# Optimization experiments

Measured on AMD Instinct MI355X. Metric: run time of the kernel, lower is better.

The kernel has to match this reference:

```python
"""One inference step of a hybrid diffusion / flow-matching backbone (4 interleaved layers) for two request groups sharing the same weights.

Layer i uses token mixer (i mod 3): 0 = multi-head latent attention (DeepSeek-V3 style, low-rank KV, decoupled rotary key, QK-norm, 2-D axial rotary on latent tokens); 1 = Conformer convolution module; 2 = bidirectional Mamba-2 SSD (grouped heads, chunked scan). Every layer is followed by a SwiGLU FFN. Every sub-layer: pre-RMSNorm, adaLN shift/scale from SiLU(cond) through a per-layer linear map, gated residual. Context tokens use cond = c_ctx and read only context tokens; latent tokens use cond = c and read cached context + all latent tokens.

Inputs:
  x_prompt  (BATCH, SEQ, D_MODEL)          context tokens of new requests (group i)
  x_sample  (DEC_BATCH, DEC_SEQ, D_MODEL)  noisy latent tokens, grid width GRID_W (group ii)
  cache_ckv (DEC_BATCH, N_MLA, PAST_LEN, KV_LORA)   cached normalised compressed context KV latents
  cache_kpe (DEC_BATCH, N_MLA, PAST_LEN, QK_ROPE)   cached context decoupled rotary keys (no position)
  state_ssm (DEC_BATCH, N_SSD, 2, SSD_HEADS, SSD_HEADDIM, SSD_STATE)  final context scan states (fwd, bwd)
  c (DEC_BATCH, D_MODEL), c_ctx (D_MODEL,) conditioning vectors; then the weights.
Output tuple:
  (y_prompt (BATCH, SEQ, D_MODEL), y_sample (DEC_BATCH, DEC_SEQ, D_MODEL),
   new_ckv (BATCH, N_MLA, SEQ, KV_LORA), new_kpe (BATCH, N_MLA, SEQ, QK_ROPE),
   new_ssm (BATCH, N_SSD, 2, SSD_HEADS, SSD_HEADDIM, SSD_STATE))
"""
import jax, jax.numpy as jnp
from jax import lax
import numpy as np

D_MODEL = 1024
BATCH = 16
SEQ = 256
DEPTH = 4
DEC_BATCH = 4
DEC_SEQ = 1024
PAST_LEN = 256

GRID_W = 64
N_MIXERS = 3
N_MLA = (DEPTH + 2) // N_MIXERS
N_CONV = (DEPTH + 1) // N_MIXERS
N_SSD = DEPTH // N_MIXERS

MLA_HEADS = 16
QK_NOPE = 64
QK_ROPE = 32
QK_DIM = QK_NOPE + QK_ROPE
V_HEAD = 64
Q_LORA = 384
KV_LORA = 256
ROPE_AXIS = QK_ROPE // 2
ROPE_BASE = 10000.0
Q_BLOCK = 128

CONV_WIDTH = 31

SSD_INNER = 2 * D_MODEL
SSD_HEADDIM = 64
SSD_HEADS = SSD_INNER // SSD_HEADDIM
SSD_GROUPS = 4
SSD_STATE = 128
SSD_CONV = 5
SSD_CONV_DIM = SSD_INNER + 2 * SSD_GROUPS * SSD_STATE
SSD_IN_DIM = SSD_INNER + SSD_CONV_DIM + 2 * SSD_HEADS
CHUNK = 128

FFN_HIDDEN = ((8 * D_MODEL + 3 * 256 - 1) // (3 * 256)) * 256
EPS = 1e-6


def rmsnorm(x, g):
    x32 = x.astype(jnp.float32)
    y = x32 * lax.rsqrt(jnp.mean(x32 * x32, axis=-1, keepdims=True) + EPS)
    return (y * g.astype(jnp.float32)).astype(x.dtype)


def layernorm(x, g, b):
    x32 = x.astype(jnp.float32)
    xc = x32 - jnp.mean(x32, axis=-1, keepdims=True)
    y = xc * lax.rsqrt(jnp.mean(xc * xc, axis=-1, keepdims=True) + EPS)
    return (y * g.astype(jnp.float32) + b.astype(jnp.float32)).astype(x.dtype)


def adaln(cond, w, b):
    return jnp.split(jax.nn.silu(cond) @ w + b, 6, axis=-1)


def modulate(h, shift, scale):
    return h * (1 + scale) + shift


def swiglu(h, w_in, w_out):
    a, u = jnp.split(h @ w_in, 2, axis=-1)
    return (jax.nn.silu(a) * u) @ w_out


def axial_angles(n_tok):
    rows = n_tok // GRID_W
    row = jnp.repeat(jnp.arange(rows, dtype=jnp.float32), GRID_W)
    col = jnp.tile(jnp.arange(GRID_W, dtype=jnp.float32), rows)
    inv = ROPE_BASE ** (-jnp.arange(0, ROPE_AXIS, 2, dtype=jnp.float32) / ROPE_AXIS)
    return row[:, None] * inv, col[:, None] * inv


def rotate_half(x, ang):
    m = ang.shape[-1]
    cos = jnp.cos(ang)[:, None, :].astype(x.dtype)
    sin = jnp.sin(ang)[:, None, :].astype(x.dtype)
    x1, x2 = x[..., :m], x[..., m:]
    return jnp.concatenate([x1 * cos - x2 * sin, x2 * cos + x1 * sin], axis=-1)


def axial_rope(x, ang_r, ang_c):
    pe = x[..., QK_NOPE:]
    return jnp.concatenate([x[..., :QK_NOPE], rotate_half(pe[..., :ROPE_AXIS], ang_r),
                            rotate_half(pe[..., ROPE_AXIS:], ang_c)], axis=-1)


def attention(q, k, v):
    b, tq, h, dk = q.shape
    scale = dk ** -0.5
    qb = q.reshape(b, tq // Q_BLOCK, Q_BLOCK, h, dk).transpose(1, 0, 2, 3, 4)

    def block(qi):
        s = jnp.einsum('bqhd,bkhd->bhqk', qi, k).astype(jnp.float32) * scale
        p = jax.nn.softmax(s, axis=-1).astype(v.dtype)
        return jnp.einsum('bhqk,bkhd->bqhd', p, v)

    o = lax.map(block, qb)
    return o.transpose(1, 0, 2, 3, 4).reshape(b, tq, h, v.shape[-1])


def mla_queries(h, w_dq, g_q, w_uq, g_qn):
    b, t, _ = h.shape
    q = (rmsnorm(h @ w_dq, g_q) @ w_uq).reshape(b, t, MLA_HEADS, QK_DIM)
    return rmsnorm(q, g_qn)


def mla_kv_latent(h, w_dkv, g_kv):
    kv = h @ w_dkv
    return rmsnorm(kv[..., :KV_LORA], g_kv), kv[..., KV_LORA:]


def mla_keys_values(ckv, kpe, w_ukv, g_kn):
    b, s, _ = ckv.shape
    kv = (ckv @ w_ukv).reshape(b, s, MLA_HEADS, QK_NOPE + V_HEAD)
    k_pe = jnp.broadcast_to(kpe[:, :, None, :], (b, s, MLA_HEADS, QK_ROPE))
    k = jnp.concatenate([kv[..., :QK_NOPE], k_pe], axis=-1)
    return rmsnorm(k, g_kn), kv[..., QK_NOPE:]


def mla_output(q, k, v, w_o):
    b, t = q.shape[:2]
    return attention(q, k, v).reshape(b, t, MLA_HEADS * V_HEAD) @ w_o


def mla_context(h, w_dq, g_q, w_uq, w_dkv, g_kv, w_ukv, g_qn, g_kn, w_o):
    q = mla_queries(h, w_dq, g_q, w_uq, g_qn)
    ckv, kpe = mla_kv_latent(h, w_dkv, g_kv)
    k, v = mla_keys_values(ckv, kpe, w_ukv, g_kn)
    return mla_output(q, k, v, w_o), ckv, kpe


def mla_latent(h, ckv_ctx, kpe_ctx, ang_r, ang_c, w_dq, g_q, w_uq, w_dkv, g_kv, w_ukv, g_qn, g_kn, w_o):
    q = axial_rope(mla_queries(h, w_dq, g_q, w_uq, g_qn), ang_r, ang_c)
    ckv, kpe = mla_kv_latent(h, w_dkv, g_kv)
    k_l, v_l = mla_keys_values(ckv, kpe, w_ukv, g_kn)
    k_l = axial_rope(k_l, ang_r, ang_c)
    k_c, v_c = mla_keys_values(ckv_ctx, kpe_ctx, w_ukv, g_kn)
    k = jnp.concatenate([k_c, k_l], axis=1)
    v = jnp.concatenate([v_c, v_l], axis=1)
    return mla_output(q, k, v, w_o)


def depthwise_conv(x, w, b):
    pad = (w.shape[0] - 1) // 2
    y = lax.conv_general_dilated(x, w[:, None, :], window_strides=(1,), padding=[(pad, pad)],
                                 dimension_numbers=('NWC', 'WIO', 'NWC'),
                                 feature_group_count=x.shape[-1])
    return y + b


def conv_module(h, w_pw1, b_pw1, w_dw, b_dw, g_ln, b_ln, w_pw2, b_pw2):
    a, g = jnp.split(h @ w_pw1 + b_pw1, 2, axis=-1)
    u = a * jax.nn.sigmoid(g)
    u = jax.nn.silu(layernorm(depthwise_conv(u, w_dw, b_dw), g_ln, b_ln))
    return u @ w_pw2 + b_pw2


def ssd_scan(x, dt, a, bm, cm, d_skip, h0):
    '''Chunked SSD. x (b,L,H,P), dt (b,L,H) float32, a (H,) negative, bm/cm (b,L,G,N),
    d_skip (H,), h0 (b,H,P,N). Returns y (b,L,H,P) and final state (b,H,P,N).'''
    f32 = jnp.float32
    b, L, H, P = x.shape
    G, N = bm.shape[-2:]
    R = H // G
    nc = L // CHUNK
    xr = x.astype(f32).reshape(b, nc, CHUNK, G, R, P)
    dtr = dt.reshape(b, nc, CHUNK, G, R)
    br = bm.astype(f32).reshape(b, nc, CHUNK, G, N)
    cr = cm.astype(f32).reshape(b, nc, CHUNK, G, N)
    a_cum = jnp.cumsum(dtr * a.reshape(G, R), axis=2)
    xdt = xr * dtr[..., None]
    ac = jnp.moveaxis(a_cum, 2, -1)
    seg = ac[..., :, None] - ac[..., None, :]
    lower = jnp.tril(jnp.ones((CHUNK, CHUNK), dtype=bool))
    lmat = jnp.exp(jnp.where(lower, seg, -jnp.inf))
    cb = jnp.einsum('bcign,bcjgn->bcgij', cr, br)
    y_diag = jnp.einsum('bcgrij,bcjgrp->bcigrp', cb[:, :, :, None] * lmat, xdt)
    decay_in = jnp.exp(a_cum[:, :, -1:] - a_cum)
    states = jnp.einsum('bcjgn,bcjgrp->bcgrpn', br, xdt * decay_in[..., None])
    chunk_decay = jnp.exp(a_cum[:, :, -1])

    def step(hc, inp):
        st, dec = inp
        return hc * dec[..., None, None] + st, hc

    h_fin, h_prev = lax.scan(step, h0.astype(f32).reshape(b, G, R, P, N),
                             (jnp.moveaxis(states, 1, 0), jnp.moveaxis(chunk_decay, 1, 0)))
    h_prev = jnp.moveaxis(h_prev, 0, 1)
    y_off = jnp.einsum('bcign,bcgrpn->bcigrp', cr, h_prev) * jnp.exp(a_cum)[..., None]
    y = y_diag + y_off + xr * d_skip.astype(f32).reshape(G, R)[..., None]
    return y.reshape(b, L, H, P).astype(x.dtype), h_fin.reshape(b, H, P, N).astype(x.dtype)


def ssd_mixer(h, h0, w_in, w_conv, b_conv, dt_bias, a_log, d_skip, g_norm, w_out):
    b, t, _ = h.shape
    zxbcdt = h @ w_in
    z = zxbcdt[..., :SSD_INNER]
    xbc = jax.nn.silu(depthwise_conv(zxbcdt[..., SSD_INNER:SSD_INNER + SSD_CONV_DIM], w_conv, b_conv))
    dt_raw = zxbcdt[..., SSD_INNER + SSD_CONV_DIM:].reshape(b, t, 2, SSD_HEADS).astype(jnp.float32)
    gn = SSD_GROUPS * SSD_STATE
    x = xbc[..., :SSD_INNER].reshape(b, t, SSD_HEADS, SSD_HEADDIM)
    bm = xbc[..., SSD_INNER:SSD_INNER + gn].reshape(b, t, SSD_GROUPS, SSD_STATE)
    cm = xbc[..., SSD_INNER + gn:].reshape(b, t, SSD_GROUPS, SSD_STATE)
    dt = jax.nn.softplus(dt_raw + dt_bias.astype(jnp.float32))
    a = -jnp.exp(a_log.astype(jnp.float32))
    flip = lambda u: jnp.flip(u, axis=1)
    y_f, s_f = ssd_scan(x, dt[:, :, 0], a[0], bm, cm, d_skip[0], h0[:, 0])
    y_b, s_b = ssd_scan(flip(x), flip(dt[:, :, 1]), a[1], flip(bm), flip(cm), d_skip[1], h0[:, 1])
    y = (y_f + flip(y_b)).reshape(b, t, SSD_INNER)
    yz = (y * jax.nn.silu(z)).reshape(b, t, SSD_GROUPS, SSD_INNER // SSD_GROUPS)
    y = rmsnorm(yz, g_norm.reshape(SSD_GROUPS, SSD_INNER // SSD_GROUPS)).reshape(b, t, SSD_INNER)
    return y @ w_out, jnp.stack([s_f, s_b], axis=1)


def setup_inputs(seed: int = 0) -> dict:
    key = jax.random.key(seed)
    ks = iter(jax.random.split(key, 48))
    f32 = jnp.float32
    D = D_MODEL

    def nrm(shape, scale=1.0):
        return jax.random.normal(next(ks), shape, f32) * scale

    def gain(shape):
        return 1.0 + nrm(shape, 0.05)

    dt0 = jnp.exp(jax.random.uniform(next(ks), (N_SSD, 2, SSD_HEADS), f32,
                                     minval=np.log(0.001), maxval=np.log(0.1)))
    return {
        'x_prompt': nrm((BATCH, SEQ, D)),
        'x_sample': nrm((DEC_BATCH, DEC_SEQ, D)),
        'cache_ckv': nrm((DEC_BATCH, N_MLA, PAST_LEN, KV_LORA)),
        'cache_kpe': nrm((DEC_BATCH, N_MLA, PAST_LEN, QK_ROPE)),
        'state_ssm': nrm((DEC_BATCH, N_SSD, 2, SSD_HEADS, SSD_HEADDIM, SSD_STATE), 0.1),
        'c': nrm((DEC_BATCH, D)),
        'c_ctx': nrm((D,)),
        'w_ada': nrm((DEPTH, D, 6 * D), 0.5 * D ** -0.5),
        'b_ada': nrm((DEPTH, 6 * D), 0.02),
        'g_norm1': gain((DEPTH, D)),
        'g_norm2': gain((DEPTH, D)),
        'mla_w_dq': nrm((N_MLA, D, Q_LORA), D ** -0.5),
        'mla_g_q': gain((N_MLA, Q_LORA)),
        'mla_w_uq': nrm((N_MLA, Q_LORA, MLA_HEADS * QK_DIM), Q_LORA ** -0.5),
        'mla_w_dkv': nrm((N_MLA, D, KV_LORA + QK_ROPE), D ** -0.5),
        'mla_g_kv': gain((N_MLA, KV_LORA)),
        'mla_w_ukv': nrm((N_MLA, KV_LORA, MLA_HEADS * (QK_NOPE + V_HEAD)), KV_LORA ** -0.5),
        'mla_g_qn': gain((N_MLA, QK_DIM)),
        'mla_g_kn': gain((N_MLA, QK_DIM)),
        'mla_w_o': nrm((N_MLA, MLA_HEADS * V_HEAD, D), (MLA_HEADS * V_HEAD) ** -0.5),
        'cv_w_pw1': nrm((N_CONV, D, 2 * D), D ** -0.5),
        'cv_b_pw1': nrm((N_CONV, 2 * D), 0.02),
        'cv_w_dw': nrm((N_CONV, CONV_WIDTH, D), CONV_WIDTH ** -0.5),
        'cv_b_dw': nrm((N_CONV, D), 0.02),
        'cv_g_ln': gain((N_CONV, D)),
        'cv_b_ln': nrm((N_CONV, D), 0.02),
        'cv_w_pw2': nrm((N_CONV, D, D), D ** -0.5),
        'cv_b_pw2': nrm((N_CONV, D), 0.02),
        'ssd_w_in': nrm((N_SSD, D, SSD_IN_DIM), D ** -0.5),
        'ssd_w_conv': nrm((N_SSD, SSD_CONV, SSD_CONV_DIM), SSD_CONV ** -0.5),
        'ssd_b_conv': nrm((N_SSD, SSD_CONV_DIM), 0.02),
        'ssd_dt_bias': dt0 + jnp.log(-jnp.expm1(-dt0)),
        'ssd_a_log': jnp.log(jax.random.uniform(next(ks), (N_SSD, 2, SSD_HEADS), f32, minval=1.0, maxval=16.0)),
        'ssd_d': gain((N_SSD, 2, SSD_HEADS)),
        'ssd_g_norm': gain((N_SSD, SSD_INNER)),
        'ssd_w_out': nrm((N_SSD, SSD_INNER, D), SSD_INNER ** -0.5),
        'ffn_w_in': nrm((DEPTH, D, 2 * FFN_HIDDEN), D ** -0.5),
        'ffn_w_out': nrm((DEPTH, FFN_HIDDEN, D), FFN_HIDDEN ** -0.5),
    }


def reference(x_prompt, x_sample, cache_ckv, cache_kpe, state_ssm, c, c_ctx,
              w_ada, b_ada, g_norm1, g_norm2,
              mla_w_dq, mla_g_q, mla_w_uq, mla_w_dkv, mla_g_kv, mla_w_ukv, mla_g_qn, mla_g_kn, mla_w_o,
              cv_w_pw1, cv_b_pw1, cv_w_dw, cv_b_dw, cv_g_ln, cv_b_ln, cv_w_pw2, cv_b_pw2,
              ssd_w_in, ssd_w_conv, ssd_b_conv, ssd_dt_bias, ssd_a_log, ssd_d, ssd_g_norm, ssd_w_out,
              ffn_w_in, ffn_w_out):
    ang_r, ang_c = axial_angles(x_sample.shape[1])
    cond_ctx = c_ctx[None, None, :]
    cond_lat = c[:, None, :]
    xp, xs = x_prompt, x_sample
    ckv_list, kpe_list, ssm_list = [], [], []
    for i in range(DEPTH):
        kind, j = i % N_MIXERS, i // N_MIXERS
        p_sh1, p_sc1, p_g1, p_sh2, p_sc2, p_g2 = adaln(cond_ctx, w_ada[i], b_ada[i])
        s_sh1, s_sc1, s_g1, s_sh2, s_sc2, s_g2 = adaln(cond_lat, w_ada[i], b_ada[i])
        hp = modulate(rmsnorm(xp, g_norm1[i]), p_sh1, p_sc1)
        hs = modulate(rmsnorm(xs, g_norm1[i]), s_sh1, s_sc1)
        if kind == 0:
            mw = (mla_w_dq[j], mla_g_q[j], mla_w_uq[j], mla_w_dkv[j], mla_g_kv[j],
                  mla_w_ukv[j], mla_g_qn[j], mla_g_kn[j], mla_w_o[j])
            op, ckv, kpe = mla_context(hp, *mw)
            os_ = mla_latent(hs, cache_ckv[:, j], cache_kpe[:, j], ang_r, ang_c, *mw)
            ckv_list.append(ckv)
            kpe_list.append(kpe)
        elif kind == 1:
            cw = (cv_w_pw1[j], cv_b_pw1[j], cv_w_dw[j], cv_b_dw[j], cv_g_ln[j], cv_b_ln[j],
                  cv_w_pw2[j], cv_b_pw2[j])
            op = conv_module(hp, *cw)
            os_ = conv_module(hs, *cw)
        else:
            sw = (ssd_w_in[j], ssd_w_conv[j], ssd_b_conv[j], ssd_dt_bias[j], ssd_a_log[j],
                  ssd_d[j], ssd_g_norm[j], ssd_w_out[j])
            h0 = jnp.zeros((xp.shape[0], 2, SSD_HEADS, SSD_HEADDIM, SSD_STATE), xp.dtype)
            op, st = ssd_mixer(hp, h0, *sw)
            os_, _ = ssd_mixer(hs, state_ssm[:, j], *sw)
            ssm_list.append(st)
        xp = xp + p_g1 * op
        xs = xs + s_g1 * os_
        hp = modulate(rmsnorm(xp, g_norm2[i]), p_sh2, p_sc2)
        hs = modulate(rmsnorm(xs, g_norm2[i]), s_sh2, s_sc2)
        xp = xp + p_g2 * swiglu(hp, ffn_w_in[i], ffn_w_out[i])
        xs = xs + s_g2 * swiglu(hs, ffn_w_in[i], ffn_w_out[i])
    new_ckv = jnp.stack(ckv_list, axis=1)
    new_kpe = jnp.stack(kpe_list, axis=1)
    new_ssm = jnp.stack(ssm_list, axis=1)
    return (xp, xs, new_ckv, new_kpe, new_ssm)
```

## Files before the change

### kernel.hip

```cpp
#include <hip/hip_runtime.h>
#include <cstdint>
#include <cstdio>

constexpr int DM = 1024, T = 8192, TP = 4096;
constexpr int NCTX = 1024;
constexpr int QL = 384, KVL = 256, ROPE = 32, NOPE = 64, QKD = 96, VH = 64, NH = 16;
constexpr int FFH = 2816;
constexpr int SSI = 2048, SSH = 32, SSP = 64, SSN = 128, SSG = 4, SSCD = 3072, SSIN = 5184;
constexpr float EPS = 1e-6f;
constexpr size_t OUT_YP = 0, OUT_CKV = 8388608, OUT_KPE = 10485760, OUT_SSM = 10747904;

__device__ __forceinline__ int cond_of_row(int r) { return r < TP ? 0 : 1 + ((r - TP) >> 10); }
__device__ __forceinline__ void row_pos(int r, int& t, int& L) { if (r < TP) { t = r & 255; L = 256; } else { t = (r - TP) & 1023; L = 1024; } }
__device__ __forceinline__ float silu_f(float x) { return x / (1.f + expf(-x)); }
__device__ __forceinline__ float sigmoid_f(float x) { return 1.f / (1.f + expf(-x)); }
__device__ __forceinline__ float softplus_f(float x) { return fmaxf(x, 0.f) + log1pf(expf(-fabsf(x))); }
__device__ __forceinline__ float wave_sum(float v) {
#pragma unroll
    for (int o = 1; o < 64; o <<= 1) v += __shfl_xor(v, o);
    return v;
}

__global__ void __launch_bounds__(256) nk_adaln(const float* __restrict__ c, const float* __restrict__ cctx, const float* __restrict__ w, const float* __restrict__ b, float* __restrict__ mods) {
    __shared__ float s[5][DM];
    const int l = blockIdx.y, n = blockIdx.x * 256 + threadIdx.x;
    for (int i = threadIdx.x; i < 5 * DM; i += 256) { const int cc = i / DM, k = i % DM; const float v = cc == 0 ? cctx[k] : c[(cc - 1) * DM + k]; s[cc][k] = silu_f(v); }
    __syncthreads();
    const float* W = w + (size_t)l * DM * 6144;
    float acc[5] = {0.f, 0.f, 0.f, 0.f, 0.f};
    for (int k = 0; k < DM; ++k) { const float wv = W[(size_t)k * 6144 + n];
#pragma unroll
        for (int cc = 0; cc < 5; ++cc) acc[cc] += s[cc][k] * wv; }
#pragma unroll
    for (int cc = 0; cc < 5; ++cc) mods[((size_t)l * 5 + cc) * 6144 + n] = acc[cc] + b[l * 6144 + n];
}

__global__ void __launch_bounds__(256) nk_copy_x(const float* __restrict__ xp, const float* __restrict__ xs, float* __restrict__ x) {
    const size_t i = (size_t)blockIdx.x * 256 + threadIdx.x;
    const size_t half = (size_t)TP * DM / 4;
    ((float4*)x)[i] = i < half ? ((const float4*)xp)[i] : ((const float4*)xs)[i - half];
}

__global__ void __launch_bounds__(256) nk_normmod(const float* __restrict__ x, const float* __restrict__ g, const float* __restrict__ mods_l, int sh_off, int sc_off, float* __restrict__ h) {
    const int row = blockIdx.x * 4 + (threadIdx.x >> 6), lane = threadIdx.x & 63;
    const float* xr = x + (size_t)row * DM; float v[16]; float ss = 0.f;
#pragma unroll
    for (int i = 0; i < 16; ++i) { v[i] = xr[lane + 64 * i]; ss += v[i] * v[i]; }
    ss = wave_sum(ss); const float r = rsqrtf(ss * (1.f / DM) + EPS);
    const float* m = mods_l + (size_t)cond_of_row(row) * 6144;
#pragma unroll
    for (int i = 0; i < 16; ++i) { const int k = lane + 64 * i; h[(size_t)row * DM + k] = v[i] * r * g[k] * (1.f + m[sc_off + k]) + m[sh_off + k]; }
}

template <int GLU>
__global__ void __launch_bounds__(256) nk_gemm(const float* __restrict__ A, int lda, const float* __restrict__ B, int ldb, float* __restrict__ C, int ldc, int M, int N, int K, const float* __restrict__ bias) {
    __shared__ float As[16][65], Bs[16][65], Us[16][65];
    const int tx = threadIdx.x & 15, ty = threadIdx.x >> 4, m0 = blockIdx.y * 64, n0 = blockIdx.x * 64;
    float acc[4][4] = {}, acu[4][4] = {};
    for (int k0 = 0; k0 < K; k0 += 16) {
        for (int i = threadIdx.x; i < 1024; i += 256) { const int r = i >> 4, kk = i & 15; As[kk][r] = A[(size_t)(m0 + r) * lda + k0 + kk]; }
        for (int i = threadIdx.x; i < 1024; i += 256) { const int kk = i >> 6, cc = i & 63; const bool ok = n0 + cc < N; Bs[kk][cc] = ok ? B[(size_t)(k0 + kk) * ldb + n0 + cc] : 0.f;
            if (GLU) Us[kk][cc] = ok ? B[(size_t)(k0 + kk) * ldb + N + n0 + cc] : 0.f; }
        __syncthreads();
#pragma unroll
        for (int kk = 0; kk < 16; ++kk) { float a[4], b[4], u[4];
#pragma unroll
            for (int i = 0; i < 4; ++i) { a[i] = As[kk][ty * 4 + i]; b[i] = Bs[kk][tx * 4 + i]; u[i] = GLU ? Us[kk][tx * 4 + i] : 0.f; }
#pragma unroll
            for (int i = 0; i < 4; ++i)
#pragma unroll
                for (int j = 0; j < 4; ++j) { acc[i][j] += a[i] * b[j]; if (GLU) acu[i][j] += a[i] * u[j]; } }
        __syncthreads();
    }
#pragma unroll
    for (int i = 0; i < 4; ++i)
#pragma unroll
        for (int j = 0; j < 4; ++j) { const int n = n0 + tx * 4 + j; if (n < N) {
            float v = acc[i][j] + (bias ? bias[n] : 0.f);
            if (GLU) { const float u = acu[i][j] + (bias ? bias[N + n] : 0.f); v = GLU == 1 ? silu_f(v) * u : v * sigmoid_f(u); }
            C[(size_t)(m0 + ty * 4 + i) * ldc + n] = v; } }
}

__global__ void __launch_bounds__(256) nk_resid(float* __restrict__ x, const float* __restrict__ o, const float* __restrict__ mods_l, int g_off) {
    const size_t i = (size_t)blockIdx.x * 256 + threadIdx.x; const int row = (int)(i >> 10), k = (int)(i & 1023);
    x[i] += mods_l[(size_t)cond_of_row(row) * 6144 + g_off + k] * o[i];
}

__global__ void __launch_bounds__(256) nk_mla_fin1(const float* __restrict__ latq, const float* __restrict__ latkv, const float* __restrict__ gq, const float* __restrict__ gkv,
                                                   const float* __restrict__ cache_ckv_j  , float* __restrict__ qn, float* __restrict__ ckv, float* __restrict__ out, int j) {
    const int row = blockIdx.x * 4 + (threadIdx.x >> 6), lane = threadIdx.x & 63;
    if (row >= T) { const int b = (row - T) >> 8, s = (row - T) & 255;
#pragma unroll
        for (int i = 0; i < 4; ++i) ckv[(size_t)row * KVL + lane + 64 * i] = cache_ckv_j[((size_t)b * 2 * 256 + s) * 256 + lane + 64 * i];
        return; }
    float v[6]; float ss = 0.f;
#pragma unroll
    for (int i = 0; i < 6; ++i) { v[i] = latq[(size_t)row * QL + lane + 64 * i]; ss += v[i] * v[i]; }
    ss = wave_sum(ss); float r = rsqrtf(ss * (1.f / QL) + EPS);
#pragma unroll
    for (int i = 0; i < 6; ++i) qn[(size_t)row * QL + lane + 64 * i] = v[i] * r * gq[lane + 64 * i];
    ss = 0.f;
#pragma unroll
    for (int i = 0; i < 4; ++i) { v[i] = latkv[(size_t)row * 288 + lane + 64 * i]; ss += v[i] * v[i]; }
    ss = wave_sum(ss); r = rsqrtf(ss * (1.f / KVL) + EPS);
#pragma unroll
    for (int i = 0; i < 4; ++i) { const float c = v[i] * r * gkv[lane + 64 * i]; ckv[(size_t)row * KVL + lane + 64 * i] = c;
        if (row < TP) out[OUT_CKV + (((size_t)(row >> 8) * 2 + j) * 256 + (row & 255)) * 256 + lane + 64 * i] = c; }
    if (row < TP && lane < 32) out[OUT_KPE + (((size_t)(row >> 8) * 2 + j) * 256 + (row & 255)) * 32 + lane] = latkv[(size_t)row * 288 + 256 + lane];
}

__device__ __forceinline__ float rope_inv(int i) { return i == 0 ? 1.f : i == 1 ? 0.31622776601683794f : i == 2 ? 0.1f : i == 3 ? 0.031622776601683794f : i == 4 ? 0.01f : i == 5 ? 0.0031622776601683794f : i == 6 ? 0.001f : 0.00031622776601683794f; }
__device__ __forceinline__ void rope32(float* pe, int t) {
    const int rr = t >> 6, cc = t & 63;
#pragma unroll
    for (int i = 0; i < 8; ++i) {
        const float inv = rope_inv(i);
        float a = (float)rr * inv, s = sinf(a), c = cosf(a);
        float x1 = pe[i], x2 = pe[i + 8]; pe[i] = x1 * c - x2 * s; pe[i + 8] = x2 * c + x1 * s;
        a = (float)cc * inv; s = sinf(a); c = cosf(a);
        x1 = pe[16 + i]; x2 = pe[24 + i]; pe[16 + i] = x1 * c - x2 * s; pe[24 + i] = x2 * c + x1 * s;
    }
}
__global__ void __launch_bounds__(256) nk_mla_fin2(const float* __restrict__ qraw, const float* __restrict__ kvraw, const float* __restrict__ latkv, const float* __restrict__ cache_kpe_j,
                                                   const float* __restrict__ gqn, const float* __restrict__ gkn, float* __restrict__ Q, float* __restrict__ K) {
    const int idx = blockIdx.x * 256 + threadIdx.x, row = idx >> 4, h = idx & 15;
    const bool latent = row >= TP && row < T; const int tl = (row - TP) & 1023;
    if (row < T) {
        float q[96]; float ss = 0.f;
#pragma unroll
        for (int d = 0; d < 96; ++d) { q[d] = qraw[(size_t)row * 1536 + h * 96 + d]; ss += q[d] * q[d]; }
        const float r = rsqrtf(ss * (1.f / 96) + EPS);
#pragma unroll
        for (int d = 0; d < 96; ++d) q[d] = q[d] * r * gqn[d];
        if (latent) rope32(q + 64, tl);
#pragma unroll
        for (int d = 0; d < 96; ++d) Q[((size_t)row * 16 + h) * 96 + d] = q[d];
    }
    float k[96]; float ss = 0.f;
#pragma unroll
    for (int d = 0; d < 64; ++d) { k[d] = kvraw[(size_t)row * 2048 + h * 128 + d]; ss += k[d] * k[d]; }
#pragma unroll
    for (int d = 0; d < 32; ++d) { k[64 + d] = row < T ? latkv[(size_t)row * 288 + 256 + d] : cache_kpe_j[((size_t)((row - T) >> 8) * 2 * 256 + ((row - T) & 255)) * 32 + d]; ss += k[64 + d] * k[64 + d]; }
    const float r = rsqrtf(ss * (1.f / 96) + EPS);
#pragma unroll
    for (int d = 0; d < 96; ++d) k[d] = k[d] * r * gkn[d];
    if (latent) rope32(k + 64, tl);
#pragma unroll
    for (int d = 0; d < 96; ++d) K[((size_t)row * 16 + h) * 96 + d] = k[d];
}

__global__ void __launch_bounds__(64) nk_attn(const float* __restrict__ Q, const float* __restrict__ K, const float* __restrict__ KV  , float* __restrict__ O) {
    __shared__ float Ks[32][96], Vs[32][64];
    const int h = blockIdx.y, row = blockIdx.x * 64 + threadIdx.x;
    float q[96];
#pragma unroll
    for (int d = 0; d < 96; ++d) q[d] = Q[((size_t)row * 16 + h) * 96 + d];
    float o[64];
#pragma unroll
    for (int d = 0; d < 64; ++d) o[d] = 0.f;
    float m = -INFINITY, l = 0.f;
    int nkeys, kbase0, kbase1, n0;
    const int r0 = blockIdx.x * 64;
    if (r0 < TP) { nkeys = 256; n0 = 256; kbase0 = r0 & ~255; kbase1 = 0; }
    else { const int b = (r0 - TP) >> 10; nkeys = 1280; n0 = 256; kbase0 = T + b * 256; kbase1 = TP + b * 1024; }
    const float scale = rsqrtf(96.f);
    for (int k0 = 0; k0 < nkeys; k0 += 32) {
        __syncthreads();
        for (int i = threadIdx.x; i < 32 * 96; i += 64) { const int kk = i / 96, d = i % 96; const int key = k0 + kk; const int kr = key < n0 ? kbase0 + key : kbase1 + key - n0; Ks[kk][d] = K[((size_t)kr * 16 + h) * 96 + d]; }
        for (int i = threadIdx.x; i < 32 * 64; i += 64) { const int kk = i / 64, d = i % 64; const int key = k0 + kk; const int kr = key < n0 ? kbase0 + key : kbase1 + key - n0; Vs[kk][d] = KV[(size_t)kr * 2048 + h * 128 + 64 + d]; }
        __syncthreads();
        for (int kk = 0; kk < 32; ++kk) {
            float s = 0.f;
#pragma unroll
            for (int d = 0; d < 96; ++d) s += q[d] * Ks[kk][d];
            s *= scale;
            const float mn = fmaxf(m, s), a = expf(m - mn), p = expf(s - mn);
            l = l * a + p;
#pragma unroll
            for (int d = 0; d < 64; ++d) o[d] = o[d] * a + p * Vs[kk][d];
            m = mn;
        }
    }
    const float il = 1.f / l;
#pragma unroll
    for (int d = 0; d < 64; ++d) O[(size_t)row * DM + h * 64 + d] = o[d] * il;
}

__global__ void __launch_bounds__(256) nk_dwconv_ln(const float* __restrict__ u, const float* __restrict__ wdw, const float* __restrict__ bdw, const float* __restrict__ gln, const float* __restrict__ bln, float* __restrict__ v) {
    const int row = blockIdx.x * 4 + (threadIdx.x >> 6), lane = threadIdx.x & 63;
    int t, L; row_pos(row, t, L);
    float y[16]; float s = 0.f;
#pragma unroll
    for (int i = 0; i < 16; ++i) { const int c = lane + 64 * i; float a = bdw[c];
        for (int k = 0; k < 31; ++k) { const int tt = t + k - 15; if (tt >= 0 && tt < L) a += u[(size_t)(row + k - 15) * DM + c] * wdw[k * DM + c]; }
        y[i] = a; s += a; }
    const float mean = wave_sum(s) * (1.f / DM); float q = 0.f;
#pragma unroll
    for (int i = 0; i < 16; ++i) { y[i] -= mean; q += y[i] * y[i]; }
    const float r = rsqrtf(wave_sum(q) * (1.f / DM) + EPS);
#pragma unroll
    for (int i = 0; i < 16; ++i) { const int c = lane + 64 * i; v[(size_t)row * DM + c] = silu_f(y[i] * r * gln[c] + bln[c]); }
}

__global__ void __launch_bounds__(256) nk_ssd_conv(const float* __restrict__ xpre  , const float* __restrict__ dtraw  , const float* __restrict__ wc, const float* __restrict__ bc, const float* __restrict__ dtb, float* __restrict__ xbc, float* __restrict__ dt) {
    const size_t i = (size_t)blockIdx.x * 256 + threadIdx.x; const int row = (int)(i / 3136), c = (int)(i % 3136);
    int t, L; row_pos(row, t, L);
    if (c < SSCD) { float a = bc[c];
#pragma unroll
        for (int k = 0; k < 5; ++k) { const int tt = t + k - 2; if (tt >= 0 && tt < L) a += xpre[(size_t)(row + k - 2) * SSCD + c] * wc[k * SSCD + c]; }
        xbc[(size_t)row * SSCD + c] = silu_f(a);
    } else { const int e = c - SSCD; dt[(size_t)row * 64 + e] = softplus_f(dtraw[(size_t)row * 64 + e] + dtb[e]); }
}
__global__ void __launch_bounds__(64) nk_ssd_scan(const float* __restrict__ xbc, const float* __restrict__ dt, const float* __restrict__ alog, const float* __restrict__ dsk, const float* __restrict__ st0  ,
                                                  float* __restrict__ y  , float* __restrict__ out, int dir) {
    const int h = blockIdx.x, seq = blockIdx.y, p = threadIdx.x, g = h >> 3;
    int r0, L; if (seq < 16) { r0 = seq * 256; L = 256; } else { r0 = TP + (seq - 16) * 1024; L = 1024; }
    const float a = -expf(alog[dir * 32 + h]), dd = dsk[dir * 32 + h];
    float hs[128];
    if (seq < 16) {
#pragma unroll
        for (int n = 0; n < 128; ++n) hs[n] = 0.f;
    } else { const float* s0 = st0 + ((((size_t)(seq - 16) * 2 + dir) * 32 + h) * 64 + p) * 128;
#pragma unroll
        for (int n = 0; n < 128; ++n) hs[n] = s0[n]; }
    for (int s = 0; s < L; ++s) {
        const int row = r0 + (dir == 0 ? s : L - 1 - s);
        const float dtv = dt[(size_t)row * 64 + dir * 32 + h], da = expf(dtv * a), xv = xbc[(size_t)row * SSCD + h * 64 + p], dtx = dtv * xv;
        const float* Bp = xbc + (size_t)row * SSCD + SSI + g * 128; const float* Cp = Bp + 512;
        float acc = 0.f;
#pragma unroll
        for (int n = 0; n < 128; ++n) { hs[n] = hs[n] * da + dtx * Bp[n]; acc += Cp[n] * hs[n]; }
        float* yp = y + (size_t)row * SSI + h * 64 + p; const float yv = acc + xv * dd; *yp = dir == 0 ? yv : *yp + yv;
    }
    if (seq < 16) { float* o = out + OUT_SSM + ((((size_t)seq * 2 + dir) * 32 + h) * 64 + p) * 128;
#pragma unroll
        for (int n = 0; n < 128; ++n) o[n] = hs[n]; }
}
__global__ void __launch_bounds__(256) nk_ssd_gate(const float* __restrict__ y, const float* __restrict__ z  , const float* __restrict__ gn, float* __restrict__ yn) {
    const int row = blockIdx.x * 4 + (threadIdx.x >> 6), lane = threadIdx.x & 63;
#pragma unroll
    for (int g = 0; g < 4; ++g) { float v[8]; float ss = 0.f;
#pragma unroll
        for (int i = 0; i < 8; ++i) { const int c = g * 512 + lane + 64 * i; v[i] = y[(size_t)row * SSI + c] * silu_f(z[(size_t)row * SSI + c]); ss += v[i] * v[i]; }
        const float r = rsqrtf(wave_sum(ss) * (1.f / 512) + EPS);
#pragma unroll
        for (int i = 0; i < 8; ++i) { const int c = g * 512 + lane + 64 * i; yn[(size_t)row * SSI + c] = v[i] * r * gn[c]; } }
}

struct In {
    const float *x_prompt, *x_sample, *cache_ckv, *cache_kpe, *state_ssm, *c, *c_ctx, *w_ada, *b_ada, *g_norm1, *g_norm2,
        *mla_w_dq, *mla_g_q, *mla_w_uq, *mla_w_dkv, *mla_g_kv, *mla_w_ukv, *mla_g_qn, *mla_g_kn, *mla_w_o,
        *cv_w_pw1, *cv_b_pw1, *cv_w_dw, *cv_b_dw, *cv_g_ln, *cv_b_ln, *cv_w_pw2, *cv_b_pw2,
        *ssd_w_in, *ssd_w_conv, *ssd_b_conv, *ssd_dt_bias, *ssd_a_log, *ssd_d, *ssd_g_norm, *ssd_w_out, *ffn_w_in, *ffn_w_out;
};

template <int GLU>
static void ngemm(hipStream_t s, const float* A, int lda, const float* B, int ldb, float* C, int ldc, int M, int N, int K, const float* bias) {
    nk_gemm<GLU><<<dim3((N + 63) / 64, M / 64), 256, 0, s>>>(A, lda, B, ldb, C, ldc, M, N, K, bias);
}

static void naive_forward(const In& I, float* out, float* ws, hipStream_t s, int start_sub) {
    size_t off = 0; auto take = [&](size_t n) { float* p = ws + off; off += (n + 255) & ~(size_t)255; return p; };
    float* mods = take(4 * 5 * 6144);
    float* h = take((size_t)T * DM);
    float* t2 = take((size_t)T * DM);
    float* latkv = take((size_t)T * 288);
    float* qn = take((size_t)T * QL);
    float* ckv = take((size_t)(T + NCTX) * KVL);
    float* dtb = take((size_t)T * 64);
    float* dtraw = take((size_t)T * 64);
    float* arena = ws + off;
    float* latq = arena; float* qraw = latq + (size_t)T * QL; float* kvraw = qraw + (size_t)T * 1536; float* Qb = kvraw + (size_t)(T + NCTX) * 2048; float* Kb = Qb + (size_t)T * 1536;
    float* t1 = arena;
    float* zb = arena; float* xpre = zb + (size_t)T * SSI; float* xbc = xpre + (size_t)T * SSCD; float* yb = xpre;
    float* x = out + OUT_YP;
    nk_adaln<<<dim3(24, 4), 256, 0, s>>>(I.c, I.c_ctx, I.w_ada, I.b_ada, mods);
    if (start_sub == 0) nk_copy_x<<<T * DM / 4 / 256, 256, 0, s>>>(I.x_prompt, I.x_sample, x);
    for (int i = start_sub / 2; i < 4; ++i) {
        const int kind = i % 3, j = i / 3; const float* ml = mods + (size_t)i * 5 * 6144;
        if (2 * i >= start_sub) {
        nk_normmod<<<T / 4, 256, 0, s>>>(x, I.g_norm1 + i * DM, ml, 0, 1024, h);
        if (kind == 0) {
            ngemm<0>(s, h, DM, I.mla_w_dq + (size_t)j * DM * QL, QL, latq, QL, T, QL, DM, nullptr);
            ngemm<0>(s, h, DM, I.mla_w_dkv + (size_t)j * DM * 288, 288, latkv, 288, T, 288, DM, nullptr);
            nk_mla_fin1<<<(T + NCTX) / 4, 256, 0, s>>>(latq, latkv, I.mla_g_q + j * QL, I.mla_g_kv + j * KVL, I.cache_ckv + (size_t)j * 65536, qn, ckv, out, j);
            ngemm<0>(s, qn, QL, I.mla_w_uq + (size_t)j * QL * 1536, 1536, qraw, 1536, T, 1536, QL, nullptr);
            ngemm<0>(s, ckv, KVL, I.mla_w_ukv + (size_t)j * KVL * 2048, 2048, kvraw, 2048, T + NCTX, 2048, KVL, nullptr);
            nk_mla_fin2<<<(T + NCTX) * 16 / 256, 256, 0, s>>>(qraw, kvraw, latkv, I.cache_kpe + (size_t)j * 8192, I.mla_g_qn + j * 96, I.mla_g_kn + j * 96, Qb, Kb);
            nk_attn<<<dim3(T / 64, 16), 64, 0, s>>>(Qb, Kb, kvraw, h);
            ngemm<0>(s, h, DM, I.mla_w_o + (size_t)j * DM * DM, DM, t2, DM, T, DM, DM, nullptr);
        } else if (kind == 1) {
            ngemm<2>(s, h, DM, I.cv_w_pw1, 2048, t1, DM, T, DM, DM, I.cv_b_pw1);
            nk_dwconv_ln<<<T / 4, 256, 0, s>>>(t1, I.cv_w_dw, I.cv_b_dw, I.cv_g_ln, I.cv_b_ln, h);
            ngemm<0>(s, h, DM, I.cv_w_pw2, DM, t2, DM, T, DM, DM, I.cv_b_pw2);
        } else {
            ngemm<0>(s, h, DM, I.ssd_w_in, SSIN, zb, SSI, T, SSI, DM, nullptr);
            ngemm<0>(s, h, DM, I.ssd_w_in + SSI, SSIN, xpre, SSCD, T, SSCD, DM, nullptr);
            ngemm<0>(s, h, DM, I.ssd_w_in + SSI + SSCD, SSIN, dtraw, 64, T, 64, DM, nullptr);
            nk_ssd_conv<<<T * 3136 / 256, 256, 0, s>>>(xpre, dtraw, I.ssd_w_conv, I.ssd_b_conv, I.ssd_dt_bias, xbc, dtb);
            nk_ssd_scan<<<dim3(32, 20), 64, 0, s>>>(xbc, dtb, I.ssd_a_log, I.ssd_d, I.state_ssm, yb, out, 0);
            nk_ssd_scan<<<dim3(32, 20), 64, 0, s>>>(xbc, dtb, I.ssd_a_log, I.ssd_d, I.state_ssm, yb, out, 1);
            nk_ssd_gate<<<T / 4, 256, 0, s>>>(yb, zb, I.ssd_g_norm, xbc);
            ngemm<0>(s, xbc, SSI, I.ssd_w_out, DM, t2, DM, T, DM, SSI, nullptr);
        }
        nk_resid<<<T * DM / 256, 256, 0, s>>>(x, t2, ml, 2048);
        }
        nk_normmod<<<T / 4, 256, 0, s>>>(x, I.g_norm2 + i * DM, ml, 3072, 4096, h);
        ngemm<1>(s, h, DM, I.ffn_w_in + (size_t)i * DM * 5632, 5632, t1, FFH, T, FFH, DM, nullptr);
        ngemm<0>(s, t1, FFH, I.ffn_w_out + (size_t)i * FFH * DM, DM, t2, DM, T, DM, FFH, nullptr);
        nk_resid<<<T * DM / 256, 256, 0, s>>>(x, t2, ml, 5120);
    }
}


__device__ __forceinline__ int olane() { int l; asm volatile("v_mbcnt_lo_u32_b32 %0, -1, 0\n\tv_mbcnt_hi_u32_b32 %0, -1, %0" : "=v"(l)); return l; }
__device__ __forceinline__ int obid() { int b = blockIdx.x; asm volatile("" : "+s"(b)); return b; }
namespace pg8 {
#define PG8_LAS __attribute__((address_space(3)))
typedef unsigned short bf16_t;
typedef short bf16x8 __attribute__((ext_vector_type(8)));
typedef float f32x4 __attribute__((ext_vector_type(4)));
typedef unsigned u32x4 __attribute__((ext_vector_type(4)));
constexpr int BM = 256, BK = 64, HALF = 128, HTB = HALF * BK * 2  , STAGE_BYTES = 8 * HTB, NXCD = 8, WGM = 8;

__host__ __device__ __forceinline__ int lds_byte(int r, int c) { const int st = (r >> 4) * 2 + (c >> 5), rr = r & 15, cc = c & 31, ob = rr * 64 + cc * 2; return st * 1024 + (ob ^ (((ob >> 9) & 1) << 5)); }
__host__ __device__ __forceinline__ void stage_rc(int b, int& R, int& C) { const int st = b / 1024, sb = b % 1024, swz = sb ^ (((sb >> 9) & 1) << 5); R = (st >> 1) * 16 + swz / 64; C = (st & 1) * 32 + (swz % 64) / 2; }
__host__ __device__ __forceinline__ int perm32(int rho) { const int n = rho >> 4, i = rho & 15; return 8 * (i >> 2) + 4 * n + (i & 3); }

struct Unit { int pm, pn; };
struct Gemm { const bf16_t* A; const bf16_t* Bt; int M, N, K; };

struct StaticOrder {
    int nM, nN, nwg, G, c;
    __host__ __device__ void init(int M, int N, int G_, int c_) { nM = M / BM; nN = N / BM; nwg = nM * nN; G = G_; c = c_; }
    __host__ __device__ bool next(int i, Unit& u) const {
        const long L = (long)i * G + c; if (L >= nwg) return false;
        int wgid = (int)L; { const int q = nwg / NXCD, r = nwg % NXCD, xcd = wgid % NXCD, off = wgid / NXCD; wgid = (xcd < r ? xcd * (q + 1) : r * (q + 1) + (xcd - r) * q) + off; }
        const int nig = WGM * nN, gid = wgid / nig, fm = gid * WGM, gsz = (nM - fm) < WGM ? (nM - fm) : WGM;
        u.pm = fm + ((wgid % nig) % gsz); u.pn = (wgid % nig) / gsz; return true;
    }
    __device__ __forceinline__ void a_ready(const Unit&) const {}
    __device__ __forceinline__ void done(const Unit&) const {}
};
__device__ __forceinline__ unsigned cvt_pk_bf16(float lo, float hi) { unsigned r; asm volatile("v_cvt_pk_bf16_f32 %0, %1, %2" : "=v"(r) : "v"(lo), "v"(hi)); return r; }
typedef unsigned u32x2 __attribute__((ext_vector_type(2)));
#ifndef MK_WT
#define MK_WT 0
#endif
__device__ __forceinline__ void st16(void* p, u32x4 v) { if (MK_WT) asm volatile("global_store_dwordx4 %0, %1, off sc1\n\ts_nop 1" :: "v"(p), "v"(v) : "memory"); else *(u32x4*)p = v; }
__device__ __forceinline__ void st16f(void* p, f32x4 v) { if (MK_WT) asm volatile("global_store_dwordx4 %0, %1, off sc1\n\ts_nop 1" :: "v"(p), "v"(v) : "memory"); else *(f32x4*)p = v; }
__device__ __forceinline__ void st8(void* p, u32x2 v) { if (MK_WT) asm volatile("global_store_dwordx2 %0, %1, off sc1\n\ts_nop 1" :: "v"(p), "v"(v) : "memory"); else *(u32x2*)p = v; }
__device__ __forceinline__ float fast_sigmoid(float x) { return __builtin_amdgcn_rcpf(1.f + __builtin_amdgcn_exp2f(-1.4426950408889634f * x)); }

constexpr int SW_LD = 5632;
__device__ __forceinline__ int cond_of_pm(int pm) { return pm < 16 ? 0 : 1 + ((pm - 16) >> 2); }
template <int NBJ> struct EpiF32 {
    static constexpr bool PERM = false, AFTER_DRAIN = false;
    float* C; int ldc; const float* rstat; const float* sw;
    __device__ __forceinline__ void operator()(const f32x4 (&acc)[2][2][4][2], const Unit& u, int wr_, int wc_, int fr_, int fq_) const {
        const int t_ = olane(), wr = wr_, wc = wc_, fr = t_ & 15, fq = t_ >> 4; (void)fr_; (void)fq_;
        const int row0 = u.pm * BM + wr * 64 + fr, col0 = u.pn * (HALF * NBJ) + wc * 32 + 4 * fq;
#pragma unroll
        for (int ai = 0; ai < 2; ++ai)
#pragma unroll
            for (int m = 0; m < 4; ++m) { float* rowp = C + (size_t)(row0 + ai * HALF + m * 16) * ldc + col0;
                const float rs = rstat ? rsqrtf(rstat[row0 + ai * HALF + m * 16] * (1.f / 1024) + 1e-6f) : 1.f; const float* swp = sw ? sw + (size_t)cond_of_pm(u.pm) * SW_LD + col0 : nullptr;
#pragma unroll
                for (int bj = 0; bj < NBJ; ++bj)
#pragma unroll
                    for (int n = 0; n < 2; ++n) { f32x4 v = acc[ai][bj][m][n] * rs; if (swp) v += *(const f32x4*)(swp + bj * HALF + n * 16); st16f(rowp + bj * HALF + n * 16, v); } }
    }
};
struct EpiBf16P {
    static constexpr bool PERM = true, AFTER_DRAIN = false;
    bf16_t* O; int ldc;
    __device__ __forceinline__ void operator()(const f32x4 (&acc)[2][2][4][2], const Unit& u, int wr_, int wc_, int fr_, int fq_) const {
        const int t_ = olane(), wr = wr_, wc = wc_, fr = t_ & 15, fq = t_ >> 4; (void)fr_; (void)fq_;
        const int row0 = u.pm * BM + wr * 64 + fr, col0 = u.pn * BM + wc * 32 + 8 * fq;
#pragma unroll
        for (int ai = 0; ai < 2; ++ai)
#pragma unroll
            for (int m = 0; m < 4; ++m) { bf16_t* rowp = O + (size_t)(row0 + ai * HALF + m * 16) * ldc + col0;
#pragma unroll
                for (int bj = 0; bj < 2; ++bj) { const f32x4 v0 = acc[ai][bj][m][0], v1 = acc[ai][bj][m][1]; u32x4 w;
                    w.x = cvt_pk_bf16(v0[0], v0[1]); w.y = cvt_pk_bf16(v0[2], v0[3]); w.z = cvt_pk_bf16(v1[0], v1[1]); w.w = cvt_pk_bf16(v1[2], v1[3]);
                    st16(rowp + bj * HALF, w); } }
    }
};
struct EpiSsdIn {
    static constexpr bool PERM = true, AFTER_DRAIN = false;
    bf16_t* Z; bf16_t* XP; float* DT; const float* rstat; const float* sw;
    __device__ __forceinline__ void operator()(const f32x4 (&acc)[2][2][4][2], const Unit& u, int wr_, int wc_, int fr_, int fq_) const {
        const int t_ = olane(), wr = wr_, wc = wc_, fr = t_ & 15, fq = t_ >> 4; (void)fr_; (void)fq_;
        const int row0 = u.pm * BM + wr * 64 + fr;
        const float* swp = sw + (size_t)cond_of_pm(u.pm) * SW_LD + u.pn * BM + wc * 32 + 8 * fq;
        if (u.pn < 20) {
            bf16_t* base = u.pn < 8 ? Z : XP; const int ld = u.pn < 8 ? 2048 : 3072, colt = (u.pn < 8 ? u.pn : u.pn - 8) * BM, col0 = colt + wc * 32 + 8 * fq;
#pragma unroll
            for (int ai = 0; ai < 2; ++ai)
#pragma unroll
                for (int m = 0; m < 4; ++m) { bf16_t* rowp = base + (size_t)(row0 + ai * HALF + m * 16) * ld + col0;
                    const float rs = rsqrtf(rstat[row0 + ai * HALF + m * 16] * (1.f / 1024) + 1e-6f);
#pragma unroll
                    for (int bj = 0; bj < 2; ++bj) { const f32x4 v0 = acc[ai][bj][m][0] * rs + *(const f32x4*)(swp + bj * HALF), v1 = acc[ai][bj][m][1] * rs + *(const f32x4*)(swp + bj * HALF + 4); u32x4 w;
                        w.x = cvt_pk_bf16(v0[0], v0[1]); w.y = cvt_pk_bf16(v0[2], v0[3]); w.z = cvt_pk_bf16(v1[0], v1[1]); w.w = cvt_pk_bf16(v1[2], v1[3]);
                        st16(rowp + bj * HALF, w); } }
        } else if (wc < 2) {
#pragma unroll
            for (int ai = 0; ai < 2; ++ai)
#pragma unroll
                for (int m = 0; m < 4; ++m) { float* rp = DT + (size_t)(row0 + ai * HALF + m * 16) * 64 + wc * 32 + 8 * fq;
                    const float rs = rsqrtf(rstat[row0 + ai * HALF + m * 16] * (1.f / 1024) + 1e-6f);
                    st16f(rp, acc[ai][0][m][0] * rs + *(const f32x4*)swp); st16f(rp + 4, acc[ai][0][m][1] * rs + *(const f32x4*)(swp + 4)); }
        }
    }
};
template <int MODE> struct EpiGlu {
    static constexpr bool PERM = false, AFTER_DRAIN = false;
    bf16_t* O; int ldo; const float* bias; int H; const float* rstat; const float* sw;
    __device__ __forceinline__ void operator()(const f32x4 (&acc)[2][2][4][2], const Unit& u, int wr_, int wc_, int fr_, int fq_) const {
        const int t_ = olane(), wr = wr_, wc = wc_, fr = t_ & 15, fq = t_ >> 4; (void)fr_; (void)fq_;
        const int row0 = u.pm * BM + wr * 64 + fr;
#pragma unroll
        for (int bj = 0; bj < 2; ++bj) {
            const int f0 = 16 * (8 * u.pn + 4 * bj + wc) + 4 * fq;
            f32x4 ba = (f32x4){0.f, 0.f, 0.f, 0.f}, bu = ba;
            if (MODE == 1) { ba = *(const f32x4*)(bias + f0); bu = *(const f32x4*)(bias + H + f0); }
            { const float* swp = sw + (size_t)cond_of_pm(u.pm) * SW_LD + u.pn * BM + bj * HALF + wc * 32 + 4 * fq; ba += *(const f32x4*)swp; bu += *(const f32x4*)(swp + 16); }
#pragma unroll
            for (int ai = 0; ai < 2; ++ai)
#pragma unroll
                for (int m = 0; m < 4; ++m) { const float rs = rsqrtf(rstat[row0 + ai * HALF + m * 16] * (1.f / 1024) + 1e-6f);
                    const f32x4 a = acc[ai][bj][m][0] * rs + ba, g = acc[ai][bj][m][1] * rs + bu; float o[4];
#pragma unroll
                    for (int j = 0; j < 4; ++j) o[j] = MODE == 0 ? a[j] * fast_sigmoid(a[j]) * g[j] : a[j] * fast_sigmoid(g[j]);
                    u32x2 w; w.x = cvt_pk_bf16(o[0], o[1]); w.y = cvt_pk_bf16(o[2], o[3]);
                    st8(O + (size_t)(row0 + ai * HALF + m * 16) * ldo + f0, w); }
        }
    }
};
template <int NBJ> struct EpiResid {
    static constexpr bool PERM = false, AFTER_DRAIN = false;
    const float* xlo; const float* xhi; float* xout; const float* mods_l; int g_off; const float* bias;
    bf16_t* XG; const float* GT; float* stat;
    __device__ __forceinline__ void operator()(const f32x4 (&acc)[2][2][4][2], const Unit& u, int wr_, int wc_, int fr_, int fq_) const {
        const int t_ = olane(), wr = wr_, wc = wc_, fr = t_ & 15, fq = t_ >> 4; (void)fr_; (void)fq_;
        const int cond = u.pm < 16 ? 0 : 1 + ((u.pm - 16) >> 2);
        const float* gate = mods_l + (size_t)cond * 6144 + g_off; const float* xin = u.pm < 16 ? xlo : xhi;
        const int row0 = u.pm * BM + wr * 64 + fr, col0 = u.pn * (HALF * NBJ) + wc * 32 + 4 * fq;
        float ss[2][4];
#pragma unroll
        for (int ai = 0; ai < 2; ++ai)
#pragma unroll
            for (int m = 0; m < 4; ++m) ss[ai][m] = 0.f;
        const float* gt = XG ? GT + (size_t)cond * 1024 : nullptr;
#pragma unroll
        for (int bj = 0; bj < NBJ; ++bj)
#pragma unroll
            for (int n = 0; n < 2; ++n) { const int c = col0 + bj * HALF + n * 16; const f32x4 g4 = *(const f32x4*)(gate + c);
                const f32x4 b4 = bias ? *(const f32x4*)(bias + c) : (f32x4){0.f, 0.f, 0.f, 0.f};
                f32x4 G4 = (f32x4){0.f, 0.f, 0.f, 0.f}; if (XG) G4 = *(const f32x4*)(gt + c);
#pragma unroll
                for (int ai = 0; ai < 2; ++ai)
#pragma unroll
                    for (int m = 0; m < 4; ++m) { const size_t off = (size_t)(row0 + ai * HALF + m * 16) * 1024 + c;
                        const f32x4 xo = *(const f32x4*)(xin + off); const f32x4 xn = xo + g4 * (acc[ai][bj][m][n] + b4); st16f(xout + off, xn);
                        if (XG) { const f32x4 xg = xn * G4; u32x2 w; w.x = cvt_pk_bf16(xg[0], xg[1]); w.y = cvt_pk_bf16(xg[2], xg[3]); st8(XG + off, w);
                            ss[ai][m] += (xn[0] * xn[0] + xn[1] * xn[1]) + (xn[2] * xn[2] + xn[3] * xn[3]); } } }
        if (XG) {
#pragma unroll
            for (int ai = 0; ai < 2; ++ai)
#pragma unroll
                for (int m = 0; m < 4; ++m) { float s = ss[ai][m];
                    s += __builtin_bit_cast(float, __builtin_amdgcn_ds_bpermute((t_ ^ 16) << 2, __builtin_bit_cast(int, s)));
                    s += __builtin_bit_cast(float, __builtin_amdgcn_ds_bpermute((t_ ^ 32) << 2, __builtin_bit_cast(int, s)));
                    if (fq == 0) atomicAdd(stat + row0 + ai * HALF + m * 16, s); }
        }
    }
};
template <class Epi, class Sched, bool ALIGN_EPI = false, bool SP2 = false, bool HALFN = false>
__device__ __forceinline__ void gemm_phase(PG8_LAS unsigned char* lds, const Gemm g, const Sched& S, const Epi& E, const int wave_in) {
    const int tid = wave_in * 64 + olane(), wid = __builtin_amdgcn_readfirstlane(tid >> 6), lane = tid & 63, wr = wid >> 2, wc = wid & 3, fr = lane & 15, fq = lane >> 4;
    const int K = g.K, nt = K / BK;
    unsigned voffA[2], voffB[2];
#pragma unroll
    for (int i = 0; i < 2; ++i) { int R, C; stage_rc(tid * 16 + i * 8192, R, C); const int Rb = Epi::PERM ? ((R & ~31) + perm32(R & 31)) : R;
        voffA[i] = (unsigned)(R * K + C) * 2u; voffB[i] = (unsigned)(Rb * K + C) * 2u; }
    const size_t kstep = (size_t)(BK * 2);
    const size_t hstep = (size_t)HALF * K * 2;
    const size_t tstep = 2 * hstep;
    const size_t bstep = HALFN ? hstep : tstep;
    static_assert(!HALFN || SP2, "HALFN is written for the SP2 loop only");
    const unsigned ldsw = (unsigned)wid * 1024u;
    const int aoff = lds_byte(wr * 64 + fr, fq * 8), boff = lds_byte(wc * 32 + fr, fq * 8);
#define PG8_SA(b, h) (((b) * 2 + (h)) * HTB)
#define PG8_SB(b, h) ((4 + (b) * 2 + (h)) * HTB)
#define PG8_STAGE(bufoff, gbase, voff) do { _Pragma("unroll") for (int _i = 0; _i < 2; ++_i) \
        __builtin_amdgcn_global_load_lds((const unsigned*)((const char*)(gbase) + (voff)[_i]), (PG8_LAS unsigned*)(lds + (bufoff) + ldsw + _i * 8192), 16, 0, 0); } while (0)
#define PG8_LDA(dst, b, h) do { _Pragma("unroll") for (int m = 0; m < 4; ++m) _Pragma("unroll") for (int k = 0; k < 2; ++k) dst[m][k] = *(const PG8_LAS bf16x8*)(lds + PG8_SA(b, h) + aoff + m * 2048 + k * 1024); } while (0)
#define PG8_LDB(dst, b, h) do { _Pragma("unroll") for (int n = 0; n < 2; ++n) _Pragma("unroll") for (int k = 0; k < 2; ++k) dst[n][k] = *(const PG8_LAS bf16x8*)(lds + PG8_SB(b, h) + boff + n * 2048 + k * 1024); } while (0)
#define PG8_MMA(ai, bj, At, Bt) do { __builtin_amdgcn_s_setprio(1); _Pragma("unroll") for (int m = 0; m < 4; ++m) _Pragma("unroll") for (int n = 0; n < 2; ++n) _Pragma("unroll") for (int k = 0; k < 2; ++k) \
        acc[ai][bj][m][n] = __builtin_amdgcn_mfma_f32_16x16x32_bf16(Bt[n][k], At[m][k], acc[ai][bj][m][n], 0, 0, 0); __builtin_amdgcn_s_setprio(0); } while (0)
#define PG8_WAIT_V(n) asm volatile("s_waitcnt vmcnt(" #n ")" ::: "memory")
#define PG8_WAIT_L(n) asm volatile("s_waitcnt lgkmcnt(" #n ")" ::: "memory")
#define PG8_BAR __builtin_amdgcn_s_barrier()
#define PG8_SCHED __builtin_amdgcn_sched_barrier(0)
    Unit cur, nxt; int ui = 0;
    if (!S.next(0, cur)) return;
    f32x4 acc[2][2][4][2];
#pragma unroll
    for (int a = 0; a < 2; ++a)
#pragma unroll
        for (int b = 0; b < 2; ++b)
#pragma unroll
            for (int m = 0; m < 4; ++m)
#pragma unroll
                for (int n = 0; n < 2; ++n) acc[a][b][m][n] = (f32x4){0.f, 0.f, 0.f, 0.f};
    bf16x8 At[4][2], B0[2][2], B1[2][2];
    const char* cA = (const char*)g.A + (size_t)cur.pm * tstep; const char* cB = (const char*)g.Bt + (size_t)cur.pn * bstep;
    S.a_ready(cur);
    if constexpr (HALFN) {
        PG8_STAGE(PG8_SB(0, 0), cB, voffB); PG8_STAGE(PG8_SA(0, 0), cA, voffA); PG8_STAGE(PG8_SA(0, 1), cA + hstep, voffA);
        if (wr == 1) PG8_BAR;
        PG8_WAIT_V(2); PG8_BAR;
        PG8_STAGE(PG8_SB(1, 0), cB + kstep, voffB); PG8_STAGE(PG8_SA(1, 0), cA + kstep, voffA);
        PG8_WAIT_V(4); PG8_BAR;
    } else if constexpr (SP2) {
        PG8_STAGE(PG8_SB(0, 0), cB, voffB); PG8_STAGE(PG8_SB(0, 1), cB + hstep, voffB); PG8_STAGE(PG8_SA(0, 0), cA, voffA); PG8_STAGE(PG8_SA(0, 1), cA + hstep, voffA);
        if (wr == 1) PG8_BAR;
        PG8_WAIT_V(2); PG8_BAR;
        PG8_STAGE(PG8_SB(1, 0), cB + kstep, voffB); PG8_STAGE(PG8_SA(1, 0), cA + kstep, voffA); PG8_STAGE(PG8_SB(1, 1), cB + hstep + kstep, voffB);
        PG8_WAIT_V(6); PG8_BAR;
    } else {
        PG8_STAGE(PG8_SB(0, 0), cB, voffB); PG8_STAGE(PG8_SA(0, 0), cA, voffA); PG8_STAGE(PG8_SB(0, 1), cB + hstep, voffB); PG8_STAGE(PG8_SA(0, 1), cA + hstep, voffA);
        if (wr == 1) PG8_BAR;
        PG8_WAIT_V(4); PG8_BAR;
        PG8_STAGE(PG8_SB(1, 0), cB + kstep, voffB); PG8_STAGE(PG8_SA(1, 0), cA + kstep, voffA); PG8_STAGE(PG8_SB(1, 1), cB + hstep + kstep, voffB);
        PG8_WAIT_V(6); PG8_BAR;
    }
    for (;;) {
        const bool has_next = S.next(ui + 1, nxt);
        const char* nA = has_next ? (const char*)g.A + (size_t)nxt.pm * tstep : cA; const char* nB = has_next ? (const char*)g.Bt + (size_t)nxt.pn * bstep : cB;
        for (int t = 0; t < nt; t += 2) {
            const bool last = (t == nt - 2);
            const char* a1 = cA + (size_t)(t + 1) * kstep;
            const char* a2 = last ? nA : cA + (size_t)(t + 2) * kstep; const char* b2 = last ? nB : cB + (size_t)(t + 2) * kstep;
            const char* a3 = a2 + kstep; const char* b3 = b2 + kstep;
            if (last && has_next) S.a_ready(nxt);
            if constexpr (HALFN) {
            PG8_LDB(B0, 0, 0); PG8_SCHED; PG8_LDA(At, 0, 0); PG8_STAGE(PG8_SA(1, 1), a1 + hstep, voffA);
            PG8_WAIT_V(6); PG8_WAIT_L(0); PG8_BAR; PG8_MMA(0, 0, At, B0); PG8_BAR; PG8_SCHED;
            PG8_LDA(At, 0, 1); PG8_STAGE(PG8_SB(0, 0), b2, voffB); PG8_STAGE(PG8_SA(0, 0), a2, voffA);
            PG8_WAIT_V(6); PG8_WAIT_L(0); PG8_BAR; PG8_MMA(1, 0, At, B0); PG8_BAR; PG8_SCHED;
            PG8_LDB(B0, 1, 0); PG8_SCHED; PG8_LDA(At, 1, 0); PG8_STAGE(PG8_SA(0, 1), a2 + hstep, voffA);
            PG8_WAIT_V(6); PG8_WAIT_L(0); PG8_BAR; PG8_MMA(0, 0, At, B0); PG8_BAR; PG8_SCHED;
            PG8_LDA(At, 1, 1); PG8_STAGE(PG8_SB(1, 0), b3, voffB); PG8_STAGE(PG8_SA(1, 0), a3, voffA);
            PG8_WAIT_V(6); PG8_WAIT_L(0); PG8_BAR; PG8_MMA(1, 0, At, B0); PG8_BAR; PG8_SCHED;
            } else if constexpr (SP2) {
            PG8_LDB(B0, 0, 0); PG8_LDB(B1, 0, 1); PG8_SCHED; PG8_LDA(At, 0, 0); PG8_STAGE(PG8_SA(1, 1), a1 + hstep, voffA);
            PG8_WAIT_V(8); PG8_WAIT_L(0); PG8_BAR; PG8_MMA(0, 0, At, B0); PG8_MMA(0, 1, At, B1); PG8_BAR; PG8_SCHED;
            PG8_LDA(At, 0, 1); PG8_STAGE(PG8_SB(0, 0), b2, voffB); PG8_STAGE(PG8_SB(0, 1), b2 + hstep, voffB); PG8_STAGE(PG8_SA(0, 0), a2, voffA);
            PG8_WAIT_V(8); PG8_WAIT_L(0); PG8_BAR; PG8_MMA(1, 0, At, B0); PG8_MMA(1, 1, At, B1); PG8_BAR; PG8_SCHED;
            PG8_LDB(B0, 1, 0); PG8_LDB(B1, 1, 1); PG8_SCHED; PG8_LDA(At, 1, 0); PG8_STAGE(PG8_SA(0, 1), a2 + hstep, voffA);
            PG8_WAIT_V(8); PG8_WAIT_L(0); PG8_BAR; PG8_MMA(0, 0, At, B0); PG8_MMA(0, 1, At, B1); PG8_BAR; PG8_SCHED;
            PG8_LDA(At, 1, 1); PG8_STAGE(PG8_SB(1, 0), b3, voffB); PG8_STAGE(PG8_SB(1, 1), b3 + hstep, voffB); PG8_STAGE(PG8_SA(1, 0), a3, voffA);
            PG8_WAIT_V(8); PG8_WAIT_L(0); PG8_BAR; PG8_MMA(1, 0, At, B0); PG8_MMA(1, 1, At, B1); PG8_BAR; PG8_SCHED;
            } else {
            PG8_LDB(B0, 0, 0); PG8_SCHED; PG8_LDA(At, 0, 0); PG8_STAGE(PG8_SA(1, 1), a1 + hstep, voffA);
            PG8_WAIT_L(8); PG8_BAR; PG8_WAIT_L(0); PG8_MMA(0, 0, At, B0); PG8_BAR; PG8_SCHED;
            PG8_LDB(B1, 0, 1); PG8_STAGE(PG8_SB(0, 0), b2, voffB);
            PG8_BAR; PG8_WAIT_L(0); PG8_MMA(0, 1, At, B1); PG8_BAR;
            PG8_LDA(At, 0, 1); PG8_STAGE(PG8_SA(0, 0), a2, voffA);
            PG8_BAR; PG8_WAIT_L(0); PG8_MMA(1, 0, At, B0); PG8_BAR; PG8_SCHED;
            PG8_STAGE(PG8_SB(0, 1), b2 + hstep, voffB);
            PG8_WAIT_V(6); PG8_BAR; PG8_MMA(1, 1, At, B1); PG8_BAR;
            PG8_LDB(B0, 1, 0); PG8_SCHED; PG8_LDA(At, 1, 0); PG8_STAGE(PG8_SA(0, 1), a2 + hstep, voffA);
            PG8_WAIT_L(8); PG8_BAR; PG8_WAIT_L(0); PG8_MMA(0, 0, At, B0); PG8_BAR; PG8_SCHED;
            PG8_LDB(B1, 1, 1); PG8_STAGE(PG8_SB(1, 0), b3, voffB);
            PG8_BAR; PG8_WAIT_L(0); PG8_MMA(0, 1, At, B1); PG8_BAR;
            PG8_LDA(At, 1, 1); PG8_STAGE(PG8_SA(1, 0), a3, voffA);
            PG8_BAR; PG8_WAIT_L(0); PG8_MMA(1, 0, At, B0); PG8_BAR; PG8_SCHED;
            PG8_STAGE(PG8_SB(1, 1), b3 + hstep, voffB);
            PG8_WAIT_V(6); PG8_BAR; PG8_MMA(1, 1, At, B1); PG8_BAR;
            }
        }
        if constexpr (ALIGN_EPI) { if (wr == 0) PG8_BAR; }
        if constexpr (!Epi::AFTER_DRAIN) { E(acc, cur, wr, wc, fr, fq); S.done(cur); }
        if (!has_next) break;
#pragma unroll
        for (int a = 0; a < 2; ++a)
#pragma unroll
            for (int b = 0; b < 2; ++b)
#pragma unroll
                for (int m = 0; m < 4; ++m)
#pragma unroll
                    for (int n = 0; n < 2; ++n) acc[a][b][m][n] = (f32x4){0.f, 0.f, 0.f, 0.f};
        cur = nxt; cA = nA; cB = nB; ++ui;
        if constexpr (ALIGN_EPI) { if (wr == 1) PG8_BAR; }
    }
    PG8_WAIT_V(0);
    if constexpr (!ALIGN_EPI) { if (wr == 0) PG8_BAR; }
    PG8_BAR;
    if constexpr (Epi::AFTER_DRAIN) { E.fused(acc, cur, wr, wc, fr, fq, lds, wid, lane); S.done(cur); }
#undef PG8_SA
#undef PG8_SB
#undef PG8_STAGE
#undef PG8_LDA
#undef PG8_LDB
#undef PG8_MMA
#undef PG8_WAIT_V
#undef PG8_WAIT_L
#undef PG8_BAR
#undef PG8_SCHED
}
}
constexpr int NWAVES = 8, NTHR = 512;
constexpr size_t MiB = 1u << 20;
constexpr size_t WS_CTL = 0, CTL_ZERO_BYTES = 1 * MiB;
constexpr size_t WS_MODS = 256 * 1024;
constexpr size_t WS_STAT = 768 * 1024;
constexpr size_t WS_SW = 372 * MiB, WS_GT = 374 * MiB;
constexpr size_t WS_ROPE = 1 * MiB;
constexpr size_t WS_W = 2 * MiB;
constexpr size_t W_MLA = WS_W, MLA_WB = 5898240;
constexpr size_t MW_CAT = 0, MW_UQ = 1572864, MW_UKV = 2752512, MW_O = 3801088;
constexpr size_t W_CV1 = WS_W + 2 * MLA_WB, W_CV2 = W_CV1 + 4 * MiB;
constexpr size_t W_SSI = W_CV2 + 2 * MiB, W_SSO = W_SSI + 11010048;
constexpr size_t W_FF = W_SSO + 4 * MiB, FF_WB = 17301504, FW_IN = 0, FW_OUT = 11534336;
static_assert(W_FF + 4 * FF_WB <= 102 * MiB, "weights region");
constexpr size_t WS_H = 102 * MiB;
constexpr size_t WS_CKV = 118 * MiB, CKV_B = (size_t)(T + NCTX) * KVL * 2;
constexpr size_t WS_AR = 128 * MiB;
constexpr size_t A_LAT = WS_AR, A_QN = A_LAT + 24 * MiB, A_QRAW = A_QN + 6 * MiB, A_KVRAW = A_QRAW + 24 * MiB, A_QB = A_KVRAW + 36 * MiB, A_KB = A_QB + 24 * MiB, A_AO = A_KB + 27 * MiB;
constexpr size_t A_U = WS_AR, A_V = A_U + 16 * MiB;
constexpr size_t A_Z = WS_AR, A_XPRE = A_Z + 32 * MiB, A_DTRAW = A_XPRE + 48 * MiB, A_XBC = A_DTRAW + 2 * MiB, A_DT = A_XBC + 48 * MiB, A_Y = A_DT + 2 * MiB, A_YN = A_XPRE, A_ACUM = A_Y + 64 * MiB;
constexpr size_t A_ACT = WS_AR + 200 * MiB;
static_assert(A_AO + 16 * MiB <= A_ACT && A_ACUM + 2 * MiB <= A_ACT && A_ACT + 44 * MiB <= 384 * MiB, "arena map");
constexpr int CW_BAR = 4096;
constexpr int LDS_BYTES = 163840, RING_BYTES = 131072, MISC_OFF = 163840 - 256, PTAB_OFF_C = MISC_OFF - 512;

#define GAS __attribute__((address_space(1)))
#define LAS __attribute__((address_space(3)))
typedef unsigned short bf16;
typedef unsigned v4u __attribute__((ext_vector_type(4)));
typedef unsigned v2u __attribute__((ext_vector_type(2)));
typedef float v4f __attribute__((ext_vector_type(4)));
typedef float v2f __attribute__((ext_vector_type(2)));
typedef GAS unsigned gu32;
#define LDS_WAIT() asm volatile("s_waitcnt lgkmcnt(0)" ::: "memory")
#define LDS_BARRIER() do { asm volatile("s_waitcnt lgkmcnt(0)" ::: "memory"); __builtin_amdgcn_s_barrier(); asm volatile("" ::: "memory"); } while (0)
#define VM_WAIT() asm volatile("s_waitcnt vmcnt(0)" ::: "memory")
__device__ __forceinline__ unsigned f2bf(float f) { unsigned u = __builtin_bit_cast(unsigned, f); return (u + 0x7fffu + ((u >> 16) & 1u)) >> 16; }
__device__ __forceinline__ unsigned pk2(float lo, float hi) { return f2bf(lo) | (f2bf(hi) << 16); }
__device__ __forceinline__ float bflo(unsigned u) { return __builtin_bit_cast(float, u << 16); }
__device__ __forceinline__ float bfhi(unsigned u) { return __builtin_bit_cast(float, u & 0xffff0000u); }
__device__ __forceinline__ float bf2f(bf16 b) { return __builtin_bit_cast(float, (unsigned)b << 16); }

#define XB_TMO      128
#define XB_XCNT(j)  (256  + 64 * (j))
#define XB_XSUB(j)  (1280 + 64 * (j))
#define XB_XGEN(j)  (2304 + 64 * (j))
#define XB_TOP      3328
#define XB_TOPGEN   3392
#define XCD_BAR_WORDS 3456
#define XB_SPIN_CAP (1u << 18)

__device__ __forceinline__ unsigned xb_ld(unsigned* p)              { return __hip_atomic_load(p, __ATOMIC_RELAXED, __HIP_MEMORY_SCOPE_AGENT); }
__device__ __forceinline__ unsigned xb_add(unsigned* p, unsigned v) { return __hip_atomic_fetch_add(p, v, __ATOMIC_RELAXED, __HIP_MEMORY_SCOPE_AGENT); }
__device__ __forceinline__ unsigned xb_xcc_id() { return (unsigned)__builtin_amdgcn_s_getreg((3 << 11) | 20) & 0xFu; }
#define XB_SPIN(cond, bar) do { unsigned _sp = 0; while (cond) { __builtin_amdgcn_s_sleep(1); \
    if ((++_sp & 255u) == 0u) { if (xb_ld(&(bar)[XB_TMO])) break; if (_sp > XB_SPIN_CAP) { atomicAdd(&(bar)[XB_TMO], 1u); break; } } } } while (0)

struct XcdBarrier {
    unsigned* bar; unsigned x;
    volatile LAS unsigned* st;
};

__device__ __forceinline__ XcdBarrier xcd_barrier_post(unsigned* bar, volatile LAS unsigned* st) {
    XcdBarrier b; b.bar = bar; b.x = xb_xcc_id(); b.st = st;
    if (threadIdx.x == 0) (void)xb_add(&bar[XB_XCNT(b.x)], 1u);
    return b;
}
__device__ __forceinline__ void xcd_barrier_complete(unsigned* bar, unsigned x, unsigned& nloc, unsigned& nx) {
    const unsigned G = gridDim.x * gridDim.y * gridDim.z;
    unsigned sum, cnt, mine, sp = 0u;
    for (;;) {
        sum = 0u; cnt = 0u; mine = 0u;
#pragma unroll
        for (unsigned j = 0; j < 16; ++j) { const unsigned c = xb_ld(&bar[XB_XCNT(j)]); sum += c; cnt += (c > 0u) ? 1u : 0u; mine = (j == x) ? c : mine; }
        if (sum == G) break;
        __builtin_amdgcn_s_sleep(1);
        if ((++sp & 255u) == 0u) { if (xb_ld(&bar[XB_TMO])) break; if (sp > XB_SPIN_CAP) { atomicAdd(&bar[XB_TMO], 1u); break; } }
    }
    nloc = mine > 0u ? mine : 1u; nx = cnt > 0u ? cnt : 1u;
}

__device__ __forceinline__ void xcd_barrier(const XcdBarrier& b) {
    asm volatile("s_waitcnt vmcnt(0)" ::: "memory");
    __syncthreads();
    if (threadIdx.x == 0) {
        unsigned* bar = b.bar;
        __builtin_amdgcn_s_waitcnt(0);
        unsigned nloc = b.st[0], nx = b.st[1];
        if (nloc == 0u) { xcd_barrier_complete(bar, b.x, nloc, nx); b.st[0] = nloc; b.st[1] = nx; }
        const unsigned old = xb_add(&bar[XB_XSUB(b.x)], 1u);
        const unsigned gen = old / nloc;
        if (old + 1u == (gen + 1u) * nloc) {
            __builtin_amdgcn_fence(__ATOMIC_RELEASE, "agent");
            asm volatile("s_waitcnt vmcnt(0)" ::: "memory");
            const unsigned og = xb_add(&bar[XB_TOP], 1u);
            const unsigned tg = og / nx;
            if (og + 1u == (tg + 1u) * nx) xb_add(&bar[XB_TOPGEN], 1u);
            else XB_SPIN(xb_ld(&bar[XB_TOPGEN]) == tg, bar);
            __builtin_amdgcn_fence(__ATOMIC_ACQUIRE, "agent");
            xb_add(&bar[XB_XGEN(b.x)], 1u);
            asm volatile("s_waitcnt vmcnt(0)" ::: "memory");
        } else {
            XB_SPIN(xb_ld(&bar[XB_XGEN(b.x)]) == gen, bar);
            __builtin_amdgcn_fence(__ATOMIC_ACQUIRE, "agent");
            asm volatile("s_waitcnt vmcnt(0)" ::: "memory");
        }
    }
    __syncthreads();
}

struct Frame {
    LAS unsigned char* lds; int tid, lane, wave, vcu, G, gw, NGW, bx;
    volatile LAS unsigned* PT;
};
constexpr int PT_OUT = 38, PT_WS = 39;
__device__ __forceinline__ const float* ldp(volatile LAS unsigned* PT, int k) {
    const unsigned lo = __builtin_amdgcn_readfirstlane(PT[2 * k]), hi = __builtin_amdgcn_readfirstlane(PT[2 * k + 1]);
    return (const float*)(((unsigned long long)hi << 32) | lo);
}
#define INP(k) ldp(F.PT, (k))
#define WSP ((unsigned char*)ldp(F.PT, PT_WS))
#define OUTP ((float*)ldp(F.PT, PT_OUT))
enum InIdx { I_XP = 0, I_XS, I_CCKV, I_CKPE, I_SSM, I_C, I_CCTX, I_WADA, I_BADA, I_GN1, I_GN2, I_WDQ, I_GQ, I_WUQ, I_WDKV, I_GKV, I_WUKV, I_GQN, I_GKN, I_WO,
             I_CVW1, I_CVB1, I_CVWD, I_CVBD, I_CVGL, I_CVBL, I_CVW2, I_CVB2, I_SSWI, I_SSWC, I_SSBC, I_SSDTB, I_SSAL, I_SSD, I_SSGN, I_SSWO, I_FFWI, I_FFWO };
__device__ __forceinline__ float shx(float v, int lane, int o) { return __builtin_bit_cast(float, __builtin_amdgcn_ds_bpermute((lane ^ o) << 2, __builtin_bit_cast(int, v))); }
__device__ __forceinline__ float wsum(float v, int lane) {
#pragma unroll
    for (int o = 1; o < 64; o <<= 1) v += shx(v, lane, o);
    return v;
}
constexpr float QSCALE = 0.10206207261596577f * 1.4426950408889634f;

struct P0Item { const float* W; bf16* WT; int K, N, mode, H, roff, k0, n0; };
__device__ __forceinline__ void p0_item_load(const P0Item& J, int lane, v4f (&t)[8]) {
#pragma unroll
    for (int i = 0; i < 8; ++i) t[i] = *(const GAS v4f*)(J.W + (size_t)(J.k0 + 8 * i + (lane >> 3)) * J.N + J.n0 + 4 * (lane & 7));
}
__device__ __forceinline__ void p0_item_finish(const P0Item& J, int lane, const v4f (&t)[8], LAS float* scr) {
#pragma unroll
    for (int i = 0; i < 8; ++i) { LAS float* d = scr + (8 * i + (lane >> 3)) * 33 + 4 * (lane & 7); d[0] = t[i].x; d[1] = t[i].y; d[2] = t[i].z; d[3] = t[i].w; }
    LDS_WAIT(); asm volatile("" ::: "memory");
    const int c = lane & 7;
#pragma unroll
    for (int j = 0; j < 4; ++j) { const int n = (lane >> 3) + 8 * j, col = J.n0 + n; const LAS float* s = scr + (8 * c) * 33 + n;
        int drow;
        if (J.mode == 0) drow = J.roff + col;
        else { const int f = col < J.H ? col : col - J.H; drow = 32 * (f >> 4) + (f & 15) + (col < J.H ? 0 : 16); }
        v4u o; o.x = pk2(s[0 * 33], s[1 * 33]); o.y = pk2(s[2 * 33], s[3 * 33]); o.z = pk2(s[4 * 33], s[5 * 33]); o.w = pk2(s[6 * 33], s[7 * 33]);
        *(GAS v4u*)(J.WT + (size_t)drow * J.K + J.k0 + 8 * c) = o; }
    LDS_WAIT(); asm volatile("" ::: "memory");
}
__device__ __forceinline__ void p0_job(int q, int& inp, size_t& soff, int& K, int& N, size_t& doff, int& mode, int& H, int& roff) {
    mode = 0; H = 0; roff = 0; soff = 0;
    if (q < 10) { const int j = q / 5, t = q % 5; const size_t wb = W_MLA + (size_t)j * MLA_WB;
        if (t == 0) { inp = I_WDQ; soff = (size_t)j * 1024 * 384; K = 1024; N = 384; doff = wb + MW_CAT; }
        else if (t == 1) { inp = I_WDKV; soff = (size_t)j * 1024 * 288; K = 1024; N = 288; doff = wb + MW_CAT; roff = 384; }
        else if (t == 2) { inp = I_WUQ; soff = (size_t)j * 384 * 1536; K = 384; N = 1536; doff = wb + MW_UQ; }
        else if (t == 3) { inp = I_WUKV; soff = (size_t)j * 256 * 2048; K = 256; N = 2048; doff = wb + MW_UKV; }
        else { inp = I_WO; soff = (size_t)j * 1024 * 1024; K = 1024; N = 1024; doff = wb + MW_O; } }
    else if (q == 10) { inp = I_CVW1; K = 1024; N = 2048; doff = W_CV1; mode = 1; H = 1024; }
    else if (q == 11) { inp = I_CVW2; K = 1024; N = 1024; doff = W_CV2; }
    else if (q == 12) { inp = I_SSWI; K = 1024; N = 5184; doff = W_SSI; }
    else if (q == 13) { inp = I_SSWO; K = 2048; N = 1024; doff = W_SSO; }
    else { const int l = (q - 14) >> 1, t = (q - 14) & 1;
        if (t == 0) { inp = I_FFWI; soff = (size_t)l * 1024 * 5632; K = 1024; N = 5632; doff = W_FF + (size_t)l * FF_WB + FW_IN; mode = 1; H = 2816; }
        else { inp = I_FFWO; soff = (size_t)l * 2816 * 1024; K = 2816; N = 1024; doff = W_FF + (size_t)l * FF_WB + FW_OUT; } }
}
constexpr int P0_NITEMS = 2 * ((1024 / 64) * (384 / 32) + (1024 / 64) * (288 / 32) + (384 / 64) * (1536 / 32) + (256 / 64) * (2048 / 32) + (1024 / 64) * (1024 / 32))
                        + (1024 / 64) * (2048 / 32) + (1024 / 64) * (1024 / 32) + (1024 / 64) * (5184 / 32) + (2048 / 64) * (1024 / 32)
                        + 4 * ((1024 / 64) * (5632 / 32) + (2816 / 64) * (1024 / 32));
__device__ __forceinline__ void p0_prologue(Frame& F) {
    unsigned char* ws = WSP;
    LAS float* s = (LAS float*)F.lds;
    for (int i = F.tid; i < 5 * 1024; i += NTHR) { const int cc = i >> 10, k = i & 1023; const float v = cc == 0 ? INP(I_CCTX)[k] : INP(I_C)[(cc - 1) * 1024 + k]; s[i] = v / (1.f + expf(-v)); }
    __syncthreads();
    float* mods = (float*)(ws + WS_MODS);
    for (int it = F.bx; it < 192; it += F.G) {
        const int l = it / 48, r = it % 48, cb = r / 16, ks = r % 16, n = cb * 2048 + 4 * F.tid;
        const float* W = INP(I_WADA) + (size_t)l * 1024 * 6144 + (size_t)(ks * 64) * 6144 + n;
        v4f acc[5];
#pragma unroll
        for (int cc = 0; cc < 5; ++cc) acc[cc] = (v4f){0.f, 0.f, 0.f, 0.f};
#pragma unroll 1
        for (int kb = 0; kb < 64; kb += 16) {
            v4f wv[16];
#pragma unroll
            for (int k = 0; k < 16; ++k) wv[k] = *(const GAS v4f*)(W + (size_t)(kb + k) * 6144);
#pragma unroll
            for (int k = 0; k < 16; ++k)
#pragma unroll
                for (int cc = 0; cc < 5; ++cc) acc[cc] += wv[k] * s[cc * 1024 + ks * 64 + kb + k];
        }
        LAS float* tbl = s + 5 * 1024;
        __syncthreads();
#pragma unroll
        for (int cc = 0; cc < 5; ++cc) *(LAS v4f*)(tbl + cc * 2048 + 4 * F.tid) = acc[cc];
        __syncthreads();
        const float* bp = INP(I_BADA) + l * 6144 + cb * 2048;
#pragma unroll
        for (int q = 0; q < 4; ++q) { const int col = q * 512 + F.tid; const float bb = ks == 0 ? bp[col] : 0.f;
#pragma unroll
            for (int cc = 0; cc < 5; ++cc) atomicAdd(&mods[((size_t)l * 5 + cc) * 6144 + cb * 2048 + col], tbl[cc * 2048 + col] + bb); }
    }
    __syncthreads();
    LAS float* scr = (LAS float*)(F.lds + F.wave * 8448);
    for (int it = F.gw; it < P0_NITEMS; it += 2 * F.NGW) {
        P0Item J[2]; bool have1 = it + F.NGW < P0_NITEMS;
#pragma unroll
        for (int e = 0; e < 2; ++e) {
            int r = e == 0 ? it : (have1 ? it + F.NGW : it), inp = 0, K = 64, N = 32, mode = 0, H = 0, roff = 0; size_t soff = 0, doff = 0;
#pragma unroll 1
            for (int q = 0; q < 22; ++q) { p0_job(q, inp, soff, K, N, doff, mode, H, roff); const int ni = (K / 64) * (N / 32); if (r < ni) break; r -= ni; }
            const int nblk = N / 32;
            J[e].W = INP(inp) + soff; J[e].WT = (bf16*)(ws + doff); J[e].K = K; J[e].N = N; J[e].mode = mode; J[e].H = H; J[e].roff = roff; J[e].k0 = 64 * (r / nblk); J[e].n0 = 32 * (r % nblk);
        }
        v4f t0[8], t1[8];
        p0_item_load(J[0], F.lane, t0); p0_item_load(J[1], F.lane, t1);
        p0_item_finish(J[0], F.lane, t0, scr);
        if (have1) p0_item_finish(J[1], F.lane, t1, scr);
    }
    for (int it = F.gw; it < 384; it += F.NGW) {
        bf16* rowp = it < 192 ? (bf16*)(ws + W_MLA + (it / 96) * MLA_WB + MW_CAT) + (size_t)(672 + it % 96) * 1024 : (bf16*)(ws + W_SSI) + (size_t)(5184 + it - 192) * 1024;
        const v4u z = {0u, 0u, 0u, 0u}; ((GAS v4u*)rowp)[F.lane] = z; ((GAS v4u*)rowp)[64 + F.lane] = z;
    }
    for (int it = F.gw; it < 2048; it += F.NGW) {
        const int j = it >> 10, rr = it & 1023, b = rr >> 8, sq = rr & 255;
        const v4f v = ((const GAS v4f*)(INP(I_CCKV) + (((size_t)b * 2 + j) * 256 + sq) * 256))[F.lane];
        v2u o; o.x = pk2(v.x, v.y); o.y = pk2(v.z, v.w);
        ((GAS v2u*)((bf16*)(ws + WS_CKV + j * CKV_B) + (size_t)(T + rr) * 256))[F.lane] = o;
    }
    if (F.bx == 0) for (int i = F.tid; i < 640; i += NTHR) { const int pos = i >> 3, fi = i & 7; const float p = (float)(pos < 16 ? pos : pos - 16);
        const float a = p * rope_inv(fi); float* tab = (float*)(ws + WS_ROPE); tab[2 * i] = cosf(a); tab[2 * i + 1] = sinf(a); }
}

__device__ __forceinline__ void rp_normmod(Frame& F, const float* xlo, const float* xhi, const float* g, const float* mods_l, int sh_off, int sc_off, bf16* h) {
    for (int base = F.gw; base < T; base += 4 * F.NGW) {
        v4f v[4][4]; float ss[4]; int rows[4];
#pragma unroll
        for (int k = 0; k < 4; ++k) { const int row = base + k * F.NGW; rows[k] = row < T ? row : base;
            const GAS v4f* xr = (const GAS v4f*)((rows[k] < TP ? xlo : xhi) + (size_t)rows[k] * 1024) + F.lane;
#pragma unroll
            for (int j = 0; j < 4; ++j) v[k][j] = xr[64 * j]; }
#pragma unroll
        for (int k = 0; k < 4; ++k) { float s = 0.f;
#pragma unroll
            for (int j = 0; j < 4; ++j) s += (v[k][j].x * v[k][j].x + v[k][j].y * v[k][j].y) + (v[k][j].z * v[k][j].z + v[k][j].w * v[k][j].w);
            ss[k] = s; }
#pragma unroll
        for (int o = 1; o < 64; o <<= 1) {
#pragma unroll
            for (int k = 0; k < 4; ++k) ss[k] += shx(ss[k], F.lane, o); }
#pragma unroll
        for (int j = 0; j < 4; ++j) { const int c = 4 * F.lane + 256 * j; const v4f g4 = *(const GAS v4f*)(g + c);
#pragma unroll
            for (int k = 0; k < 4; ++k) { const float r = rsqrtf(ss[k] * (1.f / 1024) + EPS); const float* m = mods_l + (size_t)cond_of_row(rows[k]) * 6144;
                const v4f sc = *(const GAS v4f*)(m + sc_off + c), sh = *(const GAS v4f*)(m + sh_off + c);
                const v4f o = v[k][j] * r * g4 * (sc + 1.f) + sh; v2u w; w.x = pk2(o.x, o.y); w.y = pk2(o.z, o.w);
                *(GAS v2u*)(h + (size_t)rows[k] * 1024 + c) = w; } }
    }
}
__device__ __forceinline__ void rp_mla_fin1(Frame& F, const float* lat, const float* gq, const float* gkv, bf16* qn, bf16* ckv, float* out, int j) {
    for (int row = F.gw; row < T; row += F.NGW) {
        const float* lr = lat + (size_t)row * 768;
        v2f q[3]; float ss = 0.f;
#pragma unroll
        for (int i = 0; i < 3; ++i) { q[i] = *(const GAS v2f*)(lr + 2 * F.lane + 128 * i); ss += q[i].x * q[i].x + q[i].y * q[i].y; }
        float r = rsqrtf(wsum(ss, F.lane) * (1.f / 384) + EPS);
#pragma unroll
        for (int i = 0; i < 3; ++i) { const int c = 2 * F.lane + 128 * i; *(GAS unsigned*)(qn + (size_t)row * 384 + c) = pk2(q[i].x * r * gq[c], q[i].y * r * gq[c + 1]); }
        v2f k[2]; ss = 0.f;
#pragma unroll
        for (int i = 0; i < 2; ++i) { k[i] = *(const GAS v2f*)(lr + 384 + 2 * F.lane + 128 * i); ss += k[i].x * k[i].x + k[i].y * k[i].y; }
        r = rsqrtf(wsum(ss, F.lane) * (1.f / 256) + EPS);
#pragma unroll
        for (int i = 0; i < 2; ++i) { const int c = 2 * F.lane + 128 * i; const float c0 = k[i].x * r * gkv[c], c1 = k[i].y * r * gkv[c + 1];
            *(GAS unsigned*)(ckv + (size_t)row * 256 + c) = pk2(c0, c1);
            if (row < TP) { v2f o; o.x = c0; o.y = c1; *(GAS v2f*)(out + OUT_CKV + (((size_t)(row >> 8) * 2 + j) * 256 + (row & 255)) * 256 + c) = o; } }
        if (row < TP && F.lane < 32) out[OUT_KPE + (((size_t)(row >> 8) * 2 + j) * 256 + (row & 255)) * 32 + F.lane] = lr[640 + F.lane];
    }
}
__device__ __forceinline__ void rope32_tab(float* pe, int t, const float* tab) {
    const v2f* tr = (const v2f*)tab + (t >> 6) * 8; const v2f* tc = (const v2f*)tab + (16 + (t & 63)) * 8;
#pragma unroll
    for (int i = 0; i < 8; ++i) {
        v2f cs = tr[i]; float x1 = pe[i], x2 = pe[i + 8]; pe[i] = x1 * cs.x - x2 * cs.y; pe[i + 8] = x2 * cs.x + x1 * cs.y;
        cs = tc[i]; x1 = pe[16 + i]; x2 = pe[24 + i]; pe[16 + i] = x1 * cs.x - x2 * cs.y; pe[24 + i] = x2 * cs.x + x1 * cs.y;
    }
}
__device__ __forceinline__ void ld8(const bf16* p, float* d) { const v4u w = *(const GAS v4u*)p; d[0] = bflo(w.x); d[1] = bfhi(w.x); d[2] = bflo(w.y); d[3] = bfhi(w.y); d[4] = bflo(w.z); d[5] = bfhi(w.z); d[6] = bflo(w.w); d[7] = bfhi(w.w); }
__device__ __forceinline__ void st8(bf16* p, const float* d) { v4u w; w.x = pk2(d[0], d[1]); w.y = pk2(d[2], d[3]); w.z = pk2(d[4], d[5]); w.w = pk2(d[6], d[7]); *(GAS v4u*)p = w; }
__device__ __forceinline__ void rp_tables(Frame& F) {
    unsigned char* ws = WSP; const float* mods = (const float*)(ws + WS_MODS); float* GTb = (float*)(ws + WS_GT); float* SWb = (float*)(ws + WS_SW);
    for (int idx = F.bx * NTHR + F.tid; idx < 8 * 5 * 1024; idx += F.G * NTHR) {
        const int s = idx / 5120, r = idx % 5120, c = r >> 10, k = r & 1023, layer = s >> 1;
        const float g = (s & 1) ? INP(I_GN2)[layer * 1024 + k] : INP(I_GN1)[layer * 1024 + k];
        GTb[idx] = g * (1.f + mods[((size_t)layer * 5 + c) * 6144 + ((s & 1) ? 4096 : 1024) + k]);
    }
    constexpr int NR1 = 5632, NR2 = 2048, NR4 = 5376, NR6 = 768;
    constexpr int TOT = 4 * NR1 + NR2 + NR4 + NR6;
    for (int it = F.gw; it < TOT / 4; it += F.NGW) {
        int s, n; const bf16* Wt; const int i4 = 4 * it;
        if (i4 < 4 * NR1) { const int l = i4 / NR1; n = i4 % NR1; s = 2 * l + 1; Wt = (const bf16*)(ws + W_FF + (size_t)l * FF_WB + FW_IN); }
        else if (i4 < 4 * NR1 + NR2) { n = i4 - 4 * NR1; s = 2; Wt = (const bf16*)(ws + W_CV1); }
        else if (i4 < 4 * NR1 + NR2 + NR4) { n = i4 - 4 * NR1 - NR2; s = 4; Wt = (const bf16*)(ws + W_SSI); }
        else { n = i4 - 4 * NR1 - NR2 - NR4; s = 6; Wt = (const bf16*)(ws + W_MLA + MLA_WB + MW_CAT); }
        const int layer = s >> 1, shoff = (s & 1) ? 3072 : 0;
        v4u wr[4][2];
#pragma unroll
        for (int r = 0; r < 4; ++r) { wr[r][0] = *(const GAS v4u*)(Wt + (size_t)(n + r) * 1024 + 16 * F.lane); wr[r][1] = *(const GAS v4u*)(Wt + (size_t)(n + r) * 1024 + 16 * F.lane + 8); }
        float acc[4][5];
#pragma unroll
        for (int r = 0; r < 4; ++r)
#pragma unroll
            for (int c = 0; c < 5; ++c) acc[r][c] = 0.f;
#pragma unroll
        for (int c = 0; c < 5; ++c) { const float* sp = mods + ((size_t)layer * 5 + c) * 6144 + shoff + 16 * F.lane;
            const v4f s0 = *(const GAS v4f*)sp, s1 = *(const GAS v4f*)(sp + 4), s2 = *(const GAS v4f*)(sp + 8), s3 = *(const GAS v4f*)(sp + 12);
#pragma unroll
            for (int r = 0; r < 4; ++r) { const v4u a = wr[r][0], b2 = wr[r][1];
                acc[r][c] = (s0.x * bflo(a.x) + s0.y * bfhi(a.x) + s0.z * bflo(a.y) + s0.w * bfhi(a.y)) + (s1.x * bflo(a.z) + s1.y * bfhi(a.z) + s1.z * bflo(a.w) + s1.w * bfhi(a.w))
                          + (s2.x * bflo(b2.x) + s2.y * bfhi(b2.x) + s2.z * bflo(b2.y) + s2.w * bfhi(b2.y)) + (s3.x * bflo(b2.z) + s3.y * bfhi(b2.z) + s3.z * bflo(b2.w) + s3.w * bfhi(b2.w)); } }
#pragma unroll
        for (int o = 1; o < 64; o <<= 1) {
#pragma unroll
            for (int r = 0; r < 4; ++r)
#pragma unroll
                for (int c = 0; c < 5; ++c) acc[r][c] += shx(acc[r][c], F.lane, o); }
        if (F.lane < 20) { const int r = F.lane / 5, c = F.lane % 5; float v = 0.f;
#pragma unroll
            for (int rr = 0; rr < 4; ++rr)
#pragma unroll
                for (int cc = 0; cc < 5; ++cc) v = (rr == r && cc == c) ? acc[rr][cc] : v;
            SWb[((size_t)s * 5 + c) * 5632 + n + r] = v; }
    }
}
__device__ __forceinline__ void rp_mla_fin2(Frame& F, const bf16* qraw, const bf16* kvraw, const float* lat, const float* ckpe_j, const float* gqn, const float* gkn, const float* tab, bf16* Q, bf16* K) {
    for (int idx = F.bx * NTHR + F.tid; idx < T * 32; idx += F.G * NTHR) {
        const int row = idx >> 5, hd = (idx >> 1) & 15, hf = idx & 1; const bool latent = row >= TP; const int tl = (row - TP) & 1023;
        float v[48]; float ss = 0.f;
#pragma unroll
        for (int i = 0; i < 6; ++i) ld8(qraw + (size_t)row * 1536 + hd * 96 + hf * 48 + 8 * i, v + 8 * i);
#pragma unroll
        for (int d = 0; d < 48; ++d) ss += v[d] * v[d];
        ss += shx(ss, F.lane, 1);
        const float r = rsqrtf(ss * (1.f / 96) + EPS) * QSCALE;
#pragma unroll
        for (int d = 0; d < 48; ++d) v[d] = v[d] * r * gqn[hf * 48 + d];
        if (latent && hf) rope32_tab(v + 16, tl, tab);
#pragma unroll
        for (int i = 0; i < 6; ++i) st8(Q + ((size_t)row * 16 + hd) * 96 + hf * 48 + 8 * i, v + 8 * i);
    }
    asm volatile("" ::: "memory");
    for (int idx = F.bx * NTHR + F.tid; idx < (T + NCTX) * 32; idx += F.G * NTHR) {
        const int row = idx >> 5, hd = (idx >> 1) & 15, hf = idx & 1; const bool latent = row >= TP && row < T; const int tl = (row - TP) & 1023;
        float v[48]; float ss = 0.f;
        if (hf == 0) {
#pragma unroll
            for (int i = 0; i < 6; ++i) ld8(kvraw + (size_t)row * 2048 + hd * 128 + 8 * i, v + 8 * i);
        } else {
#pragma unroll
            for (int i = 0; i < 2; ++i) ld8(kvraw + (size_t)row * 2048 + hd * 128 + 48 + 8 * i, v + 8 * i);
            const float* kp = row < T ? lat + (size_t)row * 768 + 640 : ckpe_j + ((size_t)((row - T) >> 8) * 2 * 256 + ((row - T) & 255)) * 32;
#pragma unroll
            for (int i = 0; i < 8; ++i) { const v4f p4 = *(const GAS v4f*)(kp + 4 * i); v[16 + 4 * i] = p4.x; v[17 + 4 * i] = p4.y; v[18 + 4 * i] = p4.z; v[19 + 4 * i] = p4.w; }
        }
#pragma unroll
        for (int d = 0; d < 48; ++d) ss += v[d] * v[d];
        ss += shx(ss, F.lane, 1);
        const float r = rsqrtf(ss * (1.f / 96) + EPS);
#pragma unroll
        for (int d = 0; d < 48; ++d) v[d] = v[d] * r * gkn[hf * 48 + d];
        if (latent && hf) rope32_tab(v + 16, tl, tab);
#pragma unroll
        for (int i = 0; i < 6; ++i) st8(K + ((size_t)row * 16 + hd) * 96 + hf * 48 + 8 * i, v + 8 * i);
    }
}
__device__ __forceinline__ void rp_dwconv(Frame& F, const bf16* u, const float* wdw, const float* bdw, const float* gln, const float* bln, bf16* vout) {
    LAS float* red = (LAS float*)F.lds;
    const int c = 2 * F.tid;
    for (int it = F.vcu; it < T / 16; it += F.G) {
        const int row0 = 16 * it; int t0, L; row_pos(row0, t0, L);
        v2f w[31];
#pragma unroll
        for (int k = 0; k < 31; ++k) w[k] = *(const GAS v2f*)(wdw + k * 1024 + c);
        const v2f bb = *(const GAS v2f*)(bdw + c);
        float y0[16], y1[16];
#pragma unroll
        for (int r = 0; r < 16; ++r) { y0[r] = bb.x; y1[r] = bb.y; }
#pragma unroll
        for (int rr = 0; rr < 46; ++rr) {
            const int tt = t0 - 15 + rr; unsigned pk = 0u;
            if (tt >= 0 && tt < L) pk = *(const GAS unsigned*)(u + (size_t)(row0 - 15 + rr) * 1024 + c);
            const float u0 = bflo(pk), u1 = bfhi(pk);
#pragma unroll
            for (int k = 0; k < 31; ++k) { const int r = rr - k; if (r >= 0 && r < 16) { y0[r] += u0 * w[k].x; y1[r] += u1 * w[k].y; } }
        }
        float s[16];
#pragma unroll
        for (int r = 0; r < 16; ++r) s[r] = y0[r] + y1[r];
#pragma unroll
        for (int o = 1; o < 64; o <<= 1) {
#pragma unroll
            for (int r = 0; r < 16; ++r) s[r] += shx(s[r], F.lane, o); }
        __syncthreads();
        if (F.lane < 16) { float v = s[0];
#pragma unroll
            for (int r = 1; r < 16; ++r) v = F.lane == r ? s[r] : v;
            red[F.wave * 16 + F.lane] = v; }
        __syncthreads();
        float mean[16];
#pragma unroll
        for (int r = 0; r < 16; ++r) { float m = 0.f;
#pragma unroll
            for (int wv = 0; wv < 8; ++wv) m += red[wv * 16 + r];
            mean[r] = m * (1.f / 1024); }
#pragma unroll
        for (int r = 0; r < 16; ++r) { y0[r] -= mean[r]; y1[r] -= mean[r]; s[r] = y0[r] * y0[r] + y1[r] * y1[r]; }
#pragma unroll
        for (int o = 1; o < 64; o <<= 1) {
#pragma unroll
            for (int r = 0; r < 16; ++r) s[r] += shx(s[r], F.lane, o); }
        __syncthreads();
        if (F.lane < 16) { float v = s[0];
#pragma unroll
            for (int r = 1; r < 16; ++r) v = F.lane == r ? s[r] : v;
            red[F.wave * 16 + F.lane] = v; }
        __syncthreads();
        const v2f gg = *(const GAS v2f*)(gln + c), bl = *(const GAS v2f*)(bln + c);
#pragma unroll
        for (int r = 0; r < 16; ++r) { float q = 0.f;
#pragma unroll
            for (int wv = 0; wv < 8; ++wv) q += red[wv * 16 + r];
            const float rs = rsqrtf(q * (1.f / 1024) + EPS);
            const float z0 = y0[r] * rs * gg.x + bl.x, z1 = y1[r] * rs * gg.y + bl.y;
            *(GAS unsigned*)(vout + (size_t)(row0 + r) * 1024 + c) = pk2(z0 / (1.f + __expf(-z0)), z1 / (1.f + __expf(-z1))); }
    }
    __syncthreads();
}
__device__ __forceinline__ void rp_ssd_conv(Frame& F, const bf16* xpre, const float* dtraw, const float* wc, const float* bc, const float* dtb, const float* alog, bf16* xbc, float* dt, float* acum) {
    for (int idx = F.bx * NTHR + F.tid; idx < (T / 32) * 384; idx += F.G * NTHR) {
        const int seg = idx / 384, cg = idx - seg * 384, c0 = 8 * cg, row0 = 32 * seg; int t0, L; row_pos(row0, t0, L);
        float w[5][8], bias[8];
#pragma unroll
        for (int k = 0; k < 5; ++k) { const v4f a = *(const GAS v4f*)(wc + k * 3072 + c0), b2 = *(const GAS v4f*)(wc + k * 3072 + c0 + 4);
            w[k][0] = a.x; w[k][1] = a.y; w[k][2] = a.z; w[k][3] = a.w; w[k][4] = b2.x; w[k][5] = b2.y; w[k][6] = b2.z; w[k][7] = b2.w; }
        { const v4f a = *(const GAS v4f*)(bc + c0), b2 = *(const GAS v4f*)(bc + c0 + 4); bias[0] = a.x; bias[1] = a.y; bias[2] = a.z; bias[3] = a.w; bias[4] = b2.x; bias[5] = b2.y; bias[6] = b2.z; bias[7] = b2.w; }
        float win[5][8];
#pragma unroll
        for (int k = 0; k < 4; ++k) { const int tt = t0 + k - 2;
            if (tt >= 0 && tt < L) ld8(xpre + (size_t)(row0 + k - 2) * 3072 + c0, win[k + 1]);
            else {
#pragma unroll
                for (int i = 0; i < 8; ++i) win[k + 1][i] = 0.f; } }
#pragma unroll 4
        for (int r = 0; r < 32; ++r) {
#pragma unroll
            for (int k = 0; k < 4; ++k)
#pragma unroll
                for (int i = 0; i < 8; ++i) win[k][i] = win[k + 1][i];
            const int tt = t0 + r + 2;
            if (tt < L) ld8(xpre + (size_t)(row0 + r + 2) * 3072 + c0, win[4]);
            else {
#pragma unroll
                for (int i = 0; i < 8; ++i) win[4][i] = 0.f; }
            float a[8];
#pragma unroll
            for (int i = 0; i < 8; ++i) { float v = bias[i];
#pragma unroll
                for (int k = 0; k < 5; ++k) v += win[k][i] * w[k][i];
                a[i] = v / (1.f + __expf(-v)); }
            st8(xbc + (size_t)(row0 + r) * 3072 + c0, a);
        }
    }
    for (int it = F.gw; it < 64 * 64; it += F.NGW) {
        const int ch = it >> 6, e = it & 63, dir = e >> 5, row0 = 128 * ch, lane = F.lane;
        const float aa = -expf(alog[e]), bb = dtb[e];
        const int i0 = dir == 0 ? lane : 127 - lane, i1 = dir == 0 ? lane + 64 : 63 - lane;
        const float d0 = softplus_f(dtraw[(size_t)(row0 + i0) * 64 + e] + bb), d1 = softplus_f(dtraw[(size_t)(row0 + i1) * 64 + e] + bb);
        float s0 = d0 * aa, s1 = d1 * aa;
#pragma unroll
        for (int o = 1; o < 64; o <<= 1) { const float u0 = __builtin_bit_cast(float, __builtin_amdgcn_ds_bpermute((lane - o) << 2, __builtin_bit_cast(int, s0))), u1 = __builtin_bit_cast(float, __builtin_amdgcn_ds_bpermute((lane - o) << 2, __builtin_bit_cast(int, s1)));
            if (lane >= o) { s0 += u0; s1 += u1; } }
        s1 += __builtin_bit_cast(float, __builtin_amdgcn_readlane(__builtin_bit_cast(int, s0), 63));
        dt[(size_t)(row0 + i0) * 64 + e] = d0; dt[(size_t)(row0 + i1) * 64 + e] = d1;
        acum[(size_t)(row0 + i0) * 64 + e] = s0; acum[(size_t)(row0 + i1) * 64 + e] = s1;
    }
}
__device__ __forceinline__ void rp_ssd_gate(Frame& F, const float* y, const bf16* z, const float* gn, bf16* yn) {
    for (int row = F.gw; row < T; row += F.NGW) {
#pragma unroll
        for (int g = 0; g < 4; ++g) { const int c0 = g * 512 + 8 * F.lane; float zz[8], v[8]; ld8(z + (size_t)row * 2048 + c0, zz);
            const v4f y0 = *(const GAS v4f*)(y + (size_t)row * 2048 + c0), y1 = *(const GAS v4f*)(y + (size_t)row * 2048 + c0 + 4);
            v[0] = y0.x; v[1] = y0.y; v[2] = y0.z; v[3] = y0.w; v[4] = y1.x; v[5] = y1.y; v[6] = y1.z; v[7] = y1.w; float ss = 0.f;
#pragma unroll
            for (int i = 0; i < 8; ++i) { v[i] = v[i] * zz[i] / (1.f + __expf(-zz[i])); ss += v[i] * v[i]; }
            const float r = rsqrtf(wsum(ss, F.lane) * (1.f / 512) + EPS);
#pragma unroll
            for (int i = 0; i < 8; ++i) v[i] = v[i] * r * gn[c0 + i];
            st8(yn + (size_t)row * 2048 + c0, v); }
    }
}

typedef short a_bf16x8 __attribute__((ext_vector_type(8)));
typedef short a_s16x4 __attribute__((ext_vector_type(4)));
typedef float a_f32x16 __attribute__((ext_vector_type(16)));
typedef float a_f32x2 __attribute__((ext_vector_type(2))); typedef __bf16 a_bf16x2 __attribute__((ext_vector_type(2)));
__device__ __forceinline__ unsigned a_cvtpk(float lo, float hi) { a_f32x2 v = {lo, hi}; a_bf16x2 b = __builtin_convertvector(v, a_bf16x2); return __builtin_bit_cast(unsigned, b); }
__device__ __forceinline__ a_s16x4 a_vtr(const LAS unsigned char* p) { return __builtin_bit_cast(a_s16x4, __builtin_amdgcn_ds_read_tr16_b64_v4i16((LAS a_s16x4*)p)); }
constexpr int AT_KS = 208, AT_VS = 192, AT_KB = 64 * AT_KS, AT_VB = 64 * AT_VS, AT_VOFF = 2 * AT_KB;
__device__ __forceinline__ void at_tile(LAS unsigned char* lds, int buf, int lane, const a_bf16x8 (&qf)[6], a_f32x16& o0, a_f32x16& o1, float& m, float& l) {
    const int r32 = lane & 31, hi = lane >> 5;
    a_f32x16 p0, p1;
#pragma unroll
    for (int r = 0; r < 16; ++r) { p0[r] = 0.f; p1[r] = 0.f; }
    { const LAS unsigned char* kp = lds + buf * AT_KB + r32 * AT_KS + hi * 16;
#pragma unroll
      for (int s = 0; s < 6; ++s) { const a_bf16x8 a0 = *(const LAS a_bf16x8*)(kp + 32 * s), a1 = *(const LAS a_bf16x8*)(kp + 32 * AT_KS + 32 * s);
          p0 = __builtin_amdgcn_mfma_f32_32x32x16_bf16(a0, qf[s], p0, 0, 0, 0); p1 = __builtin_amdgcn_mfma_f32_32x32x16_bf16(a1, qf[s], p1, 0, 0, 0); } }
    float mx = fmaxf(p0[0], p1[0]);
#pragma unroll
    for (int r = 1; r < 16; ++r) mx = fmaxf(mx, fmaxf(p0[r], p1[r]));
    mx = fmaxf(mx, shx(mx, lane, 32));
    const float mn = fmaxf(m, mx), alpha = __builtin_amdgcn_exp2f(m - mn); m = mn;
    float ps = 0.f;
#pragma unroll
    for (int r = 0; r < 16; ++r) { p0[r] = __builtin_amdgcn_exp2f(p0[r] - mn); p1[r] = __builtin_amdgcn_exp2f(p1[r] - mn); ps += p0[r] + p1[r]; }
    l = l * alpha + ps;
#pragma unroll
    for (int r = 0; r < 16; ++r) { o0[r] *= alpha; o1[r] *= alpha; }
    v4u pw[4];
    pw[0] = (v4u){a_cvtpk(p0[0], p0[1]), a_cvtpk(p0[2], p0[3]), a_cvtpk(p0[4], p0[5]), a_cvtpk(p0[6], p0[7])};
    pw[1] = (v4u){a_cvtpk(p0[8], p0[9]), a_cvtpk(p0[10], p0[11]), a_cvtpk(p0[12], p0[13]), a_cvtpk(p0[14], p0[15])};
    pw[2] = (v4u){a_cvtpk(p1[0], p1[1]), a_cvtpk(p1[2], p1[3]), a_cvtpk(p1[4], p1[5]), a_cvtpk(p1[6], p1[7])};
    pw[3] = (v4u){a_cvtpk(p1[8], p1[9]), a_cvtpk(p1[10], p1[11]), a_cvtpk(p1[12], p1[13]), a_cvtpk(p1[14], p1[15])};
    const LAS unsigned char* vp0 = lds + AT_VOFF + buf * AT_VB + (4 * hi + ((lane & 15) >> 2)) * AT_VS + (16 * ((lane >> 4) & 1) + 4 * (lane & 3)) * 2;
#pragma unroll
    for (int bs = 0; bs < 4; ++bs) {
        const LAS unsigned char* vq = vp0 + (16 * bs) * AT_VS;
        const a_s16x4 l0 = a_vtr(vq), h0 = a_vtr(vq + 8 * AT_VS), l1 = a_vtr(vq + 64), h1 = a_vtr(vq + 8 * AT_VS + 64);
        const a_bf16x8 v0 = (a_bf16x8){l0[0], l0[1], l0[2], l0[3], h0[0], h0[1], h0[2], h0[3]}, v1 = (a_bf16x8){l1[0], l1[1], l1[2], l1[3], h1[0], h1[1], h1[2], h1[3]};
        const a_bf16x8 pb = __builtin_bit_cast(a_bf16x8, pw[bs]);
        o0 = __builtin_amdgcn_mfma_f32_32x32x16_bf16(v0, pb, o0, 0, 0, 0); o1 = __builtin_amdgcn_mfma_f32_32x32x16_bf16(v1, pb, o1, 0, 0, 0); }
}
__device__ __forceinline__ void ph_attn(Frame& F, const bf16* Q, const bf16* K, const bf16* KV, bf16* AO) {
    const int lane = F.lane, r32 = lane & 31, hi = lane >> 5, wave = F.wave, tid = F.tid;
    LAS unsigned char* lds = F.lds;
    const int kr_a = tid / 12, kp_a = tid % 12, kr_b = (tid + 512) / 12, kp_b = (tid + 512) % 12, vr = tid >> 3, vp = tid & 7;
    const bool has_b = tid < 256;
    for (int uu = F.vcu; uu < 512; uu += F.G) {
        int head, q0, NT, kbase_ctx, kbase_lat;
        if (uu < 256) { const int seq = uu >> 4; head = uu & 15; q0 = seq * 256; NT = 4; kbase_ctx = seq * 256; kbase_lat = 0; }
        else { const int u2 = uu - 256, b = u2 >> 6, qb = u2 & 3; head = (u2 >> 2) & 15; q0 = TP + b * 1024 + qb * 256; NT = 20; kbase_ctx = T + b * 256; kbase_lat = TP + b * 1024; }
        a_bf16x8 qf[6];
        { const bf16* qp = Q + ((size_t)(q0 + wave * 32 + r32) * 16 + head) * 96 + hi * 8;
#pragma unroll
          for (int s = 0; s < 6; ++s) qf[s] = *(const GAS a_bf16x8*)(qp + 16 * s); }
        a_f32x16 o0, o1;
#pragma unroll
        for (int r = 0; r < 16; ++r) { o0[r] = 0.f; o1[r] = 0.f; }
        float m = -INFINITY, l = 0.f;
        v4u ka0, kb0, vv0, ka1, kb1, vv1;
#define AT_LOAD(t, KA, KB2, VV) do { const int kr0_ = (t) < 4 ? kbase_ctx + 64 * (t) : kbase_lat + 64 * ((t) - 4); \
            KA = *(const GAS v4u*)(K + ((size_t)(kr0_ + kr_a) * 16 + head) * 96 + kp_a * 8); \
            if (has_b) KB2 = *(const GAS v4u*)(K + ((size_t)(kr0_ + kr_b) * 16 + head) * 96 + kp_b * 8); \
            VV = *(const GAS v4u*)(KV + (size_t)(kr0_ + vr) * 2048 + head * 128 + 64 + vp * 8); } while (0)
#define AT_STORE(buf, KA, KB2, VV) do { *(LAS v4u*)(lds + (buf) * AT_KB + kr_a * AT_KS + kp_a * 16) = KA; \
            if (has_b) *(LAS v4u*)(lds + (buf) * AT_KB + kr_b * AT_KS + kp_b * 16) = KB2; \
            *(LAS v4u*)(lds + AT_VOFF + (buf) * AT_VB + vr * AT_VS + vp * 16) = VV; } while (0)
        AT_LOAD(0, ka0, kb0, vv0); AT_LOAD(1, ka1, kb1, vv1);
        AT_STORE(0, ka0, kb0, vv0);
        LDS_BARRIER();
#pragma unroll 1
        for (int t = 0; t < NT; t += 2) {
            if (t + 2 < NT) AT_LOAD(t + 2, ka0, kb0, vv0);
            at_tile(lds, 0, lane, qf, o0, o1, m, l);
            AT_STORE(1, ka1, kb1, vv1);
            LDS_BARRIER();
            if (t + 3 < NT) AT_LOAD(t + 3, ka1, kb1, vv1);
            at_tile(lds, 1, lane, qf, o0, o1, m, l);
            if (t + 2 < NT) AT_STORE(0, ka0, kb0, vv0);
            LDS_BARRIER();
        }
#undef AT_LOAD
#undef AT_STORE
        l += shx(l, lane, 32);
        const float il = 1.f / l;
        bf16* op = AO + (size_t)(q0 + wave * 32 + r32) * 1024 + head * 64 + 4 * hi;
#pragma unroll
        for (int g4 = 0; g4 < 4; ++g4) {
            v2u w0; w0.x = a_cvtpk(o0[4 * g4] * il, o0[4 * g4 + 1] * il); w0.y = a_cvtpk(o0[4 * g4 + 2] * il, o0[4 * g4 + 3] * il); *(GAS v2u*)(op + 8 * g4) = w0;
            v2u w1; w1.x = a_cvtpk(o1[4 * g4] * il, o1[4 * g4 + 1] * il); w1.y = a_cvtpk(o1[4 * g4 + 2] * il, o1[4 * g4 + 3] * il); *(GAS v2u*)(op + 32 + 8 * g4) = w1; }
    }
}
constexpr int SC_ST = 272, SC_XS = 144;
constexpr int SC_C = 0, SC_B = 128 * SC_ST, SC_M = 2 * 128 * SC_ST, SC_H = 3 * 128 * SC_ST, SC_X = SC_H + 64 * SC_ST, SC_XW = SC_X + 128 * SC_XS, SC_ARR = SC_XW + 128 * SC_XS;
static_assert(SC_ARR + 4 * 128 * 4 + 16 <= PTAB_OFF_C, "scan LDS map");
__device__ __forceinline__ int a_crow(int r, int hi) { return (r & 3) + 8 * (r >> 2) + 4 * hi; }
__device__ __forceinline__ void ph_scan(Frame& F, const bf16* xbc, const float* dt, const float* acg, const float* dsk, const float* st0, float* y, float* out) {
    const int lane = F.lane, r32 = lane & 31, hi = lane >> 5, wave = F.wave, tid = F.tid;
    LAS unsigned char* lds = F.lds;
    LAS float* acum = (LAS float*)(lds + SC_ARR); LAS float* wj = acum + 128; LAS float* ei = acum + 256; LAS float* dtj = acum + 384; LAS float* misc = acum + 512;
    const int q4 = (lane & 15) >> 2, gg = (lane >> 4) & 1, p4 = lane & 3;
    const int ib = wave >> 1, pb = wave & 1, nb = wave >> 1;
    for (int slot = F.vcu; slot < 256; slot += F.G) {
        const int nitem = slot < 128 ? 1 : 4;
#pragma unroll 1
        for (int ii = 0; ii < nitem; ++ii) {
            int seq, hd;
            if (slot < 128) { seq = 16 + (slot >> 5); hd = slot & 31; } else { const int pi = 4 * (slot - 128) + ii; seq = pi >> 5; hd = pi & 31; }
            const int g = hd >> 3, r0 = seq < 16 ? seq * 256 : TP + (seq - 16) * 1024, nc = seq < 16 ? 2 : 8;
#pragma unroll 1
            for (int dir = 0; dir < 2; ++dir) {
                const float dd = dsk[dir * 32 + hd];
                a_f32x16 hacc;
                if (seq < 16) {
#pragma unroll
                    for (int r = 0; r < 16; ++r) hacc[r] = 0.f;
                } else { const float* s0 = st0 + ((((size_t)(seq - 16) * 2 + dir) * 32 + hd) * 64 + 32 * pb + r32) * 128 + 32 * nb + 4 * hi;
#pragma unroll
                    for (int g4 = 0; g4 < 4; ++g4) { const v4f t4 = *(const GAS v4f*)(s0 + 8 * g4); hacc[4 * g4] = t4.x; hacc[4 * g4 + 1] = t4.y; hacc[4 * g4 + 2] = t4.z; hacc[4 * g4 + 3] = t4.w; } }
#pragma unroll
                for (int g4 = 0; g4 < 4; ++g4) { v2u w; w.x = a_cvtpk(hacc[4 * g4], hacc[4 * g4 + 1]); w.y = a_cvtpk(hacc[4 * g4 + 2], hacc[4 * g4 + 3]);
                    *(LAS v2u*)(lds + SC_H + (32 * pb + r32) * SC_ST + (32 * nb + 8 * g4 + 4 * hi) * 2) = w; }
                v4u cr[4], br[4], xr[2];
#define SC_GLOAD(c_) do { const int row0_ = r0 + (c_) * 128; \
                    _Pragma("unroll") for (int k = 0; k < 4; ++k) { const int q = tid + 512 * k, rr = q >> 4, pp = q & 15; \
                        cr[k] = *(const GAS v4u*)(xbc + (size_t)(row0_ + rr) * 3072 + 2560 + g * 128 + pp * 8); br[k] = *(const GAS v4u*)(xbc + (size_t)(row0_ + rr) * 3072 + 2048 + g * 128 + pp * 8); } \
                    _Pragma("unroll") for (int k = 0; k < 2; ++k) { const int q = tid + 512 * k, rr = q >> 3, pp = q & 7; xr[k] = *(const GAS v4u*)(xbc + (size_t)(row0_ + rr) * 3072 + hd * 64 + pp * 8); } } while (0)
                SC_GLOAD(dir == 0 ? 0 : nc - 1);
#pragma unroll 1
                for (int cc = 0; cc < nc; ++cc) {
                    const int c = dir == 0 ? cc : nc - 1 - cc, row0 = r0 + c * 128;
                    const int e = dir * 32 + hd;
                    const float last = acg[(size_t)(row0 + (dir == 0 ? 127 : 0)) * 64 + e];
                    LDS_BARRIER();
                    if (tid < 128) { const float ac = acg[(size_t)(row0 + tid) * 64 + e], dv = dt[(size_t)(row0 + tid) * 64 + e];
                        acum[tid] = ac; dtj[tid] = dv; ei[tid] = __expf(ac); if (tid == 0) misc[0] = __expf(last); }
#pragma unroll
                    for (int k = 0; k < 4; ++k) { const int q = tid + 512 * k, rr = q >> 4, pp = q & 15; *(LAS v4u*)(lds + SC_C + rr * SC_ST + pp * 16) = cr[k]; *(LAS v4u*)(lds + SC_B + rr * SC_ST + pp * 16) = br[k]; }
#pragma unroll
                    for (int k = 0; k < 2; ++k) { const int q = tid + 512 * k, rr = q >> 3, pp = q & 7; *(LAS v4u*)(lds + SC_X + rr * SC_XS + pp * 16) = xr[k];
                        const float w = dt[(size_t)(row0 + rr) * 64 + e] * __expf(last - acg[(size_t)(row0 + rr) * 64 + e]);
                        v4u s; s.x = a_cvtpk(bflo(xr[k].x) * w, bfhi(xr[k].x) * w); s.y = a_cvtpk(bflo(xr[k].y) * w, bfhi(xr[k].y) * w); s.z = a_cvtpk(bflo(xr[k].z) * w, bfhi(xr[k].z) * w); s.w = a_cvtpk(bflo(xr[k].w) * w, bfhi(xr[k].w) * w);
                        *(LAS v4u*)(lds + SC_XW + rr * SC_XS + pp * 16) = s; }
                    if (cc + 1 < nc) SC_GLOAD(dir == 0 ? cc + 1 : nc - 2 - cc);
                    LDS_BARRIER();
#pragma unroll 1
                    for (int tt = 0; tt < 2; ++tt) {
                        const int tl = 2 * wave + tt, jb = tl >> 2, ibg = tl & 3;
                        const bool dead = dir == 0 ? jb > ibg : jb < ibg;
                        a_f32x16 gt;
#pragma unroll
                        for (int r = 0; r < 16; ++r) gt[r] = 0.f;
                        if (!dead) {
                            const LAS unsigned char* ap = lds + SC_B + (32 * jb + r32) * SC_ST + hi * 16; const LAS unsigned char* bp = lds + SC_C + (32 * ibg + r32) * SC_ST + hi * 16;
#pragma unroll
                            for (int s = 0; s < 8; ++s) gt = __builtin_amdgcn_mfma_f32_32x32x16_bf16(*(const LAS a_bf16x8*)(ap + 32 * s), *(const LAS a_bf16x8*)(bp + 32 * s), gt, 0, 0, 0);
                            const int i = 32 * ibg + r32; const float ai = acum[i];
#pragma unroll
                            for (int r = 0; r < 16; ++r) { const int j = 32 * jb + a_crow(r, hi); const bool keep = dir == 0 ? j <= i : j >= i;
                                const float e = __builtin_amdgcn_exp2f(fminf(ai - acum[j], 0.f) * 1.4426950408889634f) * dtj[j];
                                gt[r] = keep ? gt[r] * e + (j == i ? dd : 0.f) : 0.f; }
                        }
#pragma unroll
                        for (int g4 = 0; g4 < 4; ++g4) { v2u w; w.x = a_cvtpk(gt[4 * g4], gt[4 * g4 + 1]); w.y = a_cvtpk(gt[4 * g4 + 2], gt[4 * g4 + 3]);
                            *(LAS v2u*)(lds + SC_M + (32 * ibg + r32) * SC_ST + (32 * jb + 8 * g4 + 4 * hi) * 2) = w; }
                    }
                    a_f32x16 yo;
#pragma unroll
                    for (int r = 0; r < 16; ++r) yo[r] = 0.f;
                    { const LAS unsigned char* ap = lds + SC_C + (32 * ib + r32) * SC_ST + hi * 16; const LAS unsigned char* bp = lds + SC_H + (32 * pb + r32) * SC_ST + hi * 16;
#pragma unroll
                      for (int s = 0; s < 8; ++s) yo = __builtin_amdgcn_mfma_f32_32x32x16_bf16(*(const LAS a_bf16x8*)(ap + 32 * s), *(const LAS a_bf16x8*)(bp + 32 * s), yo, 0, 0, 0); }
                    LDS_BARRIER();
                    a_f32x16 yd;
#pragma unroll
                    for (int r = 0; r < 16; ++r) yd[r] = 0.f;
                    { const LAS unsigned char* ap = lds + SC_M + (32 * ib + r32) * SC_ST + hi * 16; const LAS unsigned char* xp = lds + SC_X + (8 * hi + q4) * SC_XS + (32 * pb + 16 * gg + 4 * p4) * 2;
#pragma unroll
                      for (int s = 0; s < 8; ++s) { const a_s16x4 l0 = a_vtr(xp + (16 * s) * SC_XS), h0 = a_vtr(xp + (16 * s + 4) * SC_XS);
                          const a_bf16x8 xb = (a_bf16x8){l0[0], l0[1], l0[2], l0[3], h0[0], h0[1], h0[2], h0[3]};
                          yd = __builtin_amdgcn_mfma_f32_32x32x16_bf16(*(const LAS a_bf16x8*)(ap + 32 * s), xb, yd, 0, 0, 0); } }
                    { float* yp = y + (size_t)(row0 + 32 * ib) * 2048 + hd * 64 + 32 * pb + r32;
#pragma unroll
                      for (int r = 0; r < 16; ++r) { const int i = a_crow(r, hi); const float v = yd[r] + ei[32 * ib + i] * yo[r]; float* p = yp + (size_t)i * 2048; *p = dir == 0 ? v : *p + v; } }
                    { const float dec = misc[0];
#pragma unroll
                      for (int r = 0; r < 16; ++r) hacc[r] *= dec;
                      const LAS unsigned char* bq = lds + SC_B + (8 * hi + q4) * SC_ST + (32 * nb + 16 * gg + 4 * p4) * 2; const LAS unsigned char* xq = lds + SC_XW + (8 * hi + q4) * SC_XS + (32 * pb + 16 * gg + 4 * p4) * 2;
#pragma unroll
                      for (int s = 0; s < 8; ++s) { const a_s16x4 bl = a_vtr(bq + (16 * s) * SC_ST), bh = a_vtr(bq + (16 * s + 4) * SC_ST), xl = a_vtr(xq + (16 * s) * SC_XS), xh = a_vtr(xq + (16 * s + 4) * SC_XS);
                          const a_bf16x8 av = (a_bf16x8){bl[0], bl[1], bl[2], bl[3], bh[0], bh[1], bh[2], bh[3]}, bv = (a_bf16x8){xl[0], xl[1], xl[2], xl[3], xh[0], xh[1], xh[2], xh[3]};
                          hacc = __builtin_amdgcn_mfma_f32_32x32x16_bf16(av, bv, hacc, 0, 0, 0); } }
#pragma unroll
                    for (int g4 = 0; g4 < 4; ++g4) { v2u w; w.x = a_cvtpk(hacc[4 * g4], hacc[4 * g4 + 1]); w.y = a_cvtpk(hacc[4 * g4 + 2], hacc[4 * g4 + 3]);
                        *(LAS v2u*)(lds + SC_H + (32 * pb + r32) * SC_ST + (32 * nb + 8 * g4 + 4 * hi) * 2) = w; }
                }
                if (seq < 16) { float* o = out + OUT_SSM + ((((size_t)seq * 2 + dir) * 32 + hd) * 64 + 32 * pb + r32) * 128 + 32 * nb + 4 * hi;
#pragma unroll
                    for (int g4 = 0; g4 < 4; ++g4) { v4f t4; t4.x = hacc[4 * g4]; t4.y = hacc[4 * g4 + 1]; t4.z = hacc[4 * g4 + 2]; t4.w = hacc[4 * g4 + 3]; *(GAS v4f*)(o + 8 * g4) = t4; } }
            }
        }
    }
#undef SC_GLOAD
    LDS_BARRIER();
}

constexpr int NPHASE = 30;
enum Op { OP_P0, OP_NORM1, OP_G_LAT, OP_FIN1, OP_G_QKV, OP_FIN2, OP_ATTN, OP_G_WO, OP_NORM2, OP_G_FF1, OP_G_FF2, OP_G_PW1, OP_DWCONV, OP_G_PW2, OP_G_SSI, OP_SSCONV, OP_SCAN, OP_GATE, OP_G_SSO };
__device__ __forceinline__ void phase_decode(int ph, int& layer, int& op) {
    if (ph == 0) { layer = 0; op = OP_P0; return; }
    if (ph <= 9) { layer = 0; const int r = ph - 1; op = r == 0 ? OP_NORM1 : r == 1 ? OP_G_LAT : r == 2 ? OP_FIN1 : r == 3 ? OP_G_QKV : r == 4 ? OP_FIN2 : r == 5 ? OP_ATTN : r == 6 ? OP_G_WO : r == 7 ? OP_G_FF1 : OP_G_FF2; }
    else if (ph <= 14) { layer = 1; const int r = ph - 10; op = r == 0 ? OP_G_PW1 : r == 1 ? OP_DWCONV : r == 2 ? OP_G_PW2 : r == 3 ? OP_G_FF1 : OP_G_FF2; }
    else if (ph <= 21) { layer = 2; const int r = ph - 15; op = r == 0 ? OP_G_SSI : r == 1 ? OP_SSCONV : r == 2 ? OP_SCAN : r == 3 ? OP_GATE : r == 4 ? OP_G_SSO : r == 5 ? OP_G_FF1 : OP_G_FF2; }
    else { layer = 3; const int r = ph - 22; op = r == 0 ? OP_G_LAT : r == 1 ? OP_FIN1 : r == 2 ? OP_G_QKV : r == 3 ? OP_FIN2 : r == 4 ? OP_ATTN : r == 5 ? OP_G_WO : r == 6 ? OP_G_FF1 : OP_G_FF2; }
}
#ifndef MK_REPEAT_MASK
#define MK_REPEAT_MASK 0u
#endif
#ifndef MK_DOUBLE_BAR
#define MK_DOUBLE_BAR 0
#endif
struct MArgs { const float* in[38]; float* out; unsigned char* ws; int ph_lo, ph_hi; };
constexpr int PTAB_OFF = PTAB_OFF_C;
__global__ void __launch_bounds__(NTHR, 2) mega_fwd(MArgs args) {
    extern __shared__ __attribute__((aligned(16))) unsigned char lds_raw[];
    LAS unsigned char* lds = (LAS unsigned char*)lds_raw;
    volatile LAS unsigned* PT0 = (volatile LAS unsigned*)(lds + PTAB_OFF);
    volatile LAS unsigned* MISC = (volatile LAS unsigned*)(lds + MISC_OFF);
    { const int t0 = threadIdx.x;
      if (t0 < 40) { const unsigned long long p = t0 < 38 ? (unsigned long long)args.in[t0] : t0 == 38 ? (unsigned long long)args.out : (unsigned long long)args.ws;
          PT0[2 * t0] = (unsigned)p; PT0[2 * t0 + 1] = (unsigned)(p >> 32); }
      if (t0 < 64) MISC[t0] = 0u; }
    __syncthreads();
    XcdBarrier bar = xcd_barrier_post((unsigned*)((unsigned char*)ldp(PT0, PT_WS) + WS_CTL) + CW_BAR, MISC + 8);
    const int wave0 = __builtin_amdgcn_readfirstlane(threadIdx.x >> 6);
    const int ph_hi = args.ph_hi; bool redo_ = false;
    for (int ph = args.ph_lo; ph < ph_hi; ++ph) {
        Frame F;
        { int w = wave0; asm volatile("" : "+s"(w)); F.wave = w; }
        F.lds = lds; F.lane = olane(); F.tid = F.wave * 64 + F.lane;
        const int bx = obid();
        F.G = gridDim.x; F.vcu = (F.G % 8 == 0) ? (bx % 8) * (F.G / 8) + bx / 8 : bx;
        F.gw = F.vcu * NWAVES + F.wave; F.NGW = F.G * NWAVES; F.PT = PT0; F.bx = bx;
        int layer, op; phase_decode(ph, layer, op);
        const int j = layer / 3;
        switch (op) {
        case OP_P0: p0_prologue(F); break;
        case OP_NORM1: { unsigned char* ws = WSP; float* x = OUTP; const float* xlo = layer == 0 ? INP(I_XP) : x; const float* xhi = layer == 0 ? INP(I_XS) - (size_t)TP * 1024 : x;
            rp_normmod(F, xlo, xhi, INP(I_GN1) + layer * 1024, (const float*)(ws + WS_MODS) + (size_t)layer * 5 * 6144, 0, 1024, (bf16*)(ws + WS_H)); rp_tables(F); } break;
        case OP_NORM2: { unsigned char* ws = WSP; float* x = OUTP;
            rp_normmod(F, x, x, INP(I_GN2) + layer * 1024, (const float*)(ws + WS_MODS) + (size_t)layer * 5 * 6144, 3072, 4096, (bf16*)(ws + WS_H)); } break;
        case OP_G_LAT: { unsigned char* ws = WSP; pg8::Gemm g{(const bf16*)(ws + WS_H), (const bf16*)(ws + W_MLA + j * MLA_WB + MW_CAT), T, 768, 1024}; pg8::StaticOrder S; S.init(T, 2 * 768, F.G, F.bx);
            const int s_ = 2 * layer; pg8::EpiF32<1> E{(float*)(ws + A_LAT), 768, layer == 0 ? nullptr : (const float*)(ws + WS_STAT) + s_ * 8192, layer == 0 ? nullptr : (const float*)(ws + WS_SW) + (size_t)s_ * 5 * 5632}; pg8::gemm_phase<pg8::EpiF32<1>, pg8::StaticOrder, true, true, true>(F.lds, g, S, E, F.wave); } break;
        case OP_FIN1: { unsigned char* ws = WSP; rp_mla_fin1(F, (const float*)(ws + A_LAT), INP(I_GQ) + j * 384, INP(I_GKV) + j * 256, (bf16*)(ws + A_QN), (bf16*)(ws + WS_CKV + j * CKV_B), OUTP, j); } break;
        case OP_G_QKV: {
#pragma unroll 1
            for (int w = 0; w < 2; ++w) {
                unsigned char* ws = WSP; unsigned char* wm = ws + W_MLA + j * MLA_WB;
                pg8::Gemm g = w == 0 ? pg8::Gemm{(const bf16*)(ws + A_QN), (const bf16*)(wm + MW_UQ), T, 1536, 384} : pg8::Gemm{(const bf16*)(ws + WS_CKV + j * CKV_B), (const bf16*)(wm + MW_UKV), T + NCTX, 2048, 256};
                pg8::StaticOrder S; S.init(g.M, g.N, F.G, w == 0 ? F.bx : (int)((F.bx + 64) % F.G));
                pg8::EpiBf16P E{w == 0 ? (bf16*)(ws + A_QRAW) : (bf16*)(ws + A_KVRAW), g.N};
                pg8::gemm_phase<pg8::EpiBf16P, pg8::StaticOrder, true, true>(F.lds, g, S, E, F.wave);
            } } break;
        case OP_FIN2: { unsigned char* ws = WSP; rp_mla_fin2(F, (const bf16*)(ws + A_QRAW), (const bf16*)(ws + A_KVRAW), (const float*)(ws + A_LAT), INP(I_CKPE) + (size_t)j * 8192, INP(I_GQN) + j * 96, INP(I_GKN) + j * 96,
                                                        (const float*)(ws + WS_ROPE), (bf16*)(ws + A_QB), (bf16*)(ws + A_KB)); } break;
        case OP_ATTN: { unsigned char* ws = WSP; ph_attn(F, (const bf16*)(ws + A_QB), (const bf16*)(ws + A_KB), (const bf16*)(ws + A_KVRAW), (bf16*)(ws + A_AO)); } break;
        case OP_G_WO: case OP_G_PW2: case OP_G_SSO: case OP_G_FF2: {
            unsigned char* ws = WSP; float* x = OUTP;
            const float* rlo = (layer == 0 && op != OP_G_FF2) ? INP(I_XP) : x; const float* rhi = (layer == 0 && op != OP_G_FF2) ? INP(I_XS) - (size_t)TP * 1024 : x;
            pg8::Gemm g; const float* bias = nullptr; int goff = 2048;
            if (op == OP_G_WO) g = pg8::Gemm{(const bf16*)(ws + A_AO), (const bf16*)(ws + W_MLA + j * MLA_WB + MW_O), T, 1024, 1024};
            else if (op == OP_G_PW2) { g = pg8::Gemm{(const bf16*)(ws + A_V), (const bf16*)(ws + W_CV2), T, 1024, 1024}; bias = INP(I_CVB2); }
            else if (op == OP_G_SSO) g = pg8::Gemm{(const bf16*)(ws + A_YN), (const bf16*)(ws + W_SSO), T, 1024, 2048};
            else { g = pg8::Gemm{(const bf16*)(ws + A_ACT), (const bf16*)(ws + W_FF + layer * FF_WB + FW_OUT), T, 1024, 2816}; goff = 5120; }
            pg8::StaticOrder S; S.init(T, 2 * 1024, F.G, F.bx);
            float* xdst = x;
            if (MK_REPEAT_MASK != 0u && !redo_ && ((MK_REPEAT_MASK >> op) & 1u)) xdst = (float*)(ws + WS_AR + 160 * MiB);
            const int sn_ = 2 * layer + (op == OP_G_FF2 ? 2 : 1);
            pg8::EpiResid<1> E{rlo, rhi, xdst, (const float*)(ws + WS_MODS) + (size_t)layer * 5 * 6144, goff, bias,
                               sn_ < 8 ? (bf16*)(ws + WS_H) : nullptr, (const float*)(ws + WS_GT) + (size_t)(sn_ & 7) * 5 * 1024, (float*)(ws + WS_STAT) + (sn_ & 7) * 8192};
            pg8::gemm_phase<pg8::EpiResid<1>, pg8::StaticOrder, true, true, true>(F.lds, g, S, E, F.wave); } break;
        case OP_G_FF1: { unsigned char* ws = WSP; pg8::Gemm g{(const bf16*)(ws + WS_H), (const bf16*)(ws + W_FF + layer * FF_WB + FW_IN), T, 5632, 1024}; pg8::StaticOrder S; S.init(T, 5632, F.G, F.bx);
            const int s_ = 2 * layer + 1; pg8::EpiGlu<0> E{(bf16*)(ws + A_ACT), 2816, nullptr, 2816, (const float*)(ws + WS_STAT) + s_ * 8192, (const float*)(ws + WS_SW) + (size_t)s_ * 5 * 5632}; pg8::gemm_phase<pg8::EpiGlu<0>, pg8::StaticOrder, true, true>(F.lds, g, S, E, F.wave); } break;
        case OP_G_PW1: { unsigned char* ws = WSP; pg8::Gemm g{(const bf16*)(ws + WS_H), (const bf16*)(ws + W_CV1), T, 2048, 1024}; pg8::StaticOrder S; S.init(T, 2048, F.G, F.bx);
            const int s_ = 2 * layer; pg8::EpiGlu<1> E{(bf16*)(ws + A_U), 1024, INP(I_CVB1), 1024, (const float*)(ws + WS_STAT) + s_ * 8192, (const float*)(ws + WS_SW) + (size_t)s_ * 5 * 5632}; pg8::gemm_phase<pg8::EpiGlu<1>, pg8::StaticOrder, true, true>(F.lds, g, S, E, F.wave); } break;
        case OP_DWCONV: { unsigned char* ws = WSP; rp_dwconv(F, (const bf16*)(ws + A_U), INP(I_CVWD), INP(I_CVBD), INP(I_CVGL), INP(I_CVBL), (bf16*)(ws + A_V)); } break;
        case OP_G_SSI: { unsigned char* ws = WSP; pg8::Gemm g{(const bf16*)(ws + WS_H), (const bf16*)(ws + W_SSI), T, 5376, 1024}; pg8::StaticOrder S; S.init(T, 5376, F.G, F.bx);
            const int s_ = 2 * layer; pg8::EpiSsdIn E{(bf16*)(ws + A_Z), (bf16*)(ws + A_XPRE), (float*)(ws + A_DTRAW), (const float*)(ws + WS_STAT) + s_ * 8192, (const float*)(ws + WS_SW) + (size_t)s_ * 5 * 5632}; pg8::gemm_phase<pg8::EpiSsdIn, pg8::StaticOrder, true, true>(F.lds, g, S, E, F.wave); } break;
        case OP_SSCONV: { unsigned char* ws = WSP; rp_ssd_conv(F, (const bf16*)(ws + A_XPRE), (const float*)(ws + A_DTRAW), INP(I_SSWC), INP(I_SSBC), INP(I_SSDTB), INP(I_SSAL), (bf16*)(ws + A_XBC), (float*)(ws + A_DT), (float*)(ws + A_ACUM)); } break;
        case OP_SCAN: { unsigned char* ws = WSP; ph_scan(F, (const bf16*)(ws + A_XBC), (const float*)(ws + A_DT), (const float*)(ws + A_ACUM), INP(I_SSD), INP(I_SSM), (float*)(ws + A_Y), OUTP); } break;
        case OP_GATE: { unsigned char* ws = WSP; rp_ssd_gate(F, (const float*)(ws + A_Y), (const bf16*)(ws + A_Z), INP(I_SSGN), (bf16*)(ws + A_YN)); } break;
        default: break;
        }
        if (MK_REPEAT_MASK != 0u) { if (!redo_ && ((MK_REPEAT_MASK >> op) & 1u)) { redo_ = true; xcd_barrier(bar); --ph; continue; } redo_ = false; }
        if (ph + 1 < ph_hi) { xcd_barrier(bar); if (MK_DOUBLE_BAR) xcd_barrier(bar); }
    }
}

#ifndef MK_PHASES
#define MK_PHASES 30
#endif
#ifndef MK_PER_PHASE
#define MK_PER_PHASE 0
#endif
static int sub_after_phases(int p) { return p >= 30 ? 8 : 0; }
extern "C" void kernel_launch(void* const* d_in, const int* in_sizes, int n_in, void* d_out, int out_size, void* d_ws, size_t ws_size, hipStream_t stream) {
    static int grid = 0;
    if (grid == 0) {
        int dev = 0, cus = 0;
        if (hipGetDevice(&dev) != hipSuccess || hipDeviceGetAttribute(&cus, hipDeviceAttributeMultiprocessorCount, dev) != hipSuccess) { fprintf(stderr, "kernel_launch: device query failed\n"); grid = -1; return; }
        if (hipFuncSetAttribute((const void*)mega_fwd, hipFuncAttributeMaxDynamicSharedMemorySize, LDS_BYTES) != hipSuccess) { fprintf(stderr, "kernel_launch: hipFuncSetAttribute failed\n"); grid = -1; return; }
        (void)hipGetLastError();
        grid = cus;
    }
    if (grid < 0) return;
    In I; const float** p = (const float**)&I;
    for (int i = 0; i < 38; ++i) p[i] = (const float*)d_in[i];
    (void)hipMemsetAsync((char*)d_ws + WS_CTL, 0, CTL_ZERO_BYTES, stream);
    MArgs a{};
    for (int i = 0; i < 38; ++i) a.in[i] = (const float*)d_in[i];
    a.out = (float*)d_out; a.ws = (unsigned char*)d_ws;
    const int nph = MK_PHASES;
    if (MK_PER_PHASE) { for (int ph = 0; ph < nph; ++ph) { a.ph_lo = ph; a.ph_hi = ph + 1; hipLaunchKernelGGL(mega_fwd, dim3(grid), dim3(NTHR), LDS_BYTES, stream, a); } }
    else { a.ph_lo = 0; a.ph_hi = nph; hipLaunchKernelGGL(mega_fwd, dim3(grid), dim3(NTHR), LDS_BYTES, stream, a); }
    const int sub = sub_after_phases(nph);
    if (sub < 8) naive_forward(I, (float*)d_out, (float*)d_ws, stream, sub);
}
```

Before: 1.855 ms.

## Strip naive fallback path and store SSD scan outputs as bf16 per direction

Deletes the unused naive fp32 reference kernels and the debug macros for phase repetition and double barriers, leaving a single megakernel launch. The SSD scan now writes bf16 outputs into a separate buffer per direction instead of doing a float read-modify-write accumulate, and the gate kernel reads those bf16 buffers. Intra-chunk tile scheduling is reordered so dead triangular tiles are grouped together, and acum, dt and ei values are loaded from LDS as vectors. Storing the scan output in bf16 reduces memory traffic but also lowers its precision.

```diff
diff --git a/kernel.hip b/kernel.hip
--- a/kernel.hip
+++ b/kernel.hip
@@ -12,306 +12,9 @@
 
 __device__ __forceinline__ int cond_of_row(int r) { return r < TP ? 0 : 1 + ((r - TP) >> 10); }
 __device__ __forceinline__ void row_pos(int r, int& t, int& L) { if (r < TP) { t = r & 255; L = 256; } else { t = (r - TP) & 1023; L = 1024; } }
-__device__ __forceinline__ float silu_f(float x) { return x / (1.f + expf(-x)); }
-__device__ __forceinline__ float sigmoid_f(float x) { return 1.f / (1.f + expf(-x)); }
 __device__ __forceinline__ float softplus_f(float x) { return fmaxf(x, 0.f) + log1pf(expf(-fabsf(x))); }
-__device__ __forceinline__ float wave_sum(float v) {
-#pragma unroll
-    for (int o = 1; o < 64; o <<= 1) v += __shfl_xor(v, o);
-    return v;
-}
-
-__global__ void __launch_bounds__(256) nk_adaln(const float* __restrict__ c, const float* __restrict__ cctx, const float* __restrict__ w, const float* __restrict__ b, float* __restrict__ mods) {
-    __shared__ float s[5][DM];
-    const int l = blockIdx.y, n = blockIdx.x * 256 + threadIdx.x;
-    for (int i = threadIdx.x; i < 5 * DM; i += 256) { const int cc = i / DM, k = i % DM; const float v = cc == 0 ? cctx[k] : c[(cc - 1) * DM + k]; s[cc][k] = silu_f(v); }
-    __syncthreads();
-    const float* W = w + (size_t)l * DM * 6144;
-    float acc[5] = {0.f, 0.f, 0.f, 0.f, 0.f};
-    for (int k = 0; k < DM; ++k) { const float wv = W[(size_t)k * 6144 + n];
-#pragma unroll
-        for (int cc = 0; cc < 5; ++cc) acc[cc] += s[cc][k] * wv; }
-#pragma unroll
-    for (int cc = 0; cc < 5; ++cc) mods[((size_t)l * 5 + cc) * 6144 + n] = acc[cc] + b[l * 6144 + n];
-}
-
-__global__ void __launch_bounds__(256) nk_copy_x(const float* __restrict__ xp, const float* __restrict__ xs, float* __restrict__ x) {
-    const size_t i = (size_t)blockIdx.x * 256 + threadIdx.x;
-    const size_t half = (size_t)TP * DM / 4;
-    ((float4*)x)[i] = i < half ? ((const float4*)xp)[i] : ((const float4*)xs)[i - half];
-}
-
-__global__ void __launch_bounds__(256) nk_normmod(const float* __restrict__ x, const float* __restrict__ g, const float* __restrict__ mods_l, int sh_off, int sc_off, float* __restrict__ h) {
-    const int row = blockIdx.x * 4 + (threadIdx.x >> 6), lane = threadIdx.x & 63;
-    const float* xr = x + (size_t)row * DM; float v[16]; float ss = 0.f;
-#pragma unroll
-    for (int i = 0; i < 16; ++i) { v[i] = xr[lane + 64 * i]; ss += v[i] * v[i]; }
-    ss = wave_sum(ss); const float r = rsqrtf(ss * (1.f / DM) + EPS);
-    const float* m = mods_l + (size_t)cond_of_row(row) * 6144;
-#pragma unroll
-    for (int i = 0; i < 16; ++i) { const int k = lane + 64 * i; h[(size_t)row * DM + k] = v[i] * r * g[k] * (1.f + m[sc_off + k]) + m[sh_off + k]; }
-}
-
-template <int GLU>
-__global__ void __launch_bounds__(256) nk_gemm(const float* __restrict__ A, int lda, const float* __restrict__ B, int ldb, float* __restrict__ C, int ldc, int M, int N, int K, const float* __restrict__ bias) {
-    __shared__ float As[16][65], Bs[16][65], Us[16][65];
-    const int tx = threadIdx.x & 15, ty = threadIdx.x >> 4, m0 = blockIdx.y * 64, n0 = blockIdx.x * 64;
-    float acc[4][4] = {}, acu[4][4] = {};
-    for (int k0 = 0; k0 < K; k0 += 16) {
-        for (int i = threadIdx.x; i < 1024; i += 256) { const int r = i >> 4, kk = i & 15; As[kk][r] = A[(size_t)(m0 + r) * lda + k0 + kk]; }
-        for (int i = threadIdx.x; i < 1024; i += 256) { const int kk = i >> 6, cc = i & 63; const bool ok = n0 + cc < N; Bs[kk][cc] = ok ? B[(size_t)(k0 + kk) * ldb + n0 + cc] : 0.f;
-            if (GLU) Us[kk][cc] = ok ? B[(size_t)(k0 + kk) * ldb + N + n0 + cc] : 0.f; }
-        __syncthreads();
-#pragma unroll
-        for (int kk = 0; kk < 16; ++kk) { float a[4], b[4], u[4];
-#pragma unroll
-            for (int i = 0; i < 4; ++i) { a[i] = As[kk][ty * 4 + i]; b[i] = Bs[kk][tx * 4 + i]; u[i] = GLU ? Us[kk][tx * 4 + i] : 0.f; }
-#pragma unroll
-            for (int i = 0; i < 4; ++i)
-#pragma unroll
-                for (int j = 0; j < 4; ++j) { acc[i][j] += a[i] * b[j]; if (GLU) acu[i][j] += a[i] * u[j]; } }
-        __syncthreads();
-    }
-#pragma unroll
-    for (int i = 0; i < 4; ++i)
-#pragma unroll
-        for (int j = 0; j < 4; ++j) { const int n = n0 + tx * 4 + j; if (n < N) {
-            float v = acc[i][j] + (bias ? bias[n] : 0.f);
-            if (GLU) { const float u = acu[i][j] + (bias ? bias[N + n] : 0.f); v = GLU == 1 ? silu_f(v) * u : v * sigmoid_f(u); }
-            C[(size_t)(m0 + ty * 4 + i) * ldc + n] = v; } }
-}
-
-__global__ void __launch_bounds__(256) nk_resid(float* __restrict__ x, const float* __restrict__ o, const float* __restrict__ mods_l, int g_off) {
-    const size_t i = (size_t)blockIdx.x * 256 + threadIdx.x; const int row = (int)(i >> 10), k = (int)(i & 1023);
-    x[i] += mods_l[(size_t)cond_of_row(row) * 6144 + g_off + k] * o[i];
-}
-
-__global__ void __launch_bounds__(256) nk_mla_fin1(const float* __restrict__ latq, const float* __restrict__ latkv, const float* __restrict__ gq, const float* __restrict__ gkv,
-                                                   const float* __restrict__ cache_ckv_j  , float* __restrict__ qn, float* __restrict__ ckv, float* __restrict__ out, int j) {
-    const int row = blockIdx.x * 4 + (threadIdx.x >> 6), lane = threadIdx.x & 63;
-    if (row >= T) { const int b = (row - T) >> 8, s = (row - T) & 255;
-#pragma unroll
-        for (int i = 0; i < 4; ++i) ckv[(size_t)row * KVL + lane + 64 * i] = cache_ckv_j[((size_t)b * 2 * 256 + s) * 256 + lane + 64 * i];
-        return; }
-    float v[6]; float ss = 0.f;
-#pragma unroll
-    for (int i = 0; i < 6; ++i) { v[i] = latq[(size_t)row * QL + lane + 64 * i]; ss += v[i] * v[i]; }
-    ss = wave_sum(ss); float r = rsqrtf(ss * (1.f / QL) + EPS);
-#pragma unroll
-    for (int i = 0; i < 6; ++i) qn[(size_t)row * QL + lane + 64 * i] = v[i] * r * gq[lane + 64 * i];
-    ss = 0.f;
-#pragma unroll
-    for (int i = 0; i < 4; ++i) { v[i] = latkv[(size_t)row * 288 + lane + 64 * i]; ss += v[i] * v[i]; }
-    ss = wave_sum(ss); r = rsqrtf(ss * (1.f / KVL) + EPS);
-#pragma unroll
-    for (int i = 0; i < 4; ++i) { const float c = v[i] * r * gkv[lane + 64 * i]; ckv[(size_t)row * KVL + lane + 64 * i] = c;
-        if (row < TP) out[OUT_CKV + (((size_t)(row >> 8) * 2 + j) * 256 + (row & 255)) * 256 + lane + 64 * i] = c; }
-    if (row < TP && lane < 32) out[OUT_KPE + (((size_t)(row >> 8) * 2 + j) * 256 + (row & 255)) * 32 + lane] = latkv[(size_t)row * 288 + 256 + lane];
-}
 
 __device__ __forceinline__ float rope_inv(int i) { return i == 0 ? 1.f : i == 1 ? 0.31622776601683794f : i == 2 ? 0.1f : i == 3 ? 0.031622776601683794f : i == 4 ? 0.01f : i == 5 ? 0.0031622776601683794f : i == 6 ? 0.001f : 0.00031622776601683794f; }
-__device__ __forceinline__ void rope32(float* pe, int t) {
-    const int rr = t >> 6, cc = t & 63;
-#pragma unroll
-    for (int i = 0; i < 8; ++i) {
-        const float inv = rope_inv(i);
-        float a = (float)rr * inv, s = sinf(a), c = cosf(a);
-        float x1 = pe[i], x2 = pe[i + 8]; pe[i] = x1 * c - x2 * s; pe[i + 8] = x2 * c + x1 * s;
-        a = (float)cc * inv; s = sinf(a); c = cosf(a);
-        x1 = pe[16 + i]; x2 = pe[24 + i]; pe[16 + i] = x1 * c - x2 * s; pe[24 + i] = x2 * c + x1 * s;
-    }
-}
-__global__ void __launch_bounds__(256) nk_mla_fin2(const float* __restrict__ qraw, const float* __restrict__ kvraw, const float* __restrict__ latkv, const float* __restrict__ cache_kpe_j,
-                                                   const float* __restrict__ gqn, const float* __restrict__ gkn, float* __restrict__ Q, float* __restrict__ K) {
-    const int idx = blockIdx.x * 256 + threadIdx.x, row = idx >> 4, h = idx & 15;
-    const bool latent = row >= TP && row < T; const int tl = (row - TP) & 1023;
-    if (row < T) {
-        float q[96]; float ss = 0.f;
-#pragma unroll
-        for (int d = 0; d < 96; ++d) { q[d] = qraw[(size_t)row * 1536 + h * 96 + d]; ss += q[d] * q[d]; }
-        const float r = rsqrtf(ss * (1.f / 96) + EPS);
-#pragma unroll
-        for (int d = 0; d < 96; ++d) q[d] = q[d] * r * gqn[d];
-        if (latent) rope32(q + 64, tl);
-#pragma unroll
-        for (int d = 0; d < 96; ++d) Q[((size_t)row * 16 + h) * 96 + d] = q[d];
-    }
-    float k[96]; float ss = 0.f;
-#pragma unroll
-    for (int d = 0; d < 64; ++d) { k[d] = kvraw[(size_t)row * 2048 + h * 128 + d]; ss += k[d] * k[d]; }
-#pragma unroll
-    for (int d = 0; d < 32; ++d) { k[64 + d] = row < T ? latkv[(size_t)row * 288 + 256 + d] : cache_kpe_j[((size_t)((row - T) >> 8) * 2 * 256 + ((row - T) & 255)) * 32 + d]; ss += k[64 + d] * k[64 + d]; }
-    const float r = rsqrtf(ss * (1.f / 96) + EPS);
-#pragma unroll
-    for (int d = 0; d < 96; ++d) k[d] = k[d] * r * gkn[d];
-    if (latent) rope32(k + 64, tl);
-#pragma unroll
-    for (int d = 0; d < 96; ++d) K[((size_t)row * 16 + h) * 96 + d] = k[d];
-}
-
-__global__ void __launch_bounds__(64) nk_attn(const float* __restrict__ Q, const float* __restrict__ K, const float* __restrict__ KV  , float* __restrict__ O) {
-    __shared__ float Ks[32][96], Vs[32][64];
-    const int h = blockIdx.y, row = blockIdx.x * 64 + threadIdx.x;
-    float q[96];
-#pragma unroll
-    for (int d = 0; d < 96; ++d) q[d] = Q[((size_t)row * 16 + h) * 96 + d];
-    float o[64];
-#pragma unroll
-    for (int d = 0; d < 64; ++d) o[d] = 0.f;
-    float m = -INFINITY, l = 0.f;
-    int nkeys, kbase0, kbase1, n0;
-    const int r0 = blockIdx.x * 64;
-    if (r0 < TP) { nkeys = 256; n0 = 256; kbase0 = r0 & ~255; kbase1 = 0; }
-    else { const int b = (r0 - TP) >> 10; nkeys = 1280; n0 = 256; kbase0 = T + b * 256; kbase1 = TP + b * 1024; }
-    const float scale = rsqrtf(96.f);
-    for (int k0 = 0; k0 < nkeys; k0 += 32) {
-        __syncthreads();
-        for (int i = threadIdx.x; i < 32 * 96; i += 64) { const int kk = i / 96, d = i % 96; const int key = k0 + kk; const int kr = key < n0 ? kbase0 + key : kbase1 + key - n0; Ks[kk][d] = K[((size_t)kr * 16 + h) * 96 + d]; }
-        for (int i = threadIdx.x; i < 32 * 64; i += 64) { const int kk = i / 64, d = i % 64; const int key = k0 + kk; const int kr = key < n0 ? kbase0 + key : kbase1 + key - n0; Vs[kk][d] = KV[(size_t)kr * 2048 + h * 128 + 64 + d]; }
-        __syncthreads();
-        for (int kk = 0; kk < 32; ++kk) {
-            float s = 0.f;
-#pragma unroll
-            for (int d = 0; d < 96; ++d) s += q[d] * Ks[kk][d];
-            s *= scale;
-            const float mn = fmaxf(m, s), a = expf(m - mn), p = expf(s - mn);
-            l = l * a + p;
-#pragma unroll
-            for (int d = 0; d < 64; ++d) o[d] = o[d] * a + p * Vs[kk][d];
-            m = mn;
-        }
-    }
-    const float il = 1.f / l;
-#pragma unroll
-    for (int d = 0; d < 64; ++d) O[(size_t)row * DM + h * 64 + d] = o[d] * il;
-}
-
-__global__ void __launch_bounds__(256) nk_dwconv_ln(const float* __restrict__ u, const float* __restrict__ wdw, const float* __restrict__ bdw, const float* __restrict__ gln, const float* __restrict__ bln, float* __restrict__ v) {
-    const int row = blockIdx.x * 4 + (threadIdx.x >> 6), lane = threadIdx.x & 63;
-    int t, L; row_pos(row, t, L);
-    float y[16]; float s = 0.f;
-#pragma unroll
-    for (int i = 0; i < 16; ++i) { const int c = lane + 64 * i; float a = bdw[c];
-        for (int k = 0; k < 31; ++k) { const int tt = t + k - 15; if (tt >= 0 && tt < L) a += u[(size_t)(row + k - 15) * DM + c] * wdw[k * DM + c]; }
-        y[i] = a; s += a; }
-    const float mean = wave_sum(s) * (1.f / DM); float q = 0.f;
-#pragma unroll
-    for (int i = 0; i < 16; ++i) { y[i] -= mean; q += y[i] * y[i]; }
-    const float r = rsqrtf(wave_sum(q) * (1.f / DM) + EPS);
-#pragma unroll
-    for (int i = 0; i < 16; ++i) { const int c = lane + 64 * i; v[(size_t)row * DM + c] = silu_f(y[i] * r * gln[c] + bln[c]); }
-}
-
-__global__ void __launch_bounds__(256) nk_ssd_conv(const float* __restrict__ xpre  , const float* __restrict__ dtraw  , const float* __restrict__ wc, const float* __restrict__ bc, const float* __restrict__ dtb, float* __restrict__ xbc, float* __restrict__ dt) {
-    const size_t i = (size_t)blockIdx.x * 256 + threadIdx.x; const int row = (int)(i / 3136), c = (int)(i % 3136);
-    int t, L; row_pos(row, t, L);
-    if (c < SSCD) { float a = bc[c];
-#pragma unroll
-        for (int k = 0; k < 5; ++k) { const int tt = t + k - 2; if (tt >= 0 && tt < L) a += xpre[(size_t)(row + k - 2) * SSCD + c] * wc[k * SSCD + c]; }
-        xbc[(size_t)row * SSCD + c] = silu_f(a);
-    } else { const int e = c - SSCD; dt[(size_t)row * 64 + e] = softplus_f(dtraw[(size_t)row * 64 + e] + dtb[e]); }
-}
-__global__ void __launch_bounds__(64) nk_ssd_scan(const float* __restrict__ xbc, const float* __restrict__ dt, const float* __restrict__ alog, const float* __restrict__ dsk, const float* __restrict__ st0  ,
-                                                  float* __restrict__ y  , float* __restrict__ out, int dir) {
-    const int h = blockIdx.x, seq = blockIdx.y, p = threadIdx.x, g = h >> 3;
-    int r0, L; if (seq < 16) { r0 = seq * 256; L = 256; } else { r0 = TP + (seq - 16) * 1024; L = 1024; }
-    const float a = -expf(alog[dir * 32 + h]), dd = dsk[dir * 32 + h];
-    float hs[128];
-    if (seq < 16) {
-#pragma unroll
-        for (int n = 0; n < 128; ++n) hs[n] = 0.f;
-    } else { const float* s0 = st0 + ((((size_t)(seq - 16) * 2 + dir) * 32 + h) * 64 + p) * 128;
-#pragma unroll
-        for (int n = 0; n < 128; ++n) hs[n] = s0[n]; }
-    for (int s = 0; s < L; ++s) {
-        const int row = r0 + (dir == 0 ? s : L - 1 - s);
-        const float dtv = dt[(size_t)row * 64 + dir * 32 + h], da = expf(dtv * a), xv = xbc[(size_t)row * SSCD + h * 64 + p], dtx = dtv * xv;
-        const float* Bp = xbc + (size_t)row * SSCD + SSI + g * 128; const float* Cp = Bp + 512;
-        float acc = 0.f;
-#pragma unroll
-        for (int n = 0; n < 128; ++n) { hs[n] = hs[n] * da + dtx * Bp[n]; acc += Cp[n] * hs[n]; }
-        float* yp = y + (size_t)row * SSI + h * 64 + p; const float yv = acc + xv * dd; *yp = dir == 0 ? yv : *yp + yv;
-    }
-    if (seq < 16) { float* o = out + OUT_SSM + ((((size_t)seq * 2 + dir) * 32 + h) * 64 + p) * 128;
-#pragma unroll
-        for (int n = 0; n < 128; ++n) o[n] = hs[n]; }
-}
-__global__ void __launch_bounds__(256) nk_ssd_gate(const float* __restrict__ y, const float* __restrict__ z  , const float* __restrict__ gn, float* __restrict__ yn) {
-    const int row = blockIdx.x * 4 + (threadIdx.x >> 6), lane = threadIdx.x & 63;
-#pragma unroll
-    for (int g = 0; g < 4; ++g) { float v[8]; float ss = 0.f;
-#pragma unroll
-        for (int i = 0; i < 8; ++i) { const int c = g * 512 + lane + 64 * i; v[i] = y[(size_t)row * SSI + c] * silu_f(z[(size_t)row * SSI + c]); ss += v[i] * v[i]; }
-        const float r = rsqrtf(wave_sum(ss) * (1.f / 512) + EPS);
-#pragma unroll
-        for (int i = 0; i < 8; ++i) { const int c = g * 512 + lane + 64 * i; yn[(size_t)row * SSI + c] = v[i] * r * gn[c]; } }
-}
-
-struct In {
-    const float *x_prompt, *x_sample, *cache_ckv, *cache_kpe, *state_ssm, *c, *c_ctx, *w_ada, *b_ada, *g_norm1, *g_norm2,
-        *mla_w_dq, *mla_g_q, *mla_w_uq, *mla_w_dkv, *mla_g_kv, *mla_w_ukv, *mla_g_qn, *mla_g_kn, *mla_w_o,
-        *cv_w_pw1, *cv_b_pw1, *cv_w_dw, *cv_b_dw, *cv_g_ln, *cv_b_ln, *cv_w_pw2, *cv_b_pw2,
-        *ssd_w_in, *ssd_w_conv, *ssd_b_conv, *ssd_dt_bias, *ssd_a_log, *ssd_d, *ssd_g_norm, *ssd_w_out, *ffn_w_in, *ffn_w_out;
-};
-
-template <int GLU>
-static void ngemm(hipStream_t s, const float* A, int lda, const float* B, int ldb, float* C, int ldc, int M, int N, int K, const float* bias) {
-    nk_gemm<GLU><<<dim3((N + 63) / 64, M / 64), 256, 0, s>>>(A, lda, B, ldb, C, ldc, M, N, K, bias);
-}
-
-static void naive_forward(const In& I, float* out, float* ws, hipStream_t s, int start_sub) {
-    size_t off = 0; auto take = [&](size_t n) { float* p = ws + off; off += (n + 255) & ~(size_t)255; return p; };
-    float* mods = take(4 * 5 * 6144);
-    float* h = take((size_t)T * DM);
-    float* t2 = take((size_t)T * DM);
-    float* latkv = take((size_t)T * 288);
-    float* qn = take((size_t)T * QL);
-    float* ckv = take((size_t)(T + NCTX) * KVL);
-    float* dtb = take((size_t)T * 64);
-    float* dtraw = take((size_t)T * 64);
-    float* arena = ws + off;
-    float* latq = arena; float* qraw = latq + (size_t)T * QL; float* kvraw = qraw + (size_t)T * 1536; float* Qb = kvraw + (size_t)(T + NCTX) * 2048; float* Kb = Qb + (size_t)T * 1536;
-    float* t1 = arena;
-    float* zb = arena; float* xpre = zb + (size_t)T * SSI; float* xbc = xpre + (size_t)T * SSCD; float* yb = xpre;
-    float* x = out + OUT_YP;
-    nk_adaln<<<dim3(24, 4), 256, 0, s>>>(I.c, I.c_ctx, I.w_ada, I.b_ada, mods);
-    if (start_sub == 0) nk_copy_x<<<T * DM / 4 / 256, 256, 0, s>>>(I.x_prompt, I.x_sample, x);
-    for (int i = start_sub / 2; i < 4; ++i) {
-        const int kind = i % 3, j = i / 3; const float* ml = mods + (size_t)i * 5 * 6144;
-        if (2 * i >= start_sub) {
-        nk_normmod<<<T / 4, 256, 0, s>>>(x, I.g_norm1 + i * DM, ml, 0, 1024, h);
-        if (kind == 0) {
-            ngemm<0>(s, h, DM, I.mla_w_dq + (size_t)j * DM * QL, QL, latq, QL, T, QL, DM, nullptr);
-            ngemm<0>(s, h, DM, I.mla_w_dkv + (size_t)j * DM * 288, 288, latkv, 288, T, 288, DM, nullptr);
-            nk_mla_fin1<<<(T + NCTX) / 4, 256, 0, s>>>(latq, latkv, I.mla_g_q + j * QL, I.mla_g_kv + j * KVL, I.cache_ckv + (size_t)j * 65536, qn, ckv, out, j);
-            ngemm<0>(s, qn, QL, I.mla_w_uq + (size_t)j * QL * 1536, 1536, qraw, 1536, T, 1536, QL, nullptr);
-            ngemm<0>(s, ckv, KVL, I.mla_w_ukv + (size_t)j * KVL * 2048, 2048, kvraw, 2048, T + NCTX, 2048, KVL, nullptr);
-            nk_mla_fin2<<<(T + NCTX) * 16 / 256, 256, 0, s>>>(qraw, kvraw, latkv, I.cache_kpe + (size_t)j * 8192, I.mla_g_qn + j * 96, I.mla_g_kn + j * 96, Qb, Kb);
-            nk_attn<<<dim3(T / 64, 16), 64, 0, s>>>(Qb, Kb, kvraw, h);
-            ngemm<0>(s, h, DM, I.mla_w_o + (size_t)j * DM * DM, DM, t2, DM, T, DM, DM, nullptr);
-        } else if (kind == 1) {
-            ngemm<2>(s, h, DM, I.cv_w_pw1, 2048, t1, DM, T, DM, DM, I.cv_b_pw1);
-            nk_dwconv_ln<<<T / 4, 256, 0, s>>>(t1, I.cv_w_dw, I.cv_b_dw, I.cv_g_ln, I.cv_b_ln, h);
-            ngemm<0>(s, h, DM, I.cv_w_pw2, DM, t2, DM, T, DM, DM, I.cv_b_pw2);
-        } else {
-            ngemm<0>(s, h, DM, I.ssd_w_in, SSIN, zb, SSI, T, SSI, DM, nullptr);
-            ngemm<0>(s, h, DM, I.ssd_w_in + SSI, SSIN, xpre, SSCD, T, SSCD, DM, nullptr);
-            ngemm<0>(s, h, DM, I.ssd_w_in + SSI + SSCD, SSIN, dtraw, 64, T, 64, DM, nullptr);
-            nk_ssd_conv<<<T * 3136 / 256, 256, 0, s>>>(xpre, dtraw, I.ssd_w_conv, I.ssd_b_conv, I.ssd_dt_bias, xbc, dtb);
-            nk_ssd_scan<<<dim3(32, 20), 64, 0, s>>>(xbc, dtb, I.ssd_a_log, I.ssd_d, I.state_ssm, yb, out, 0);
-            nk_ssd_scan<<<dim3(32, 20), 64, 0, s>>>(xbc, dtb, I.ssd_a_log, I.ssd_d, I.state_ssm, yb, out, 1);
-            nk_ssd_gate<<<T / 4, 256, 0, s>>>(yb, zb, I.ssd_g_norm, xbc);
-            ngemm<0>(s, xbc, SSI, I.ssd_w_out, DM, t2, DM, T, DM, SSI, nullptr);
-        }
-        nk_resid<<<T * DM / 256, 256, 0, s>>>(x, t2, ml, 2048);
-        }
-        nk_normmod<<<T / 4, 256, 0, s>>>(x, I.g_norm2 + i * DM, ml, 3072, 4096, h);
-        ngemm<1>(s, h, DM, I.ffn_w_in + (size_t)i * DM * 5632, 5632, t1, FFH, T, FFH, DM, nullptr);
-        ngemm<0>(s, t1, FFH, I.ffn_w_out + (size_t)i * FFH * DM, DM, t2, DM, T, DM, FFH, nullptr);
-        nk_resid<<<T * DM / 256, 256, 0, s>>>(x, t2, ml, 5120);
-    }
-}
-
 
 __device__ __forceinline__ int olane() { int l; asm volatile("v_mbcnt_lo_u32_b32 %0, -1, 0\n\tv_mbcnt_hi_u32_b32 %0, -1, %0" : "=v"(l)); return l; }
 __device__ __forceinline__ int obid() { int b = blockIdx.x; asm volatile("" : "+s"(b)); return b; }
@@ -344,12 +47,9 @@
 };
 __device__ __forceinline__ unsigned cvt_pk_bf16(float lo, float hi) { unsigned r; asm volatile("v_cvt_pk_bf16_f32 %0, %1, %2" : "=v"(r) : "v"(lo), "v"(hi)); return r; }
 typedef unsigned u32x2 __attribute__((ext_vector_type(2)));
-#ifndef MK_WT
-#define MK_WT 0
-#endif
-__device__ __forceinline__ void st16(void* p, u32x4 v) { if (MK_WT) asm volatile("global_store_dwordx4 %0, %1, off sc1\n\ts_nop 1" :: "v"(p), "v"(v) : "memory"); else *(u32x4*)p = v; }
-__device__ __forceinline__ void st16f(void* p, f32x4 v) { if (MK_WT) asm volatile("global_store_dwordx4 %0, %1, off sc1\n\ts_nop 1" :: "v"(p), "v"(v) : "memory"); else *(f32x4*)p = v; }
-__device__ __forceinline__ void st8(void* p, u32x2 v) { if (MK_WT) asm volatile("global_store_dwordx2 %0, %1, off sc1\n\ts_nop 1" :: "v"(p), "v"(v) : "memory"); else *(u32x2*)p = v; }
+__device__ __forceinline__ void st16(void* p, u32x4 v) { *(u32x4*)p = v; }
+__device__ __forceinline__ void st16f(void* p, f32x4 v) { *(f32x4*)p = v; }
+__device__ __forceinline__ void st8(void* p, u32x2 v) { *(u32x2*)p = v; }
 __device__ __forceinline__ float fast_sigmoid(float x) { return __builtin_amdgcn_rcpf(1.f + __builtin_amdgcn_exp2f(-1.4426950408889634f * x)); }
 
 constexpr int SW_LD = 5632;
@@ -1101,12 +801,14 @@
         acum[(size_t)(row0 + i0) * 64 + e] = s0; acum[(size_t)(row0 + i1) * 64 + e] = s1;
     }
 }
-__device__ __forceinline__ void rp_ssd_gate(Frame& F, const float* y, const bf16* z, const float* gn, bf16* yn) {
+__device__ __forceinline__ void rp_ssd_gate(Frame& F, const bf16* y, const bf16* z, const float* gn, bf16* yn) {
     for (int row = F.gw; row < T; row += F.NGW) {
 #pragma unroll
         for (int g = 0; g < 4; ++g) { const int c0 = g * 512 + 8 * F.lane; float zz[8], v[8]; ld8(z + (size_t)row * 2048 + c0, zz);
-            const v4f y0 = *(const GAS v4f*)(y + (size_t)row * 2048 + c0), y1 = *(const GAS v4f*)(y + (size_t)row * 2048 + c0 + 4);
-            v[0] = y0.x; v[1] = y0.y; v[2] = y0.z; v[3] = y0.w; v[4] = y1.x; v[5] = y1.y; v[6] = y1.z; v[7] = y1.w; float ss = 0.f;
+            float yb[8]; ld8(y + (size_t)row * 2048 + c0, v); ld8(y + (size_t)(T + row) * 2048 + c0, yb);
+#pragma unroll
+            for (int i = 0; i < 8; ++i) v[i] += yb[i];
+            float ss = 0.f;
 #pragma unroll
             for (int i = 0; i < 8; ++i) { v[i] = v[i] * zz[i] / (1.f + __expf(-zz[i])); ss += v[i] * v[i]; }
             const float r = rsqrtf(wsum(ss, F.lane) * (1.f / 512) + EPS);
@@ -1123,7 +825,7 @@
 __device__ __forceinline__ unsigned a_cvtpk(float lo, float hi) { a_f32x2 v = {lo, hi}; a_bf16x2 b = __builtin_convertvector(v, a_bf16x2); return __builtin_bit_cast(unsigned, b); }
 __device__ __forceinline__ a_s16x4 a_vtr(const LAS unsigned char* p) { return __builtin_bit_cast(a_s16x4, __builtin_amdgcn_ds_read_tr16_b64_v4i16((LAS a_s16x4*)p)); }
 constexpr int AT_KS = 208, AT_VS = 192, AT_KB = 64 * AT_KS, AT_VB = 64 * AT_VS, AT_VOFF = 2 * AT_KB;
-__device__ __forceinline__ void at_tile(LAS unsigned char* lds, int buf, int lane, const a_bf16x8 (&qf)[6], a_f32x16& o0, a_f32x16& o1, float& m, float& l) {
+__device__ __forceinline__ void at_tile(Frame& F, LAS unsigned char* lds, int buf, int lane, const a_bf16x8 (&qf)[6], a_f32x16& o0, a_f32x16& o1, float& m, float& l) {
     const int r32 = lane & 31, hi = lane >> 5;
     a_f32x16 p0, p1;
 #pragma unroll
@@ -1132,6 +834,7 @@
 #pragma unroll
       for (int s = 0; s < 6; ++s) { const a_bf16x8 a0 = *(const LAS a_bf16x8*)(kp + 32 * s), a1 = *(const LAS a_bf16x8*)(kp + 32 * AT_KS + 32 * s);
           p0 = __builtin_amdgcn_mfma_f32_32x32x16_bf16(a0, qf[s], p0, 0, 0, 0); p1 = __builtin_amdgcn_mfma_f32_32x32x16_bf16(a1, qf[s], p1, 0, 0, 0); } }
+
     float mx = fmaxf(p0[0], p1[0]);
 #pragma unroll
     for (int r = 1; r < 16; ++r) mx = fmaxf(mx, fmaxf(p0[r], p1[r]));
@@ -1148,12 +851,14 @@
     pw[1] = (v4u){a_cvtpk(p0[8], p0[9]), a_cvtpk(p0[10], p0[11]), a_cvtpk(p0[12], p0[13]), a_cvtpk(p0[14], p0[15])};
     pw[2] = (v4u){a_cvtpk(p1[0], p1[1]), a_cvtpk(p1[2], p1[3]), a_cvtpk(p1[4], p1[5]), a_cvtpk(p1[6], p1[7])};
     pw[3] = (v4u){a_cvtpk(p1[8], p1[9]), a_cvtpk(p1[10], p1[11]), a_cvtpk(p1[12], p1[13]), a_cvtpk(p1[14], p1[15])};
+
     const LAS unsigned char* vp0 = lds + AT_VOFF + buf * AT_VB + (4 * hi + ((lane & 15) >> 2)) * AT_VS + (16 * ((lane >> 4) & 1) + 4 * (lane & 3)) * 2;
+    a_s16x4 vl0[4], vh0[4], vl1[4], vh1[4];
+#pragma unroll
+    for (int bs = 0; bs < 4; ++bs) { const LAS unsigned char* vq = vp0 + (16 * bs) * AT_VS; vl0[bs] = a_vtr(vq); vh0[bs] = a_vtr(vq + 8 * AT_VS); vl1[bs] = a_vtr(vq + 64); vh1[bs] = a_vtr(vq + 8 * AT_VS + 64); }
 #pragma unroll
     for (int bs = 0; bs < 4; ++bs) {
-        const LAS unsigned char* vq = vp0 + (16 * bs) * AT_VS;
-        const a_s16x4 l0 = a_vtr(vq), h0 = a_vtr(vq + 8 * AT_VS), l1 = a_vtr(vq + 64), h1 = a_vtr(vq + 8 * AT_VS + 64);
-        const a_bf16x8 v0 = (a_bf16x8){l0[0], l0[1], l0[2], l0[3], h0[0], h0[1], h0[2], h0[3]}, v1 = (a_bf16x8){l1[0], l1[1], l1[2], l1[3], h1[0], h1[1], h1[2], h1[3]};
+        const a_bf16x8 v0 = (a_bf16x8){vl0[bs][0], vl0[bs][1], vl0[bs][2], vl0[bs][3], vh0[bs][0], vh0[bs][1], vh0[bs][2], vh0[bs][3]}, v1 = (a_bf16x8){vl1[bs][0], vl1[bs][1], vl1[bs][2], vl1[bs][3], vh1[bs][0], vh1[bs][1], vh1[bs][2], vh1[bs][3]};
         const a_bf16x8 pb = __builtin_bit_cast(a_bf16x8, pw[bs]);
         o0 = __builtin_amdgcn_mfma_f32_32x32x16_bf16(v0, pb, o0, 0, 0, 0); o1 = __builtin_amdgcn_mfma_f32_32x32x16_bf16(v1, pb, o1, 0, 0, 0); }
 }
@@ -1185,14 +890,15 @@
         AT_LOAD(0, ka0, kb0, vv0); AT_LOAD(1, ka1, kb1, vv1);
         AT_STORE(0, ka0, kb0, vv0);
         LDS_BARRIER();
+
 #pragma unroll 1
         for (int t = 0; t < NT; t += 2) {
             if (t + 2 < NT) AT_LOAD(t + 2, ka0, kb0, vv0);
-            at_tile(lds, 0, lane, qf, o0, o1, m, l);
+            at_tile(F, lds, 0, lane, qf, o0, o1, m, l);
             AT_STORE(1, ka1, kb1, vv1);
             LDS_BARRIER();
             if (t + 3 < NT) AT_LOAD(t + 3, ka1, kb1, vv1);
-            at_tile(lds, 1, lane, qf, o0, o1, m, l);
+            at_tile(F, lds, 1, lane, qf, o0, o1, m, l);
             if (t + 2 < NT) AT_STORE(0, ka0, kb0, vv0);
             LDS_BARRIER();
         }
@@ -1205,13 +911,14 @@
         for (int g4 = 0; g4 < 4; ++g4) {
             v2u w0; w0.x = a_cvtpk(o0[4 * g4] * il, o0[4 * g4 + 1] * il); w0.y = a_cvtpk(o0[4 * g4 + 2] * il, o0[4 * g4 + 3] * il); *(GAS v2u*)(op + 8 * g4) = w0;
             v2u w1; w1.x = a_cvtpk(o1[4 * g4] * il, o1[4 * g4 + 1] * il); w1.y = a_cvtpk(o1[4 * g4 + 2] * il, o1[4 * g4 + 3] * il); *(GAS v2u*)(op + 32 + 8 * g4) = w1; }
+
     }
 }
 constexpr int SC_ST = 272, SC_XS = 144;
 constexpr int SC_C = 0, SC_B = 128 * SC_ST, SC_M = 2 * 128 * SC_ST, SC_H = 3 * 128 * SC_ST, SC_X = SC_H + 64 * SC_ST, SC_XW = SC_X + 128 * SC_XS, SC_ARR = SC_XW + 128 * SC_XS;
 static_assert(SC_ARR + 4 * 128 * 4 + 16 <= PTAB_OFF_C, "scan LDS map");
 __device__ __forceinline__ int a_crow(int r, int hi) { return (r & 3) + 8 * (r >> 2) + 4 * hi; }
-__device__ __forceinline__ void ph_scan(Frame& F, const bf16* xbc, const float* dt, const float* acg, const float* dsk, const float* st0, float* y, float* out) {
+__device__ __forceinline__ void ph_scan(Frame& F, const bf16* xbc, const float* dt, const float* acg, const float* dsk, const float* st0, bf16* y, float* out) {
     const int lane = F.lane, r32 = lane & 31, hi = lane >> 5, wave = F.wave, tid = F.tid;
     LAS unsigned char* lds = F.lds;
     LAS float* acum = (LAS float*)(lds + SC_ARR); LAS float* wj = acum + 128; LAS float* ei = acum + 256; LAS float* dtj = acum + 384; LAS float* misc = acum + 512;
@@ -1262,8 +969,11 @@
                     LDS_BARRIER();
 #pragma unroll 1
                     for (int tt = 0; tt < 2; ++tt) {
-                        const int tl = 2 * wave + tt, jb = tl >> 2, ibg = tl & 3;
-                        const bool dead = dir == 0 ? jb > ibg : jb < ibg;
+                        int lt = tt == 0 ? wave : (wave < 2 ? 8 + wave : 10 + (wave - 2));
+                        const int ta = lt == 0 ? 0 : lt == 1 ? 0 : lt == 2 ? 0 : lt == 3 ? 0 : lt == 4 ? 1 : lt == 5 ? 1 : lt == 6 ? 1 : lt == 7 ? 2 : lt == 8 ? 2 : lt == 9 ? 3 : lt == 10 ? 1 : lt == 11 ? 2 : lt == 12 ? 2 : lt == 13 ? 3 : lt == 14 ? 3 : 3;
+                        const int tb = lt == 0 ? 0 : lt == 1 ? 1 : lt == 2 ? 2 : lt == 3 ? 3 : lt == 4 ? 1 : lt == 5 ? 2 : lt == 6 ? 3 : lt == 7 ? 2 : lt == 8 ? 3 : lt == 9 ? 3 : lt == 10 ? 0 : lt == 11 ? 0 : lt == 12 ? 1 : lt == 13 ? 0 : lt == 14 ? 1 : 2;
+                        const int jb = dir == 0 ? ta : tb, ibg = dir == 0 ? tb : ta;
+                        const bool dead = lt >= 10;
                         a_f32x16 gt;
 #pragma unroll
                         for (int r = 0; r < 16; ++r) gt[r] = 0.f;
@@ -1272,9 +982,12 @@
 #pragma unroll
                             for (int s = 0; s < 8; ++s) gt = __builtin_amdgcn_mfma_f32_32x32x16_bf16(*(const LAS a_bf16x8*)(ap + 32 * s), *(const LAS a_bf16x8*)(bp + 32 * s), gt, 0, 0, 0);
                             const int i = 32 * ibg + r32; const float ai = acum[i];
+                            v4f aj[4], dj[4];
+#pragma unroll
+                            for (int g4 = 0; g4 < 4; ++g4) { aj[g4] = *(const LAS v4f*)(acum + 32 * jb + 8 * g4 + 4 * hi); dj[g4] = *(const LAS v4f*)(dtj + 32 * jb + 8 * g4 + 4 * hi); }
 #pragma unroll
                             for (int r = 0; r < 16; ++r) { const int j = 32 * jb + a_crow(r, hi); const bool keep = dir == 0 ? j <= i : j >= i;
-                                const float e = __builtin_amdgcn_exp2f(fminf(ai - acum[j], 0.f) * 1.4426950408889634f) * dtj[j];
+                                const float e = __builtin_amdgcn_exp2f(fminf(ai - aj[r >> 2][r & 3], 0.f) * 1.4426950408889634f) * dj[r >> 2][r & 3];
                                 gt[r] = keep ? gt[r] * e + (j == i ? dd : 0.f) : 0.f; }
                         }
 #pragma unroll
@@ -1296,9 +1009,12 @@
                       for (int s = 0; s < 8; ++s) { const a_s16x4 l0 = a_vtr(xp + (16 * s) * SC_XS), h0 = a_vtr(xp + (16 * s + 4) * SC_XS);
                           const a_bf16x8 xb = (a_bf16x8){l0[0], l0[1], l0[2], l0[3], h0[0], h0[1], h0[2], h0[3]};
                           yd = __builtin_amdgcn_mfma_f32_32x32x16_bf16(*(const LAS a_bf16x8*)(ap + 32 * s), xb, yd, 0, 0, 0); } }
-                    { float* yp = y + (size_t)(row0 + 32 * ib) * 2048 + hd * 64 + 32 * pb + r32;
-#pragma unroll
-                      for (int r = 0; r < 16; ++r) { const int i = a_crow(r, hi); const float v = yd[r] + ei[32 * ib + i] * yo[r]; float* p = yp + (size_t)i * 2048; *p = dir == 0 ? v : *p + v; } }
+                    { bf16* yp = y + (size_t)dir * T * 2048 + (size_t)(row0 + 32 * ib) * 2048 + hd * 64 + 32 * pb + r32;
+                      v4f e4[4];
+#pragma unroll
+                      for (int g4 = 0; g4 < 4; ++g4) e4[g4] = *(const LAS v4f*)(ei + 32 * ib + 8 * g4 + 4 * hi);
+#pragma unroll
+                      for (int r = 0; r < 16; ++r) { const int i = a_crow(r, hi); const float v = yd[r] + e4[r >> 2][r & 3] * yo[r]; yp[(size_t)i * 2048] = (bf16)f2bf(v); } }
                     { const float dec = misc[0];
 #pragma unroll
                       for (int r = 0; r < 16; ++r) hacc[r] *= dec;
@@ -1330,12 +1046,6 @@
     else if (ph <= 21) { layer = 2; const int r = ph - 15; op = r == 0 ? OP_G_SSI : r == 1 ? OP_SSCONV : r == 2 ? OP_SCAN : r == 3 ? OP_GATE : r == 4 ? OP_G_SSO : r == 5 ? OP_G_FF1 : OP_G_FF2; }
     else { layer = 3; const int r = ph - 22; op = r == 0 ? OP_G_LAT : r == 1 ? OP_FIN1 : r == 2 ? OP_G_QKV : r == 3 ? OP_FIN2 : r == 4 ? OP_ATTN : r == 5 ? OP_G_WO : r == 6 ? OP_G_FF1 : OP_G_FF2; }
 }
-#ifndef MK_REPEAT_MASK
-#define MK_REPEAT_MASK 0u
-#endif
-#ifndef MK_DOUBLE_BAR
-#define MK_DOUBLE_BAR 0
-#endif
 struct MArgs { const float* in[38]; float* out; unsigned char* ws; int ph_lo, ph_hi; };
 constexpr int PTAB_OFF = PTAB_OFF_C;
 __global__ void __launch_bounds__(NTHR, 2) mega_fwd(MArgs args) {
@@ -1350,7 +1060,7 @@
     __syncthreads();
     XcdBarrier bar = xcd_barrier_post((unsigned*)((unsigned char*)ldp(PT0, PT_WS) + WS_CTL) + CW_BAR, MISC + 8);
     const int wave0 = __builtin_amdgcn_readfirstlane(threadIdx.x >> 6);
-    const int ph_hi = args.ph_hi; bool redo_ = false;
+    const int ph_hi = args.ph_hi;
     for (int ph = args.ph_lo; ph < ph_hi; ++ph) {
         Frame F;
         { int w = wave0; asm volatile("" : "+s"(w)); F.wave = w; }
@@ -1391,7 +1101,6 @@
             else { g = pg8::Gemm{(const bf16*)(ws + A_ACT), (const bf16*)(ws + W_FF + layer * FF_WB + FW_OUT), T, 1024, 2816}; goff = 5120; }
             pg8::StaticOrder S; S.init(T, 2 * 1024, F.G, F.bx);
             float* xdst = x;
-            if (MK_REPEAT_MASK != 0u && !redo_ && ((MK_REPEAT_MASK >> op) & 1u)) xdst = (float*)(ws + WS_AR + 160 * MiB);
             const int sn_ = 2 * layer + (op == OP_G_FF2 ? 2 : 1);
             pg8::EpiResid<1> E{rlo, rhi, xdst, (const float*)(ws + WS_MODS) + (size_t)layer * 5 * 6144, goff, bias,
                                sn_ < 8 ? (bf16*)(ws + WS_H) : nullptr, (const float*)(ws + WS_GT) + (size_t)(sn_ & 7) * 5 * 1024, (float*)(ws + WS_STAT) + (sn_ & 7) * 8192};
@@ -1404,22 +1113,16 @@
         case OP_G_SSI: { unsigned char* ws = WSP; pg8::Gemm g{(const bf16*)(ws + WS_H), (const bf16*)(ws + W_SSI), T, 5376, 1024}; pg8::StaticOrder S; S.init(T, 5376, F.G, F.bx);
             const int s_ = 2 * layer; pg8::EpiSsdIn E{(bf16*)(ws + A_Z), (bf16*)(ws + A_XPRE), (float*)(ws + A_DTRAW), (const float*)(ws + WS_STAT) + s_ * 8192, (const float*)(ws + WS_SW) + (size_t)s_ * 5 * 5632}; pg8::gemm_phase<pg8::EpiSsdIn, pg8::StaticOrder, true, true>(F.lds, g, S, E, F.wave); } break;
         case OP_SSCONV: { unsigned char* ws = WSP; rp_ssd_conv(F, (const bf16*)(ws + A_XPRE), (const float*)(ws + A_DTRAW), INP(I_SSWC), INP(I_SSBC), INP(I_SSDTB), INP(I_SSAL), (bf16*)(ws + A_XBC), (float*)(ws + A_DT), (float*)(ws + A_ACUM)); } break;
-        case OP_SCAN: { unsigned char* ws = WSP; ph_scan(F, (const bf16*)(ws + A_XBC), (const float*)(ws + A_DT), (const float*)(ws + A_ACUM), INP(I_SSD), INP(I_SSM), (float*)(ws + A_Y), OUTP); } break;
-        case OP_GATE: { unsigned char* ws = WSP; rp_ssd_gate(F, (const float*)(ws + A_Y), (const bf16*)(ws + A_Z), INP(I_SSGN), (bf16*)(ws + A_YN)); } break;
+        case OP_SCAN: { unsigned char* ws = WSP; ph_scan(F, (const bf16*)(ws + A_XBC), (const float*)(ws + A_DT), (const float*)(ws + A_ACUM), INP(I_SSD), INP(I_SSM), (bf16*)(ws + A_Y), OUTP); } break;
+        case OP_GATE: { unsigned char* ws = WSP; rp_ssd_gate(F, (const bf16*)(ws + A_Y), (const bf16*)(ws + A_Z), INP(I_SSGN), (bf16*)(ws + A_YN)); } break;
         default: break;
         }
-        if (MK_REPEAT_MASK != 0u) { if (!redo_ && ((MK_REPEAT_MASK >> op) & 1u)) { redo_ = true; xcd_barrier(bar); --ph; continue; } redo_ = false; }
-        if (ph + 1 < ph_hi) { xcd_barrier(bar); if (MK_DOUBLE_BAR) xcd_barrier(bar); }
-    }
-}
-
-#ifndef MK_PHASES
-#define MK_PHASES 30
-#endif
-#ifndef MK_PER_PHASE
-#define MK_PER_PHASE 0
-#endif
-static int sub_after_phases(int p) { return p >= 30 ? 8 : 0; }
+
+        if (ph + 1 < ph_hi) xcd_barrier(bar);
+
+    }
+}
+
 extern "C" void kernel_launch(void* const* d_in, const int* in_sizes, int n_in, void* d_out, int out_size, void* d_ws, size_t ws_size, hipStream_t stream) {
     static int grid = 0;
     if (grid == 0) {
@@ -1430,15 +1133,10 @@
         grid = cus;
     }
     if (grid < 0) return;
-    In I; const float** p = (const float**)&I;
-    for (int i = 0; i < 38; ++i) p[i] = (const float*)d_in[i];
     (void)hipMemsetAsync((char*)d_ws + WS_CTL, 0, CTL_ZERO_BYTES, stream);
     MArgs a{};
     for (int i = 0; i < 38; ++i) a.in[i] = (const float*)d_in[i];
     a.out = (float*)d_out; a.ws = (unsigned char*)d_ws;
-    const int nph = MK_PHASES;
-    if (MK_PER_PHASE) { for (int ph = 0; ph < nph; ++ph) { a.ph_lo = ph; a.ph_hi = ph + 1; hipLaunchKernelGGL(mega_fwd, dim3(grid), dim3(NTHR), LDS_BYTES, stream, a); } }
-    else { a.ph_lo = 0; a.ph_hi = nph; hipLaunchKernelGGL(mega_fwd, dim3(grid), dim3(NTHR), LDS_BYTES, stream, a); }
-    const int sub = sub_after_phases(nph);
-    if (sub < 8) naive_forward(I, (float*)d_out, (float*)d_ws, stream, sub);
-}
+    a.ph_lo = 0; a.ph_hi = NPHASE;
+    hipLaunchKernelGGL(mega_fwd, dim3(grid), dim3(NTHR), LDS_BYTES, stream, a);
+}
```

New measurement: 1.802 ms. 1.03x faster.
